# Performance work log

Hardware: AMD Instinct MI355X
Metric: run time of the kernel (lower is better)

Reference implementation:

```python
"""Hybrid YOCO-style decoder trunk: one inference step for a prompt group and a sample group.

Layers 0..N_A_LAYERS-1: chunked spatial-gating token MLP (gMLP SGU, causal 128-chunks) + ConvFFN.
The residual stream after the last of these layers (including its ConvFFN) produces ONE shared
MLA key/value side: normalised compressed latent c_kv and a decoupled rotary key k_rope.
Layers N_A_LAYERS..DEPTH-1: multi-head latent attention (own query side) over that shared latent + ConvFFN.
Every sub-layer uses sandwich RMSNorm: x = x + post_norm(f(pre_norm(x))).

Inputs:
  x_prompt   (BATCH, SEQ, D_MODEL)        positions 0..SEQ-1
  x_sample   (DEC_BATCH, DEC_SEQ, D_MODEL) positions PAST_LEN..PAST_LEN+DEC_SEQ-1
  cache_ckv  (N_POOL, PAGE_SIZE, KV_LORA)  paged shared MLA latent rows
  cache_kr   (N_POOL, PAGE_SIZE, QK_ROPE)  paged shared rotary key rows
  state_conv (DEPTH, DEC_BATCH, CONV_W-1, 2*D_FF) last up-projected rows of every ConvFFN
  page_table (DEC_BATCH, PAST_LEN // PAGE_SIZE) int32 logical->physical page map
  followed by the weights.
Output tuple:
  y_prompt          (BATCH, SEQ, D_MODEL)
  y_sample          (DEC_BATCH, DEC_SEQ, D_MODEL)
  new_ckv_prompt    (BATCH, SEQ, KV_LORA)
  new_kr_prompt     (BATCH, SEQ, QK_ROPE)
  new_conv_prompt   (DEPTH, BATCH, CONV_W-1, 2*D_FF)
  new_ckv_sample    (DEC_BATCH, DEC_SEQ, KV_LORA)
  new_kr_sample     (DEC_BATCH, DEC_SEQ, QK_ROPE)
  new_conv_sample   (DEPTH, DEC_BATCH, CONV_W-1, 2*D_FF)
  new_chunkv_sample (N_A_LAYERS, DEC_BATCH, DEC_SEQ, SGU_WIDTH) v rows opening the new 128-chunk
"""
import jax, jax.numpy as jnp
from jax import lax

D_MODEL = 1024
BATCH = 8
SEQ = 2048
DEPTH = 4
DEC_BATCH = 128
DEC_SEQ = 1
PAST_LEN = 8192
PAGE_SIZE = 128

N_A_LAYERS = DEPTH // 2
N_B_LAYERS = DEPTH - N_A_LAYERS
CHUNK = 128
SGU_WIDTH = 2 * D_MODEL
SGU_GROUPS = 8
SGU_GROUP_DIM = SGU_WIDTH // SGU_GROUPS
N_HEADS = 8
QK_NOPE = 128
QK_ROPE = 64
V_HEAD = 128
Q_LORA = D_MODEL // 2
KV_LORA = D_MODEL // 4
ROPE_THETA = 10000.0
Q_BLOCK = 128
ATTN_SCALE = (QK_NOPE + QK_ROPE) ** -0.5
D_FF = 11 * D_MODEL // 4
CONV_W = 3
EPS = 1e-6


def rms_norm(x, g):
    xf = x.astype(jnp.float32)
    y = xf * lax.rsqrt(jnp.mean(xf * xf, axis=-1, keepdims=True) + EPS)
    return (y * g.astype(jnp.float32)).astype(x.dtype)


def rope(x, pos):
    half = QK_ROPE // 2
    inv = 1.0 / (ROPE_THETA ** (jnp.arange(half, dtype=jnp.float32) / half))
    ang = pos.astype(jnp.float32)[:, None] * inv[None, :]
    shp = (ang.shape[0],) + (1,) * (x.ndim - 3) + (half,)
    cos, sin = jnp.cos(ang).reshape(shp), jnp.sin(ang).reshape(shp)
    xf = x.astype(jnp.float32)
    x1, x2 = xf[..., :half], xf[..., half:]
    return jnp.concatenate([x1 * cos - x2 * sin, x2 * cos + x1 * sin], axis=-1).astype(x.dtype)


def sgu_mixer(h, w_in, sgu_g, w_s, b_s, w_out):
    """h (N,T,D), sequence starts at a chunk boundary. Returns (y (N,T,D), v (N,T,SGU_WIDTH))."""
    n, t, _ = h.shape
    z = jax.nn.gelu(h @ w_in, approximate=False)
    u, v = jnp.split(z, 2, axis=-1)
    v = rms_norm(v, sgu_g)
    cl = CHUNK if t >= CHUNK else t
    pad = (-t) % cl
    n_chunks = (t + pad) // cl
    vp = jnp.pad(v, ((0, 0), (0, pad), (0, 0))).reshape(n, n_chunks, cl, SGU_GROUPS, SGU_GROUP_DIM)
    causal = jnp.tril(jnp.ones((cl, cl), dtype=bool))
    wm = jnp.where(causal[None], w_s[:, :cl, :cl], 0)
    s = jnp.einsum('gts,ncsgd->nctgd', wm, vp) + b_s[:, :cl].T[:, :, None]
    s = s.reshape(n, n_chunks * cl, SGU_WIDTH)[:, :t]
    return (u * s) @ w_out, v


def conv_ffn(h, conv_prev, w_up, conv_w, conv_b, w_down):
    """Gated MLP with causal depthwise conv (width CONV_W) on the up-projection."""
    t = h.shape[1]
    a = h @ w_up
    ap = jnp.concatenate([conv_prev.astype(a.dtype), a], axis=1)
    c = conv_b + ap[:, 0:t] * conv_w[0]
    for k in range(1, CONV_W):
        c = c + ap[:, k:k + t] * conv_w[k]
    g, u = jnp.split(c, 2, axis=-1)
    return (jax.nn.gelu(g, approximate=True) * u) @ w_down, ap[:, t:]


def kv_side(h, pos, kv_in_g, w_dkv, kv_g):
    """Shared MLA key/value side: normalised latent (N,T,KV_LORA) and rotary key (N,T,QK_ROPE)."""
    kv = rms_norm(h, kv_in_g) @ w_dkv
    return rms_norm(kv[..., :KV_LORA], kv_g), rope(kv[..., KV_LORA:], pos)


def mla_attend(q_lat, q_pe, q_pos, ckv, kr, k_pos):
    """Causal softmax over latent keys, sweeping query blocks.
    q_lat (N,T,H,KV_LORA), q_pe (N,T,H,QK_ROPE), ckv (N,S,KV_LORA), kr (N,S,QK_ROPE)."""
    n, t = q_lat.shape[:2]
    qb = Q_BLOCK if t % Q_BLOCK == 0 else t
    nb = t // qb

    def block(args):
        ql, qp, pq = args
        s = (jnp.einsum('nthc,nsc->nhts', ql, ckv, preferred_element_type=jnp.float32)
             + jnp.einsum('nthr,nsr->nhts', qp, kr, preferred_element_type=jnp.float32)) * ATTN_SCALE
        s = jnp.where(k_pos[None, None, None, :] <= pq[None, None, :, None], s, -jnp.inf)
        p = jax.nn.softmax(s, axis=-1).astype(ckv.dtype)
        return jnp.einsum('nhts,nsc->nthc', p, ckv)

    qlb = q_lat.reshape(n, nb, qb, N_HEADS, KV_LORA).transpose(1, 0, 2, 3, 4)
    qpb = q_pe.reshape(n, nb, qb, N_HEADS, QK_ROPE).transpose(1, 0, 2, 3, 4)
    out = lax.map(block, (qlb, qpb, q_pos.reshape(nb, qb)))
    return out.transpose(1, 0, 2, 3, 4).reshape(n, t, N_HEADS, KV_LORA)


def mla_mixer(h, pos, ckv, kr, k_pos, w_dq, q_g, w_uq, w_uk, w_uv, w_o):
    n, t, _ = h.shape
    cq = rms_norm(h @ w_dq, q_g)
    q = (cq @ w_uq).reshape(n, t, N_HEADS, QK_NOPE + QK_ROPE)
    q_pe = rope(q[..., QK_NOPE:], pos)
    q_lat = jnp.einsum('nthd,chd->nthc', q[..., :QK_NOPE], w_uk)
    o_lat = mla_attend(q_lat, q_pe, pos, ckv, kr, k_pos)
    o = jnp.einsum('nthc,chd->nthd', o_lat, w_uv).reshape(n, t, N_HEADS * V_HEAD)
    return o @ w_o


def run_group(x, pos, past_ckv, past_kr, conv_prev, p):
    """Runs DEPTH layers. past_ckv/past_kr are None for the prompt group."""
    v_rows, conv_new = [], []
    ckv_new = kr_new = ckv_all = kr_all = k_pos = None
    for layer in range(DEPTH):
        if layer == N_A_LAYERS:
            ckv_new, kr_new = kv_side(x, pos, p['kv_in_g'], p['w_dkv'], p['kv_g'])
            if past_ckv is None:
                ckv_all, kr_all, k_pos = ckv_new, kr_new, pos
            else:
                past_len = past_ckv.shape[1]
                ckv_all = jnp.concatenate([past_ckv.astype(ckv_new.dtype), ckv_new], axis=1)
                kr_all = jnp.concatenate([past_kr.astype(kr_new.dtype), kr_new], axis=1)
                k_pos = jnp.concatenate([jnp.arange(past_len, dtype=jnp.int32), pos])
        h = rms_norm(x, p['pre_mix_g'][layer])
        if layer < N_A_LAYERS:
            m, v = sgu_mixer(h, p['w_in_a'][layer], p['sgu_g'][layer], p['w_s'][layer],
                             p['b_s'][layer], p['w_out_a'][layer])
            v_rows.append(v)
        else:
            j = layer - N_A_LAYERS
            m = mla_mixer(h, pos, ckv_all, kr_all, k_pos, p['w_dq'][j], p['q_g'][j], p['w_uq'][j],
                          p['w_uk'], p['w_uv'], p['w_o'][j])
        x = x + rms_norm(m, p['post_mix_g'][layer])
        h = rms_norm(x, p['pre_ffn_g'][layer])
        f, cs = conv_ffn(h, conv_prev[layer], p['w_up'][layer], p['conv_w'][layer],
                         p['conv_b'][layer], p['w_down'][layer])
        conv_new.append(cs)
        x = x + rms_norm(f, p['post_ffn_g'][layer])
    return x, ckv_new, kr_new, jnp.stack(conv_new), jnp.stack(v_rows)


def setup_inputs(seed: int = 0) -> dict:
    key = jax.random.key(seed)
    ks = iter(jax.random.split(key, 40))
    f32 = jnp.float32

    def nrm(shape, scale):
        return jax.random.normal(next(ks), shape, f32) * scale

    def gain(shape):
        return 1.0 + 0.1 * jax.random.normal(next(ks), shape, f32)

    n_pages = PAST_LEN // PAGE_SIZE
    n_used = DEC_BATCH * n_pages
    n_pool = n_used + max(1, n_used // 4)
    page_table = jax.random.permutation(next(ks), n_pool)[:n_used].reshape(DEC_BATCH, n_pages).astype(jnp.int32)
    return {
        'x_prompt': nrm((BATCH, SEQ, D_MODEL), 1.0),
        'x_sample': nrm((DEC_BATCH, DEC_SEQ, D_MODEL), 1.0),
        'cache_ckv': nrm((n_pool, PAGE_SIZE, KV_LORA), 1.0),
        'cache_kr': nrm((n_pool, PAGE_SIZE, QK_ROPE), 1.0),
        'state_conv': nrm((DEPTH, DEC_BATCH, CONV_W - 1, 2 * D_FF), 1.0),
        'page_table': page_table,
        'pre_mix_g': gain((DEPTH, D_MODEL)),
        'post_mix_g': gain((DEPTH, D_MODEL)),
        'pre_ffn_g': gain((DEPTH, D_MODEL)),
        'post_ffn_g': gain((DEPTH, D_MODEL)),
        'w_in_a': nrm((N_A_LAYERS, D_MODEL, 2 * SGU_WIDTH), D_MODEL ** -0.5),
        'sgu_g': gain((N_A_LAYERS, SGU_WIDTH)),
        'w_s': nrm((N_A_LAYERS, SGU_GROUPS, CHUNK, CHUNK), CHUNK ** -0.5),
        'b_s': gain((N_A_LAYERS, SGU_GROUPS, CHUNK)),
        'w_out_a': nrm((N_A_LAYERS, SGU_WIDTH, D_MODEL), SGU_WIDTH ** -0.5),
        'kv_in_g': gain((D_MODEL,)),
        'w_dkv': nrm((D_MODEL, KV_LORA + QK_ROPE), D_MODEL ** -0.5),
        'kv_g': gain((KV_LORA,)),
        'w_uk': nrm((KV_LORA, N_HEADS, QK_NOPE), KV_LORA ** -0.5),
        'w_uv': nrm((KV_LORA, N_HEADS, V_HEAD), KV_LORA ** -0.5),
        'w_dq': nrm((N_B_LAYERS, D_MODEL, Q_LORA), D_MODEL ** -0.5),
        'q_g': gain((N_B_LAYERS, Q_LORA)),
        'w_uq': nrm((N_B_LAYERS, Q_LORA, N_HEADS * (QK_NOPE + QK_ROPE)), Q_LORA ** -0.5),
        'w_o': nrm((N_B_LAYERS, N_HEADS * V_HEAD, D_MODEL), (N_HEADS * V_HEAD) ** -0.5),
        'w_up': nrm((DEPTH, D_MODEL, 2 * D_FF), D_MODEL ** -0.5),
        'conv_w': nrm((DEPTH, CONV_W, 2 * D_FF), CONV_W ** -0.5),
        'conv_b': nrm((DEPTH, 2 * D_FF), 0.01),
        'w_down': nrm((DEPTH, D_FF, D_MODEL), D_FF ** -0.5),
    }


def reference(x_prompt, x_sample, cache_ckv, cache_kr, state_conv, page_table,
              pre_mix_g, post_mix_g, pre_ffn_g, post_ffn_g,
              w_in_a, sgu_g, w_s, b_s, w_out_a,
              kv_in_g, w_dkv, kv_g, w_uk, w_uv,
              w_dq, q_g, w_uq, w_o,
              w_up, conv_w, conv_b, w_down):
    p = dict(pre_mix_g=pre_mix_g, post_mix_g=post_mix_g, pre_ffn_g=pre_ffn_g, post_ffn_g=post_ffn_g,
             w_in_a=w_in_a, sgu_g=sgu_g, w_s=w_s, b_s=b_s, w_out_a=w_out_a,
             kv_in_g=kv_in_g, w_dkv=w_dkv, kv_g=kv_g, w_uk=w_uk, w_uv=w_uv,
             w_dq=w_dq, q_g=q_g, w_uq=w_uq, w_o=w_o,
             w_up=w_up, conv_w=conv_w, conv_b=conv_b, w_down=w_down)

    bp, tp, _ = x_prompt.shape
    pos_p = jnp.arange(tp, dtype=jnp.int32)
    conv0 = jnp.zeros((DEPTH, bp, CONV_W - 1, 2 * D_FF), x_prompt.dtype)
    y_prompt, new_ckv_prompt, new_kr_prompt, new_conv_prompt, _ = run_group(
        x_prompt, pos_p, None, None, conv0, p)

    nb, n_pages = page_table.shape
    past_len = n_pages * PAGE_SIZE
    past_ckv = cache_ckv[page_table].reshape(nb, past_len, KV_LORA)
    past_kr = cache_kr[page_table].reshape(nb, past_len, QK_ROPE)
    pos_s = past_len + jnp.arange(x_sample.shape[1], dtype=jnp.int32)
    y_sample, new_ckv_sample, new_kr_sample, new_conv_sample, new_chunkv_sample = run_group(
        x_sample, pos_s, past_ckv, past_kr, state_conv, p)

    return (y_prompt, y_sample, new_ckv_prompt, new_kr_prompt, new_conv_prompt,
            new_ckv_sample, new_kr_sample, new_conv_sample, new_chunkv_sample)
```

## Files before the change

### kernel.hip

```cpp
#include <hip/hip_runtime.h>
#include <cstdio>
#include <cstdint>

constexpr int D_MODEL = 1024, BATCH = 8, SEQ = 2048, DEPTH = 4, DEC_BATCH = 128, PAST_LEN = 8192, PAGE = 128;
constexpr int N_A = 2, CHUNK = 128, SGU_W = 2048, SGU_G = 8, SGU_GD = 256;
constexpr int NH = 8, QK_NOPE = 128, QK_ROPE = 64, V_HEAD = 128, Q_LORA = 512, KV_LORA = 256;
constexpr int D_FF = 2816, FF2 = 5632;
constexpr float EPS = 1e-6f;
constexpr int MP = BATCH * SEQ;
constexpr int MS = DEC_BATCH;
constexpr int NPAGES = PAST_LEN / PAGE;

__device__ __forceinline__ float block_sum_256(float v, float* red) {
    for (int o = 32; o >= 1; o >>= 1) v += __shfl_xor(v, o);
    const int w = threadIdx.x >> 6;
    __syncthreads();
    if ((threadIdx.x & 63) == 0) red[w] = v;
    __syncthreads();
    float s = red[0] + red[1] + red[2] + red[3];
    return s;
}
__device__ __forceinline__ float block_max_256(float v, float* red) {
    for (int o = 32; o >= 1; o >>= 1) v = fmaxf(v, __shfl_xor(v, o));
    const int w = threadIdx.x >> 6;
    __syncthreads();
    if ((threadIdx.x & 63) == 0) red[w] = v;
    __syncthreads();
    return fmaxf(fmaxf(red[0], red[1]), fmaxf(red[2], red[3]));
}

__global__ void __launch_bounds__(256) nk_rmsnorm(const float* in, int ldi, const float* g, float* out, int ldo, int D) {
    __shared__ float red[4];
    const float* r = in + (size_t)blockIdx.x * ldi; float* o = out + (size_t)blockIdx.x * ldo;
    float s = 0.f;
    for (int i = threadIdx.x; i < D; i += 256) { const float v = r[i]; s += v * v; }
    s = block_sum_256(s, red);
    const float rstd = rsqrtf(s / (float)D + EPS);
    for (int i = threadIdx.x; i < D; i += 256) o[i] = r[i] * rstd * g[i];
}
__global__ void __launch_bounds__(256) nk_resid_rmsnorm(float* x, const float* m, const float* g, int D) {
    __shared__ float red[4];
    const float* r = m + (size_t)blockIdx.x * D; float* o = x + (size_t)blockIdx.x * D;
    float s = 0.f;
    for (int i = threadIdx.x; i < D; i += 256) { const float v = r[i]; s += v * v; }
    s = block_sum_256(s, red);
    const float rstd = rsqrtf(s / (float)D + EPS);
    for (int i = threadIdx.x; i < D; i += 256) o[i] += r[i] * rstd * g[i];
}

template <bool TB>
__global__ void __launch_bounds__(256) nk_gemm(const float* __restrict__ A, int lda, const float* __restrict__ B, int ldb, float* C, int ldc, int M, int N, int K, int accum) {
    __shared__ float As[16][65];
    __shared__ float Bs[16][65];
    const int tx = threadIdx.x & 15, ty = threadIdx.x >> 4;
    const int m0 = blockIdx.y * 64, n0 = blockIdx.x * 64;
    float acc[4][4];
#pragma unroll
    for (int i = 0; i < 4; ++i)
#pragma unroll
        for (int j = 0; j < 4; ++j) acc[i][j] = 0.f;
    for (int k0 = 0; k0 < K; k0 += 16) {
#pragma unroll
        for (int i = 0; i < 4; ++i) { const int idx = threadIdx.x + i * 256; const int r = idx >> 4, c = idx & 15; As[c][r] = A[(size_t)(m0 + r) * lda + k0 + c]; }
        if (TB) {
#pragma unroll
            for (int i = 0; i < 4; ++i) { const int idx = threadIdx.x + i * 256; const int r = idx >> 4, c = idx & 15; Bs[c][r] = B[(size_t)(n0 + r) * ldb + k0 + c]; }
        } else {
#pragma unroll
            for (int i = 0; i < 4; ++i) { const int idx = threadIdx.x + i * 256; const int r = idx >> 6, c = idx & 63; Bs[r][c] = B[(size_t)(k0 + r) * ldb + n0 + c]; }
        }
        __syncthreads();
#pragma unroll
        for (int kk = 0; kk < 16; ++kk) {
            float a[4], b[4];
#pragma unroll
            for (int i = 0; i < 4; ++i) { a[i] = As[kk][ty * 4 + i]; b[i] = Bs[kk][tx * 4 + i]; }
#pragma unroll
            for (int i = 0; i < 4; ++i)
#pragma unroll
                for (int j = 0; j < 4; ++j) acc[i][j] += a[i] * b[j];
        }
        __syncthreads();
    }
#pragma unroll
    for (int i = 0; i < 4; ++i)
#pragma unroll
        for (int j = 0; j < 4; ++j) { float* p = C + (size_t)(m0 + ty * 4 + i) * ldc + n0 + tx * 4 + j; *p = accum ? (*p + acc[i][j]) : acc[i][j]; }
}

__global__ void nk_gelu_exact(float* z, size_t n) {
    for (size_t i = (size_t)blockIdx.x * blockDim.x + threadIdx.x; i < n; i += (size_t)gridDim.x * blockDim.x) { const float v = z[i]; z[i] = 0.5f * v * (1.0f + erff(v * 0.70710678118654752f)); }
}

__global__ void __launch_bounds__(256) nk_sgu(const float* Z, const float* ws_, const float* bs_, float* G2, int cl) {
    const int chunk = blockIdx.x, g = blockIdx.y, d = threadIdx.x;
    const float* w = ws_ + (size_t)g * CHUNK * CHUNK; const float* b = bs_ + (size_t)g * CHUNK;
    for (int t = 0; t < cl; ++t) {
        float acc = 0.f;
        for (int s = 0; s <= t; ++s) acc += w[t * CHUNK + s] * Z[(size_t)(chunk * cl + s) * 4096 + 2048 + g * 256 + d];
        acc += b[t];
        const size_t row = (size_t)(chunk * cl + t);
        G2[row * 2048 + g * 256 + d] = Z[row * 4096 + g * 256 + d] * acc;
    }
}

__device__ __forceinline__ float gelu_tanh_f(float x) { const float u = 0.7978845608028654f * (x + 0.044715f * x * x * x); return 0.5f * x * (1.0f + tanhf(u)); }
__global__ void nk_conv_gate(const float* A, const float* prev, const float* cw, const float* cb, float* GU, float* newconv, int nb, int T) {
    const size_t total = (size_t)nb * T * D_FF;
    for (size_t i = (size_t)blockIdx.x * blockDim.x + threadIdx.x; i < total; i += (size_t)gridDim.x * blockDim.x) {
        const int j = (int)(i % D_FF); const size_t row = i / D_FF; const int t = (int)(row % T), b = (int)(row / T);
        float c2[2];
#pragma unroll
        for (int half = 0; half < 2; ++half) {
            const int col = j + half * D_FF; float c = cb[col];
#pragma unroll
            for (int k = 0; k < 3; ++k) { const int tt = t + k - 2; float v;
                if (tt >= 0) v = A[((size_t)b * T + tt) * FF2 + col]; else v = prev ? prev[((size_t)b * 2 + (tt + 2)) * FF2 + col] : 0.f;
                c += v * cw[k * FF2 + col]; }
            c2[half] = c; }
        GU[row * D_FF + j] = gelu_tanh_f(c2[0]) * c2[1];
    }
    const size_t tot2 = (size_t)nb * 2 * FF2;
    for (size_t i = (size_t)blockIdx.x * blockDim.x + threadIdx.x; i < tot2; i += (size_t)gridDim.x * blockDim.x) {
        const int col = (int)(i % FF2); const int r = (int)((i / FF2) % 2); const int b = (int)(i / (2 * FF2));
        const int tt = T - 2 + r; float v;
        if (tt >= 0) v = A[((size_t)b * T + tt) * FF2 + col]; else v = prev ? prev[((size_t)b * 2 + (tt + 2)) * FF2 + col] : 0.f;
        newconv[i] = v;
    }
}

__global__ void nk_rope(const float* X, int ldx, int col0, int cstride, int nblk, float* Y, int ldy, int ycol0, int ycstride, int M, int T, int pos0) {
    const size_t total = (size_t)M * nblk * 32;
    for (size_t i = (size_t)blockIdx.x * blockDim.x + threadIdx.x; i < total; i += (size_t)gridDim.x * blockDim.x) {
        const int k = (int)(i % 32); const int blk = (int)((i / 32) % nblk); const size_t row = i / (32 * nblk);
        const int pos = pos0 + (int)(row % T);
        const float inv = 1.0f / powf(10000.0f, (float)k / 32.0f);
        const float ang = (float)pos * inv;
        float sn, cs; sincosf(ang, &sn, &cs);
        const float x1 = X[row * ldx + col0 + blk * cstride + k], x2 = X[row * ldx + col0 + blk * cstride + k + 32];
        Y[row * ldy + ycol0 + blk * ycstride + k] = x1 * cs - x2 * sn;
        Y[row * ldy + ycol0 + blk * ycstride + k + 32] = x2 * cs + x1 * sn;
    }
}
__global__ void nk_copy2d(const float* X, int ldx, float* Y, int ldy, int rows, int cols) {
    const size_t total = (size_t)rows * cols;
    for (size_t i = (size_t)blockIdx.x * blockDim.x + threadIdx.x; i < total; i += (size_t)gridDim.x * blockDim.x) { const size_t r = i / cols; const int c = (int)(i % cols); Y[r * ldy + c] = X[r * ldx + c]; }
}
__global__ void __launch_bounds__(256) nk_softmax_causal(float* S, int T, float scale) {
    __shared__ float red[4];
    const int t = blockIdx.x; float* r = S + (size_t)t * T;
    float mx = -3.0e38f;
    for (int s = threadIdx.x; s <= t; s += 256) mx = fmaxf(mx, r[s] * scale);
    mx = block_max_256(mx, red);
    float sum = 0.f;
    for (int s = threadIdx.x; s < T; s += 256) { float p = 0.f; if (s <= t) p = __expf(r[s] * scale - mx); r[s] = p; sum += p; }
    sum = block_sum_256(sum, red);
    const float inv = 1.0f / sum;
    for (int s = threadIdx.x; s <= t; s += 256) r[s] *= inv;
}

constexpr int SKEYS = PAST_LEN + 1, SLD = 8200;
__global__ void __launch_bounds__(256) nk_sattn_scores(const float* QL, const float* QP, const float* cache_ckv, const float* cache_kr, const int* page_table, const float* CKVn, const float* KRn, float* Ss, float scale) {
    __shared__ float q[8][320];
    const int b = blockIdx.x;
    for (int i = threadIdx.x; i < 8 * 320; i += 256) { const int h = i / 320, c = i % 320; q[h][c] = c < 256 ? QL[((size_t)b * 8 + h) * 256 + c] : QP[((size_t)b * 8 + h) * 64 + (c - 256)]; }
    __syncthreads();
    for (int key = threadIdx.x; key < SKEYS; key += 256) {
        const float *cr, *kr;
        if (key < PAST_LEN) { const int page = page_table[b * NPAGES + key / PAGE]; const size_t slot = (size_t)page * PAGE + (key % PAGE); cr = cache_ckv + slot * KV_LORA; kr = cache_kr + slot * QK_ROPE; }
        else { cr = CKVn + (size_t)b * KV_LORA; kr = KRn + (size_t)b * QK_ROPE; }
        float acc[8];
#pragma unroll
        for (int h = 0; h < 8; ++h) acc[h] = 0.f;
        for (int c = 0; c < 256; ++c) { const float kv = cr[c];
#pragma unroll
            for (int h = 0; h < 8; ++h) acc[h] += q[h][c] * kv; }
        for (int c = 0; c < 64; ++c) { const float kv = kr[c];
#pragma unroll
            for (int h = 0; h < 8; ++h) acc[h] += q[h][256 + c] * kv; }
#pragma unroll
        for (int h = 0; h < 8; ++h) Ss[((size_t)b * 8 + h) * SLD + key] = acc[h] * scale;
    }
}
__global__ void __launch_bounds__(256) nk_sattn_softmax(float* Ss) {
    __shared__ float red[4];
    float* r = Ss + (size_t)blockIdx.x * SLD;
    float mx = -3.0e38f;
    for (int s = threadIdx.x; s < SKEYS; s += 256) mx = fmaxf(mx, r[s]);
    mx = block_max_256(mx, red);
    float sum = 0.f;
    for (int s = threadIdx.x; s < SKEYS; s += 256) { const float p = __expf(r[s] - mx); r[s] = p; sum += p; }
    sum = block_sum_256(sum, red);
    const float inv = 1.0f / sum;
    for (int s = threadIdx.x; s < SKEYS; s += 256) r[s] *= inv;
}
__global__ void __launch_bounds__(256) nk_sattn_pv(const float* Ss, const float* cache_ckv, const int* page_table, const float* CKVn, float* OL) {
    const int b = blockIdx.x, c = threadIdx.x;
    float acc[8];
#pragma unroll
    for (int h = 0; h < 8; ++h) acc[h] = 0.f;
    for (int key = 0; key < SKEYS; ++key) {
        const float* cr;
        if (key < PAST_LEN) { const int page = page_table[b * NPAGES + key / PAGE]; cr = cache_ckv + ((size_t)page * PAGE + (key % PAGE)) * KV_LORA; } else cr = CKVn + (size_t)b * KV_LORA;
        const float v = cr[c];
#pragma unroll
        for (int h = 0; h < 8; ++h) acc[h] += Ss[((size_t)b * 8 + h) * SLD + key] * v;
    }
#pragma unroll
    for (int h = 0; h < 8; ++h) OL[((size_t)b * 8 + h) * 256 + c] = acc[h];
}

namespace pg8 {
#define PG8_LAS __attribute__((address_space(3)))
typedef unsigned short bf16_t;
typedef short bf16x8 __attribute__((ext_vector_type(8)));
typedef float f32x4 __attribute__((ext_vector_type(4)));
typedef unsigned u32x4 __attribute__((ext_vector_type(4)));
constexpr int BM = 256, BK = 64, HALF = 128, HTB = HALF * BK * 2  , STAGE_BYTES = 8 * HTB, NXCD = 8, WGM = 8;

__host__ __device__ __forceinline__ int lds_byte(int r, int c) { const int st = (r >> 4) * 2 + (c >> 5), rr = r & 15, cc = c & 31, ob = rr * 64 + cc * 2; return st * 1024 + (ob ^ (((ob >> 9) & 1) << 5)); }
__host__ __device__ __forceinline__ void stage_rc(int b, int& R, int& C) { const int st = b / 1024, sb = b % 1024, swz = sb ^ (((sb >> 9) & 1) << 5); R = (st >> 1) * 16 + swz / 64; C = (st & 1) * 32 + (swz % 64) / 2; }
__host__ __device__ __forceinline__ int perm32(int rho) { const int n = rho >> 4, i = rho & 15; return 8 * (i >> 2) + 4 * n + (i & 3); }

__device__ __forceinline__ int lane_id_opaque() { int l; asm volatile("v_mbcnt_lo_u32_b32 %0, -1, 0\n\tv_mbcnt_hi_u32_b32 %0, -1, %0" : "=v"(l)); return l; }
struct Unit { int pm, pn; };
struct Gemm { const bf16_t* A; const bf16_t* Bt; int M, N, K; };

struct StaticOrder {
    int nM, nN, nwg, G, c;
    __host__ __device__ void init(int M, int N, int G_, int c_) { nM = M / BM; nN = N / BM; nwg = nM * nN; G = G_; c = c_; }
    __host__ __device__ bool next(int i, Unit& u) const {
        const long L = (long)i * G + c; if (L >= nwg) return false;
        int wgid = (int)L; { const int q = nwg / NXCD, r = nwg % NXCD, xcd = wgid % NXCD, off = wgid / NXCD; wgid = (xcd < r ? xcd * (q + 1) : r * (q + 1) + (xcd - r) * q) + off; }
        const int nig = WGM * nN, gid = wgid / nig, fm = gid * WGM, gsz = (nM - fm) < WGM ? (nM - fm) : WGM;
        u.pm = fm + ((wgid % nig) % gsz); u.pn = (wgid % nig) / gsz; return true;
    }
    __device__ __forceinline__ void a_ready(const Unit&) const {}
    __device__ __forceinline__ void done(const Unit&) const {}
};

__device__ __forceinline__ unsigned cvt_pk_bf16(float lo, float hi) { unsigned r; asm volatile("v_cvt_pk_bf16_f32 %0, %1, %2" : "=v"(r) : "v"(lo), "v"(hi)); return r; }
typedef float f32x2 __attribute__((ext_vector_type(2)));
__device__ __forceinline__ f32x2 gelu_pk(f32x2 v) {
    const f32x2 av = __builtin_elementwise_abs(v), d = av * 0.2316418882f + 1.0f;
    f32x2 t; t.x = __builtin_amdgcn_rcpf(d.x); t.y = __builtin_amdgcn_rcpf(d.y);
    f32x2 q = t * 0.5307027145f + (-0.7265760135f); q = q * t + 0.7107068705f; q = q * t + (-0.142248368f); q = q * t + 0.127414796f; q = q * t;
    const f32x2 s = (v * v) * (-0.72134752044f);
    f32x2 e; e.x = __builtin_amdgcn_exp2f(s.x); e.y = __builtin_amdgcn_exp2f(s.y);
    const f32x2 m = v * (q * e), r = v - m;
    f32x2 o; o.x = v.x < 0.f ? m.x : r.x; o.y = v.y < 0.f ? m.y : r.y; return o;
}

__device__ __forceinline__ float half_reduce_fq(float s) { s += __shfl_xor(s, 16); s += __shfl_xor(s, 32); return s; }
struct EpiF32SS {
    static constexpr bool PERM = false, AFTER_DRAIN = false;
    float* C; int ldc; float* ss; int ssld;
    __device__ __forceinline__ void operator()(const f32x4 (&acc)[2][2][4][2], const Unit& u, int wr, int wc, int fr, int fq) const {
        const int row0 = u.pm * BM + wr * 64 + fr, col0 = u.pn * BM + wc * 32 + 4 * fq;
#pragma unroll
        for (int ai = 0; ai < 2; ++ai)
#pragma unroll
            for (int m = 0; m < 4; ++m) { const int row = row0 + ai * HALF + m * 16; float* rowp = C + (size_t)row * ldc + col0; float s = 0.f;
#pragma unroll
                for (int bj = 0; bj < 2; ++bj)
#pragma unroll
                    for (int n = 0; n < 2; ++n) { const f32x4 v = acc[ai][bj][m][n]; *(f32x4*)(rowp + bj * HALF + n * 16) = v; s += (v[0] * v[0] + v[1] * v[1]) + (v[2] * v[2] + v[3] * v[3]); }
                s = half_reduce_fq(s);
                if (fq == 0) ss[(size_t)row * ssld + u.pn * 4 + wc] = s; }
    }
};
struct EpiZ {
    static constexpr bool PERM = true, AFTER_DRAIN = false;
    bf16_t* U; bf16_t* V; const float* rstd; float* vss;
    __device__ __forceinline__ void operator()(const f32x4 (&acc)[2][2][4][2], const Unit& u, int wr, int wc, int fr, int fq) const {
        const int row0 = u.pm * BM + wr * 64 + fr; const bool isv = u.pn >= 8; bf16_t* base = isv ? V : U; const int col0 = (u.pn & 7) * BM + wc * 32 + 8 * fq;
#pragma unroll
        for (int ai = 0; ai < 2; ++ai)
#pragma unroll
            for (int m = 0; m < 4; ++m) { const int row = row0 + ai * HALF + m * 16; const float rs = rstd[row]; bf16_t* rowp = base + (size_t)row * 2048 + col0; float s = 0.f;
#pragma unroll
                for (int bj = 0; bj < 2; ++bj) { f32x4 v0 = acc[ai][bj][m][0] * rs, v1 = acc[ai][bj][m][1] * rs;
                    { f32x2 a = gelu_pk((f32x2){v0[0], v0[1]}), b = gelu_pk((f32x2){v0[2], v0[3]}), c = gelu_pk((f32x2){v1[0], v1[1]}), d = gelu_pk((f32x2){v1[2], v1[3]});
                      v0 = (f32x4){a.x, a.y, b.x, b.y}; v1 = (f32x4){c.x, c.y, d.x, d.y}; }
                    s += (v0[0] * v0[0] + v0[1] * v0[1]) + (v0[2] * v0[2] + v0[3] * v0[3]) + (v1[0] * v1[0] + v1[1] * v1[1]) + (v1[2] * v1[2] + v1[3] * v1[3]);
                    u32x4 w; w.x = cvt_pk_bf16(v0[0], v0[1]); w.y = cvt_pk_bf16(v0[2], v0[3]); w.z = cvt_pk_bf16(v1[0], v1[1]); w.w = cvt_pk_bf16(v1[2], v1[3]);
                    *(u32x4*)(rowp + bj * HALF) = w; }
                if (isv) { s = half_reduce_fq(s); if (fq == 0) vss[(size_t)row * 32 + (u.pn - 8) * 4 + wc] = s; } }
    }
};
struct EpiUp {
    static constexpr bool PERM = true, AFTER_DRAIN = false;
    bf16_t* AB; const float* rstd; float* conv_out;
    __device__ __forceinline__ void operator()(const f32x4 (&acc)[2][2][4][2], const Unit& u, int wr, int wc, int fr, int fq) const {
        const int row0 = u.pm * BM + wr * 64 + fr, col0 = u.pn * BM + wc * 32 + 8 * fq;
#pragma unroll
        for (int ai = 0; ai < 2; ++ai)
#pragma unroll
            for (int m = 0; m < 4; ++m) { const int row = row0 + ai * HALF + m * 16; const float rs = rstd[row]; bf16_t* rowp = AB + (size_t)row * 5632 + col0; const int t = row & 2047;
#pragma unroll
                for (int bj = 0; bj < 2; ++bj) { const f32x4 v0 = acc[ai][bj][m][0] * rs, v1 = acc[ai][bj][m][1] * rs;
                    u32x4 w; w.x = cvt_pk_bf16(v0[0], v0[1]); w.y = cvt_pk_bf16(v0[2], v0[3]); w.z = cvt_pk_bf16(v1[0], v1[1]); w.w = cvt_pk_bf16(v1[2], v1[3]);
                    *(u32x4*)(rowp + bj * HALF) = w;
                    if (t >= 2046) { float* o = conv_out + ((size_t)(row >> 11) * 2 + (t - 2046)) * 5632 + col0 + bj * HALF; *(f32x4*)o = v0; *(f32x4*)(o + 4) = v1; } } }
    }
};
struct EpiDq {
    static constexpr bool PERM = true, AFTER_DRAIN = false;
    bf16_t* CQ; const float* rstd; float* cqss; float* KVR;
    __device__ __forceinline__ void operator()(const f32x4 (&acc)[2][2][4][2], const Unit& u, int wr, int wc, int fr, int fq) const {
        const int row0 = u.pm * BM + wr * 64 + fr, col0 = u.pn * BM + wc * 32 + 8 * fq; const bool iscq = u.pn < 2;
#pragma unroll
        for (int ai = 0; ai < 2; ++ai)
#pragma unroll
            for (int m = 0; m < 4; ++m) { const int row = row0 + ai * HALF + m * 16; const float rs = rstd[row]; float s = 0.f;
#pragma unroll
                for (int bj = 0; bj < 2; ++bj) { const f32x4 v0 = acc[ai][bj][m][0] * rs, v1 = acc[ai][bj][m][1] * rs; const int c = col0 + bj * HALF;
                    if (iscq) { s += (v0[0] * v0[0] + v0[1] * v0[1]) + (v0[2] * v0[2] + v0[3] * v0[3]) + (v1[0] * v1[0] + v1[1] * v1[1]) + (v1[2] * v1[2] + v1[3] * v1[3]);
                        u32x4 w; w.x = cvt_pk_bf16(v0[0], v0[1]); w.y = cvt_pk_bf16(v0[2], v0[3]); w.z = cvt_pk_bf16(v1[0], v1[1]); w.w = cvt_pk_bf16(v1[2], v1[3]);
                        *(u32x4*)(CQ + (size_t)row * 512 + c) = w; }
                    else if (c - 512 < 320) { float* o = KVR + (size_t)row * 320 + (c - 512); *(f32x4*)o = v0; *(f32x4*)(o + 4) = v1; } }
                if (iscq) { s = half_reduce_fq(s); if (fq == 0) cqss[(size_t)row * 8 + u.pn * 4 + wc] = s; } }
    }
};
struct EpiQ {
    static constexpr bool PERM = true, AFTER_DRAIN = false;
    bf16_t* Q; const float* cqss; const float* rope;
    __device__ __forceinline__ void operator()(const f32x4 (&acc)[2][2][4][2], const Unit& u, int wr, int wc, int fr, int fq) const {
        const int row0 = u.pm * BM + wr * 64 + fr, col0 = u.pn * BM + wc * 32 + 8 * fq;
#pragma unroll
        for (int ai = 0; ai < 2; ++ai)
#pragma unroll
            for (int m = 0; m < 4; ++m) { const int row = row0 + ai * HALF + m * 16; const f32x4 p0 = *(const f32x4*)(cqss + (size_t)row * 8), p1 = *(const f32x4*)(cqss + (size_t)row * 8 + 4);
                const float rs = rsqrtf(((p0[0] + p0[1]) + (p0[2] + p0[3]) + (p1[0] + p1[1]) + (p1[2] + p1[3])) * (1.0f / 512.0f) + 1e-6f); const int pos = row & 2047;
#pragma unroll
                for (int bj = 0; bj < 2; ++bj) { f32x4 v0 = acc[ai][bj][m][0] * rs, v1 = acc[ai][bj][m][1] * rs; const int c = col0 + bj * HALF; const int cin = c % 192;
                    if (cin >= 128) { const int i0 = (cin - 128) >> 1; const f32x4 t0 = *(const f32x4*)(rope + ((size_t)pos * 32 + i0) * 2), t1 = *(const f32x4*)(rope + ((size_t)pos * 32 + i0 + 2) * 2);
                        const f32x4 a = v0, b = v1;
                        v0[0] = a[0] * t0[0] - a[1] * t0[1]; v0[1] = a[1] * t0[0] + a[0] * t0[1]; v0[2] = a[2] * t0[2] - a[3] * t0[3]; v0[3] = a[3] * t0[2] + a[2] * t0[3];
                        v1[0] = b[0] * t1[0] - b[1] * t1[1]; v1[1] = b[1] * t1[0] + b[0] * t1[1]; v1[2] = b[2] * t1[2] - b[3] * t1[3]; v1[3] = b[3] * t1[2] + b[2] * t1[3]; }
                    u32x4 w; w.x = cvt_pk_bf16(v0[0], v0[1]); w.y = cvt_pk_bf16(v0[2], v0[3]); w.z = cvt_pk_bf16(v1[0], v1[1]); w.w = cvt_pk_bf16(v1[2], v1[3]);
                    *(u32x4*)(Q + (size_t)row * 1536 + c) = w; } }
    }
};
struct EpiBf {
    static constexpr bool PERM = true, AFTER_DRAIN = false;
    bf16_t* O; int ldc;
    __device__ __forceinline__ void operator()(const f32x4 (&acc)[2][2][4][2], const Unit& u, int wr, int wc, int fr, int fq) const {
        const int row0 = u.pm * BM + wr * 64 + fr, col0 = u.pn * BM + wc * 32 + 8 * fq;
#pragma unroll
        for (int ai = 0; ai < 2; ++ai)
#pragma unroll
            for (int m = 0; m < 4; ++m) { bf16_t* rowp = O + (size_t)(row0 + ai * HALF + m * 16) * ldc + col0;
#pragma unroll
                for (int bj = 0; bj < 2; ++bj) { const f32x4 v0 = acc[ai][bj][m][0], v1 = acc[ai][bj][m][1];
                    u32x4 w; w.x = cvt_pk_bf16(v0[0], v0[1]); w.y = cvt_pk_bf16(v0[2], v0[3]); w.z = cvt_pk_bf16(v1[0], v1[1]); w.w = cvt_pk_bf16(v1[2], v1[3]);
                    *(u32x4*)(rowp + bj * HALF) = w; } }
    }
};
template <class Epi, class Sched, bool ALIGN_EPI = false, bool SP2 = false>
__device__ __forceinline__ void gemm_phase(PG8_LAS unsigned char* lds, const Gemm g, const Sched& S, const Epi& E, const int wave_id_) {
    const int tid_ = wave_id_ * 64 + lane_id_opaque();
    const int tid = tid_, wid = __builtin_amdgcn_readfirstlane(tid >> 6), lane = tid & 63, wr = wid >> 2, wc = wid & 3, fr = lane & 15, fq = lane >> 4;
    const int K = g.K, nt = K / BK;
    unsigned voffA[2], voffB[2];
#pragma unroll
    for (int i = 0; i < 2; ++i) { int R, C; stage_rc(tid * 16 + i * 8192, R, C); const int Rb = Epi::PERM ? ((R & ~31) + perm32(R & 31)) : R;
        voffA[i] = (unsigned)(R * K + C) * 2u; voffB[i] = (unsigned)(Rb * K + C) * 2u; }
    const size_t kstep = (size_t)(BK * 2);
    const size_t hstep = (size_t)HALF * K * 2;
    const size_t tstep = 2 * hstep;
    const unsigned ldsw = (unsigned)wid * 1024u;
    const int aoff = lds_byte(wr * 64 + fr, fq * 8), boff = lds_byte(wc * 32 + fr, fq * 8);
#define PG8_SA(b, h) (((b) * 2 + (h)) * HTB)
#define PG8_SB(b, h) ((4 + (b) * 2 + (h)) * HTB)
#define PG8_STAGE(bufoff, gbase, voff) do { _Pragma("unroll") for (int _i = 0; _i < 2; ++_i) \
        __builtin_amdgcn_global_load_lds((const unsigned*)((const char*)(gbase) + (voff)[_i]), (PG8_LAS unsigned*)(lds + (bufoff) + ldsw + _i * 8192), 16, 0, 0); } while (0)
#define PG8_LDA(dst, b, h) do { _Pragma("unroll") for (int m = 0; m < 4; ++m) _Pragma("unroll") for (int k = 0; k < 2; ++k) dst[m][k] = *(const PG8_LAS bf16x8*)(lds + PG8_SA(b, h) + aoff + m * 2048 + k * 1024); } while (0)
#define PG8_LDB(dst, b, h) do { _Pragma("unroll") for (int n = 0; n < 2; ++n) _Pragma("unroll") for (int k = 0; k < 2; ++k) dst[n][k] = *(const PG8_LAS bf16x8*)(lds + PG8_SB(b, h) + boff + n * 2048 + k * 1024); } while (0)
#define PG8_MMA(ai, bj, At, Bt) do { __builtin_amdgcn_s_setprio(1); _Pragma("unroll") for (int m = 0; m < 4; ++m) _Pragma("unroll") for (int n = 0; n < 2; ++n) _Pragma("unroll") for (int k = 0; k < 2; ++k) \
        acc[ai][bj][m][n] = __builtin_amdgcn_mfma_f32_16x16x32_bf16(Bt[n][k], At[m][k], acc[ai][bj][m][n], 0, 0, 0); __builtin_amdgcn_s_setprio(0); } while (0)
#define PG8_WAIT_V(n) asm volatile("s_waitcnt vmcnt(" #n ")" ::: "memory")
#define PG8_WAIT_L(n) asm volatile("s_waitcnt lgkmcnt(" #n ")" ::: "memory")
#define PG8_BAR __builtin_amdgcn_s_barrier()
#define PG8_SCHED __builtin_amdgcn_sched_barrier(0)
    Unit cur, nxt; int ui = 0;
    if (!S.next(0, cur)) return;
    f32x4 acc[2][2][4][2];
#pragma unroll
    for (int a = 0; a < 2; ++a)
#pragma unroll
        for (int b = 0; b < 2; ++b)
#pragma unroll
            for (int m = 0; m < 4; ++m)
#pragma unroll
                for (int n = 0; n < 2; ++n) acc[a][b][m][n] = (f32x4){0.f, 0.f, 0.f, 0.f};
    bf16x8 At[4][2], B0[2][2], B1[2][2];
    const char* cA = (const char*)g.A + (size_t)cur.pm * tstep; const char* cB = (const char*)g.Bt + (size_t)cur.pn * tstep;
    S.a_ready(cur);
    if constexpr (SP2) {
        PG8_STAGE(PG8_SB(0, 0), cB, voffB); PG8_STAGE(PG8_SB(0, 1), cB + hstep, voffB); PG8_STAGE(PG8_SA(0, 0), cA, voffA); PG8_STAGE(PG8_SA(0, 1), cA + hstep, voffA);
        if (wr == 1) PG8_BAR;
        PG8_WAIT_V(2); PG8_BAR;
        PG8_STAGE(PG8_SB(1, 0), cB + kstep, voffB); PG8_STAGE(PG8_SA(1, 0), cA + kstep, voffA); PG8_STAGE(PG8_SB(1, 1), cB + hstep + kstep, voffB);
        PG8_WAIT_V(6); PG8_BAR;
    } else {
        PG8_STAGE(PG8_SB(0, 0), cB, voffB); PG8_STAGE(PG8_SA(0, 0), cA, voffA); PG8_STAGE(PG8_SB(0, 1), cB + hstep, voffB); PG8_STAGE(PG8_SA(0, 1), cA + hstep, voffA);
        if (wr == 1) PG8_BAR;
        PG8_WAIT_V(4); PG8_BAR;
        PG8_STAGE(PG8_SB(1, 0), cB + kstep, voffB); PG8_STAGE(PG8_SA(1, 0), cA + kstep, voffA); PG8_STAGE(PG8_SB(1, 1), cB + hstep + kstep, voffB);
        PG8_WAIT_V(6); PG8_BAR;
    }
    for (;;) {
        const bool has_next = S.next(ui + 1, nxt);
        const char* nA = has_next ? (const char*)g.A + (size_t)nxt.pm * tstep : cA; const char* nB = has_next ? (const char*)g.Bt + (size_t)nxt.pn * tstep : cB;
        for (int t = 0; t < nt; t += 2) {
            const bool last = (t == nt - 2);
            const char* a1 = cA + (size_t)(t + 1) * kstep;
            const char* a2 = last ? nA : cA + (size_t)(t + 2) * kstep; const char* b2 = last ? nB : cB + (size_t)(t + 2) * kstep;
            const char* a3 = a2 + kstep; const char* b3 = b2 + kstep;
            if (last && has_next) S.a_ready(nxt);
            if constexpr (SP2) {
            PG8_LDB(B0, 0, 0); PG8_LDB(B1, 0, 1); PG8_SCHED; PG8_LDA(At, 0, 0); PG8_STAGE(PG8_SA(1, 1), a1 + hstep, voffA);
            PG8_WAIT_V(8); PG8_WAIT_L(0); PG8_BAR; PG8_MMA(0, 0, At, B0); PG8_MMA(0, 1, At, B1); PG8_BAR; PG8_SCHED;
            PG8_LDA(At, 0, 1); PG8_STAGE(PG8_SB(0, 0), b2, voffB); PG8_STAGE(PG8_SB(0, 1), b2 + hstep, voffB); PG8_STAGE(PG8_SA(0, 0), a2, voffA);
            PG8_WAIT_V(8); PG8_WAIT_L(0); PG8_BAR; PG8_MMA(1, 0, At, B0); PG8_MMA(1, 1, At, B1); PG8_BAR; PG8_SCHED;
            PG8_LDB(B0, 1, 0); PG8_LDB(B1, 1, 1); PG8_SCHED; PG8_LDA(At, 1, 0); PG8_STAGE(PG8_SA(0, 1), a2 + hstep, voffA);
            PG8_WAIT_V(8); PG8_WAIT_L(0); PG8_BAR; PG8_MMA(0, 0, At, B0); PG8_MMA(0, 1, At, B1); PG8_BAR; PG8_SCHED;
            PG8_LDA(At, 1, 1); PG8_STAGE(PG8_SB(1, 0), b3, voffB); PG8_STAGE(PG8_SB(1, 1), b3 + hstep, voffB); PG8_STAGE(PG8_SA(1, 0), a3, voffA);
            PG8_WAIT_V(8); PG8_WAIT_L(0); PG8_BAR; PG8_MMA(1, 0, At, B0); PG8_MMA(1, 1, At, B1); PG8_BAR; PG8_SCHED;
            } else {
            PG8_LDB(B0, 0, 0); PG8_SCHED; PG8_LDA(At, 0, 0); PG8_STAGE(PG8_SA(1, 1), a1 + hstep, voffA);
            PG8_WAIT_L(8); PG8_BAR; PG8_WAIT_L(0); PG8_MMA(0, 0, At, B0); PG8_BAR; PG8_SCHED;
            PG8_LDB(B1, 0, 1); PG8_STAGE(PG8_SB(0, 0), b2, voffB);
            PG8_BAR; PG8_WAIT_L(0); PG8_MMA(0, 1, At, B1); PG8_BAR;
            PG8_LDA(At, 0, 1); PG8_STAGE(PG8_SA(0, 0), a2, voffA);
            PG8_BAR; PG8_WAIT_L(0); PG8_MMA(1, 0, At, B0); PG8_BAR; PG8_SCHED;
            PG8_STAGE(PG8_SB(0, 1), b2 + hstep, voffB);
            PG8_WAIT_V(6); PG8_BAR; PG8_MMA(1, 1, At, B1); PG8_BAR;
            PG8_LDB(B0, 1, 0); PG8_SCHED; PG8_LDA(At, 1, 0); PG8_STAGE(PG8_SA(0, 1), a2 + hstep, voffA);
            PG8_WAIT_L(8); PG8_BAR; PG8_WAIT_L(0); PG8_MMA(0, 0, At, B0); PG8_BAR; PG8_SCHED;
            PG8_LDB(B1, 1, 1); PG8_STAGE(PG8_SB(1, 0), b3, voffB);
            PG8_BAR; PG8_WAIT_L(0); PG8_MMA(0, 1, At, B1); PG8_BAR;
            PG8_LDA(At, 1, 1); PG8_STAGE(PG8_SA(1, 0), a3, voffA);
            PG8_BAR; PG8_WAIT_L(0); PG8_MMA(1, 0, At, B0); PG8_BAR; PG8_SCHED;
            PG8_STAGE(PG8_SB(1, 1), b3 + hstep, voffB);
            PG8_WAIT_V(6); PG8_BAR; PG8_MMA(1, 1, At, B1); PG8_BAR;
            }
        }
        if constexpr (ALIGN_EPI) { if (wr == 0) PG8_BAR; }
        if constexpr (!Epi::AFTER_DRAIN) { E(acc, cur, wr, wc, fr, fq); S.done(cur); }
        if (!has_next) break;
#pragma unroll
        for (int a = 0; a < 2; ++a)
#pragma unroll
            for (int b = 0; b < 2; ++b)
#pragma unroll
                for (int m = 0; m < 4; ++m)
#pragma unroll
                    for (int n = 0; n < 2; ++n) acc[a][b][m][n] = (f32x4){0.f, 0.f, 0.f, 0.f};
        cur = nxt; cA = nA; cB = nB; ++ui;
        if constexpr (ALIGN_EPI) { if (wr == 1) PG8_BAR; }
    }
    PG8_WAIT_V(0);
    if constexpr (!ALIGN_EPI) { if (wr == 0) PG8_BAR; }
    PG8_BAR;
    if constexpr (Epi::AFTER_DRAIN) { E.fused(acc, cur, wr, wc, fr, fq, lds, wid, lane); S.done(cur); }
#undef PG8_SA
#undef PG8_SB
#undef PG8_STAGE
#undef PG8_LDA
#undef PG8_LDB
#undef PG8_MMA
#undef PG8_WAIT_V
#undef PG8_WAIT_L
#undef PG8_BAR
#undef PG8_SCHED
}
}
#define GAS __attribute__((address_space(1)))
#define LAS __attribute__((address_space(3)))
typedef unsigned short bf16;
typedef unsigned v4u __attribute__((ext_vector_type(4)));
typedef unsigned v2u __attribute__((ext_vector_type(2)));
typedef float f32x4 __attribute__((ext_vector_type(4)));
typedef float f32x2 __attribute__((ext_vector_type(2)));
typedef float f32x16 __attribute__((ext_vector_type(16)));
typedef short bf16x8 __attribute__((ext_vector_type(8)));
typedef short s16x4 __attribute__((ext_vector_type(4)));
typedef GAS unsigned gu32;
#define LDS_WAIT() asm volatile("s_waitcnt lgkmcnt(0)" ::: "memory")
#define VM_WAIT() asm volatile("s_waitcnt vmcnt(0)" ::: "memory")
__device__ __forceinline__ unsigned f2bf(float f) { unsigned u = __builtin_bit_cast(unsigned, f); return (u + 0x7fffu + ((u >> 16) & 1u)) >> 16; }
__device__ __forceinline__ unsigned pk2(float lo, float hi) { return f2bf(lo) | (f2bf(hi) << 16); }
__device__ __forceinline__ float bflo(unsigned w) { return __builtin_bit_cast(float, w << 16); }
__device__ __forceinline__ float bfhi(unsigned w) { return __builtin_bit_cast(float, w & 0xffff0000u); }
#define XB_TMO      128
#define XB_XCNT(j)  (256  + 64 * (j))
#define XB_XSUB(j)  (1280 + 64 * (j))
#define XB_XGEN(j)  (2304 + 64 * (j))
#define XB_TOP      3328
#define XB_TOPGEN   3392
#define XCD_BAR_WORDS 3456
#define XB_SPIN_CAP (1u << 18)

__device__ __forceinline__ unsigned xb_ld(unsigned* p)              { return __hip_atomic_load(p, __ATOMIC_RELAXED, __HIP_MEMORY_SCOPE_AGENT); }
__device__ __forceinline__ unsigned xb_add(unsigned* p, unsigned v) { return __hip_atomic_fetch_add(p, v, __ATOMIC_RELAXED, __HIP_MEMORY_SCOPE_AGENT); }
__device__ __forceinline__ unsigned xb_xcc_id() { return (unsigned)__builtin_amdgcn_s_getreg((3 << 11) | 20) & 0xFu; }
#define XB_SPIN(cond, bar) do { unsigned _sp = 0; while (cond) { __builtin_amdgcn_s_sleep(1); \
    if ((++_sp & 255u) == 0u) { if (xb_ld(&(bar)[XB_TMO])) break; if (_sp > XB_SPIN_CAP) { atomicAdd(&(bar)[XB_TMO], 1u); break; } } } } while (0)

struct XcdBarrier {
    unsigned* bar; unsigned x;
    volatile LAS unsigned* st;
};

__device__ __forceinline__ XcdBarrier xcd_barrier_post(unsigned* bar, volatile LAS unsigned* st, const bool thread0) {
    XcdBarrier b; b.bar = bar; b.x = xb_xcc_id(); b.st = st;
    if (thread0) (void)xb_add(&bar[XB_XCNT(b.x)], 1u);
    return b;
}
__device__ __forceinline__ void xcd_barrier_complete(unsigned* bar, unsigned x, unsigned& nloc, unsigned& nx) {
    const unsigned G = gridDim.x * gridDim.y * gridDim.z;
    unsigned sum, cnt, mine, sp = 0u;
    for (;;) {
        sum = 0u; cnt = 0u; mine = 0u;
#pragma unroll
        for (unsigned j = 0; j < 16; ++j) { const unsigned c = xb_ld(&bar[XB_XCNT(j)]); sum += c; cnt += (c > 0u) ? 1u : 0u; mine = (j == x) ? c : mine; }
        if (sum == G) break;
        __builtin_amdgcn_s_sleep(1);
        if ((++sp & 255u) == 0u) { if (xb_ld(&bar[XB_TMO])) break; if (sp > XB_SPIN_CAP) { atomicAdd(&bar[XB_TMO], 1u); break; } }
    }
    nloc = mine > 0u ? mine : 1u; nx = cnt > 0u ? cnt : 1u;
}

__device__ __forceinline__ void xcd_barrier(const XcdBarrier& b, const bool thread0) {
    asm volatile("s_waitcnt vmcnt(0)" ::: "memory");
    __syncthreads();
    if (thread0) {
        unsigned* bar = b.bar;
        __builtin_amdgcn_s_waitcnt(0);
        unsigned nloc = b.st[0], nx = b.st[1];
        if (nloc == 0u) { xcd_barrier_complete(bar, b.x, nloc, nx); b.st[0] = nloc; b.st[1] = nx; }
        const unsigned old = xb_add(&bar[XB_XSUB(b.x)], 1u);
        const unsigned gen = old / nloc;
        if (old + 1u == (gen + 1u) * nloc) {
            __builtin_amdgcn_fence(__ATOMIC_RELEASE, "agent");
            asm volatile("s_waitcnt vmcnt(0)" ::: "memory");
            const unsigned og = xb_add(&bar[XB_TOP], 1u);
            const unsigned tg = og / nx;
            if (og + 1u == (tg + 1u) * nx) xb_add(&bar[XB_TOPGEN], 1u);
            else XB_SPIN(xb_ld(&bar[XB_TOPGEN]) == tg, bar);
            __builtin_amdgcn_fence(__ATOMIC_ACQUIRE, "agent");
            xb_add(&bar[XB_XGEN(b.x)], 1u);
            asm volatile("s_waitcnt vmcnt(0)" ::: "memory");
        } else {
            XB_SPIN(xb_ld(&bar[XB_XGEN(b.x)]) == gen, bar);
            __builtin_amdgcn_fence(__ATOMIC_ACQUIRE, "agent");
            asm volatile("s_waitcnt vmcnt(0)" ::: "memory");
        }
    }
    __syncthreads();
}
constexpr size_t MiB = 1u << 20;
constexpr size_t WS_CTL = 0, CTL_ZERO_BYTES = 1 * MiB;
constexpr size_t WS_WIN = 2 * MiB;
constexpr size_t WS_WOUT = WS_WIN + 16 * MiB;
constexpr size_t WS_WUP = WS_WOUT + 8 * MiB;
constexpr size_t WS_WDN = WS_WUP + 44 * MiB;
constexpr size_t WS_WDQ0 = WS_WDN + 22 * MiB;
constexpr size_t WS_WDQ1 = WS_WDQ0 + 2 * MiB;
constexpr size_t WS_WUQ = WS_WDQ1 + 1 * MiB;
constexpr size_t WS_WKV = WS_WUQ + 3 * MiB;
constexpr size_t WS_WUKN = WS_WKV + 1 * MiB;
constexpr size_t WS_WO = WS_WUKN + 1 * MiB;
constexpr size_t WS_ROPE = WS_WO + 4 * MiB;
constexpr size_t WS_X = WS_ROPE + 1 * MiB;
constexpr size_t WS_XB = WS_X + 64 * MiB;
constexpr size_t WS_RSTD = WS_XB + 32 * MiB;
constexpr size_t WS_U = WS_RSTD + 1 * MiB;
constexpr size_t WS_V = WS_U + 64 * MiB;
constexpr size_t WS_VSS = WS_V + 64 * MiB;
constexpr size_t WS_G2 = WS_VSS + 2 * MiB;
constexpr size_t WS_MO = WS_G2 + 64 * MiB;
constexpr size_t WS_MSS = WS_MO + 64 * MiB;
constexpr size_t WS_AB = WS_MSS + 1 * MiB;
constexpr size_t WS_GU = WS_AB + 176 * MiB;
constexpr size_t WS_CQ = WS_GU + 88 * MiB;
constexpr size_t WS_CQSS = WS_CQ + 16 * MiB;
constexpr size_t WS_KVR = WS_CQSS + 1 * MiB;
constexpr size_t WS_Q = WS_KVR + 20 * MiB;
constexpr size_t WS_CKVB = WS_Q + 48 * MiB;
constexpr size_t WS_KRB = WS_CKVB + 8 * MiB;
constexpr size_t WS_KN = WS_KRB + 2 * MiB;
constexpr size_t WS_VT = WS_KN + 32 * MiB;
constexpr size_t WS_OB = WS_VT + 32 * MiB;
constexpr size_t WS_FAST_END = WS_OB + 32 * MiB;
constexpr size_t WS_NAIVE = 1024 * MiB;
static_assert(WS_FAST_END <= WS_NAIVE, "ws map");
constexpr int CW_TMO = 0, CW_CODE = 1, CW_BAR = 4096;
constexpr int RING_OFF = 0, RING_BYTES = 131072;
constexpr int LDSCTL_OFF = RING_BYTES, MISC_OFF = LDSCTL_OFF + 320;
constexpr int LDS_BYTES = 147456;
constexpr int NWAVES = 8;
constexpr float LOG2E = 1.4426950408889634f;

struct Frame { LAS unsigned char* lds; volatile LAS unsigned* MISC; gu32* ctl; int tid, lane, wave, vcu, G; };
#define CAS __attribute__((address_space(4)))
struct Args {
    const GAS float *x_prompt, *x_sample, *cache_ckv, *cache_kr, *state_conv; const GAS int* page_table;
    const GAS float *pre_mix_g, *post_mix_g, *pre_ffn_g, *post_ffn_g, *w_in_a, *sgu_g, *w_s, *b_s, *w_out_a, *kv_in_g, *w_dkv, *kv_g, *w_uk, *w_uv, *w_dq, *q_g, *w_uq, *w_o, *w_up, *conv_w, *conv_b, *w_down;
    GAS float* out; GAS unsigned char* ws; int ph_lo, ph_hi;
};
typedef const CAS Args* ArgsP;
__device__ __forceinline__ float wave_sum(float v) {
#pragma unroll
    for (int o = 1; o < 64; o <<= 1) v += __shfl_xor(v, o);
    return v;
}
__device__ __forceinline__ void p0_transpose_item(const float* W, int K, int N, bf16* WT, int row_off, const float* kscale, float cscale, int mode, LAS float* scr, int item, int lane) {
    const int nblk = N / 32, kb = item / nblk, nb = item % nblk, k0 = 64 * kb, n0 = 32 * nb;
#pragma unroll 8
    for (int i = 0; i < 32; ++i) { const int kk = 2 * i + (lane >> 5); const float sc = (kscale ? kscale[k0 + kk] : 1.0f) * cscale; scr[kk * 33 + (lane & 31)] = W[(size_t)(k0 + kk) * N + n0 + (lane & 31)] * sc; }
    LDS_WAIT(); asm volatile("" ::: "memory");
    const int c = lane & 7;
#pragma unroll
    for (int j = 0; j < 4; ++j) { const int n = (lane >> 3) + 8 * j; const LAS float* s = scr + (8 * c) * 33 + n;
        v4u o; o.x = pk2(s[0 * 33], s[1 * 33]); o.y = pk2(s[2 * 33], s[3 * 33]); o.z = pk2(s[4 * 33], s[5 * 33]); o.w = pk2(s[6 * 33], s[7 * 33]);
        int dr = n0 + n;
        if (mode == 2) { const int h = dr / 192, cin = dr % 192; if (cin >= 128) { const int i = cin - 128; dr = h * 192 + 128 + 2 * (i & 31) + (i >> 5); } }
        *(GAS v4u*)(WT + (size_t)(row_off + dr) * K + k0 + 8 * c) = o; }
    LDS_WAIT(); asm volatile("" ::: "memory");
}
__device__ __forceinline__ void p0_prologue(Frame& F, ArgsP Ap) {
    GAS unsigned char* ws = Ap->ws;
    LAS float* scr = (LAS float*)(F.lds + RING_OFF + F.wave * 16384);
    const int gw = F.vcu * NWAVES + F.wave, NGW = F.G * NWAVES;
    constexpr int I_IN = 16 * 128, I_OUT = 32 * 32, I_UP = 16 * 176, I_DN = 44 * 32, I_DQ = 16 * 16, I_DKV = 16 * 10, I_UQ = 8 * 48, I_KV = 4 * 32, I_O = 16 * 32;
    constexpr int NITEMS = 2 * I_IN + 2 * I_OUT + 4 * I_UP + 4 * I_DN + 2 * I_DQ + I_DKV + 2 * I_UQ + 2 * I_KV + 2 * I_O;
    for (int it = gw; it < NITEMS; it += NGW) {
        int r = it;
        if (r < 2 * I_IN) { const int l = r / I_IN; p0_transpose_item(((const float*)Ap->w_in_a) + (size_t)l * 1024 * 4096, 1024, 4096, (bf16*)(ws + WS_WIN) + (size_t)l * 4096 * 1024, 0, ((const float*)Ap->pre_mix_g) + l * 1024, 1.0f, 0, scr, r % I_IN, F.lane); continue; } r -= 2 * I_IN;
        if (r < 2 * I_OUT) { const int l = r / I_OUT; p0_transpose_item(((const float*)Ap->w_out_a) + (size_t)l * 2048 * 1024, 2048, 1024, (bf16*)(ws + WS_WOUT) + (size_t)l * 1024 * 2048, 0, nullptr, 1.0f, 0, scr, r % I_OUT, F.lane); continue; } r -= 2 * I_OUT;
        if (r < 4 * I_UP) { const int l = r / I_UP; p0_transpose_item(((const float*)Ap->w_up) + (size_t)l * 1024 * 5632, 1024, 5632, (bf16*)(ws + WS_WUP) + (size_t)l * 5632 * 1024, 0, ((const float*)Ap->pre_ffn_g) + l * 1024, 1.0f, 0, scr, r % I_UP, F.lane); continue; } r -= 4 * I_UP;
        if (r < 4 * I_DN) { const int l = r / I_DN; p0_transpose_item(((const float*)Ap->w_down) + (size_t)l * 2816 * 1024, 2816, 1024, (bf16*)(ws + WS_WDN) + (size_t)l * 1024 * 2816, 0, nullptr, 1.0f, 0, scr, r % I_DN, F.lane); continue; } r -= 4 * I_DN;
        if (r < 2 * I_DQ) { const int j = r / I_DQ; p0_transpose_item(((const float*)Ap->w_dq) + (size_t)j * 1024 * 512, 1024, 512, (bf16*)(ws + (j ? WS_WDQ1 : WS_WDQ0)), 0, ((const float*)Ap->pre_mix_g) + (2 + j) * 1024, 1.0f, 0, scr, r % I_DQ, F.lane); continue; } r -= 2 * I_DQ;
        if (r < I_DKV) { p0_transpose_item(((const float*)Ap->w_dkv), 1024, 320, (bf16*)(ws + WS_WDQ0), 512, ((const float*)Ap->kv_in_g), 1.0f, 0, scr, r, F.lane); continue; } r -= I_DKV;
        if (r < 2 * I_UQ) { const int j = r / I_UQ; p0_transpose_item(((const float*)Ap->w_uq) + (size_t)j * 512 * 1536, 512, 1536, (bf16*)(ws + WS_WUQ) + (size_t)j * 1536 * 512, 0, ((const float*)Ap->q_g) + j * 512, 0.07216878364870322f * LOG2E, 2, scr, r % I_UQ, F.lane); continue; } r -= 2 * I_UQ;
        if (r < 2 * I_KV) { const int j = r / I_KV; p0_transpose_item(j ? ((const float*)Ap->w_uv) : ((const float*)Ap->w_uk), 256, 1024, (bf16*)(ws + WS_WKV), j * 1024, nullptr, 1.0f, 0, scr, r % I_KV, F.lane); continue; } r -= 2 * I_KV;
        { const int j = r / I_O; p0_transpose_item(((const float*)Ap->w_o) + (size_t)j * 1024 * 1024, 1024, 1024, (bf16*)(ws + WS_WO) + (size_t)j * 1024 * 1024, 0, nullptr, 1.0f, 0, scr, r % I_O, F.lane); }
    }
    { const int gt = F.vcu * 512 + F.tid, NT = F.G * 512; GAS v4u* z = (GAS v4u*)(ws + WS_WDQ0 + (size_t)832 * 1024 * 2);
      for (int i = gt; i < 192 * 1024 * 2 / 16; i += NT) z[i] = (v4u){0u, 0u, 0u, 0u}; }
    { const int gt = F.vcu * 512 + F.tid, NT = F.G * 512; GAS unsigned* o = (GAS unsigned*)(ws + WS_WUKN);
      for (int i = gt; i < 256 * 1024 / 2; i += NT) o[i] = pk2(((const float*)Ap->w_uk)[2 * i], ((const float*)Ap->w_uk)[2 * i + 1]); }
    { const int gt = F.vcu * 512 + F.tid, NT = F.G * 512; GAS float* tab = (GAS float*)(ws + WS_ROPE);
      for (int i = gt; i < 2049 * 32; i += NT) { const int p = i >> 5, k = i & 31; const int pos = p == 2048 ? 8192 : p;
          const float inv = 1.0f / powf(10000.0f, (float)k / 32.0f); const float ang = (float)pos * inv; float sn, cs; sincosf(ang, &sn, &cs); tab[2 * i] = cs; tab[2 * i + 1] = sn; } }
    { GAS float* X = (GAS float*)(ws + WS_X); GAS float* RS = (GAS float*)(ws + WS_RSTD);
      for (int m = gw; m < MP; m += NGW) {
          const GAS f32x4* xr = (const GAS f32x4*)(((const float*)Ap->x_prompt) + (size_t)m * 1024) + F.lane; GAS f32x4* xo = (GAS f32x4*)(X + (size_t)m * 1024) + F.lane;
          GAS v2u* xb = (GAS v2u*)(ws + WS_XB + (size_t)m * 2048) + F.lane; float s = 0.f;
#pragma unroll
          for (int j = 0; j < 4; ++j) { const f32x4 v = xr[64 * j]; xo[64 * j] = v; s += (v.x * v.x + v.y * v.y) + (v.z * v.z + v.w * v.w); xb[64 * j] = (v2u){pk2(v.x, v.y), pk2(v.z, v.w)}; }
          s = wave_sum(s); if (F.lane == 0) RS[m] = rsqrtf(s * (1.0f / 1024.0f) + EPS); } }
}
__device__ __forceinline__ void thin_post(Frame& F, const float* MO, const float* SS, const float* gain, float* X, bf16* XB, float* RSTD, float* Y) {
    const int gw = F.vcu * NWAVES + F.wave, NGW = F.G * NWAVES;
    for (int m = gw; m < MP; m += NGW) {
        float ss = SS[(size_t)m * 16 + (F.lane & 15)]; ss += __shfl_xor(ss, 1); ss += __shfl_xor(ss, 2); ss += __shfl_xor(ss, 4); ss += __shfl_xor(ss, 8);
        const float rm = rsqrtf(ss * (1.0f / 1024.0f) + EPS);
        const GAS f32x4* mr = (const GAS f32x4*)(MO + (size_t)m * 1024) + F.lane; const GAS f32x4* gr = (const GAS f32x4*)gain + F.lane; GAS f32x4* xr = (GAS f32x4*)(X + (size_t)m * 1024) + F.lane;
        GAS v2u* xb = (GAS v2u*)(XB + (size_t)m * 1024) + F.lane; float s = 0.f;
#pragma unroll
        for (int j = 0; j < 4; ++j) { const f32x4 mv = mr[64 * j], g = gr[64 * j]; f32x4 x = xr[64 * j]; x = x + mv * rm * g; xr[64 * j] = x; if (Y) ((GAS f32x4*)(Y + (size_t)m * 1024) + F.lane)[64 * j] = x;
            s += (x.x * x.x + x.y * x.y) + (x.z * x.z + x.w * x.w); xb[64 * j] = (v2u){pk2(x.x, x.y), pk2(x.z, x.w)}; }
        s = wave_sum(s); if (F.lane == 0) RSTD[m] = rsqrtf(s * (1.0f / 1024.0f) + EPS);
    }
}
typedef short v4i16_t __attribute__((__vector_size__(4 * sizeof(short))));
__device__ __forceinline__ s16x4 tr_read(LAS unsigned char* p) { return __builtin_bit_cast(s16x4, __builtin_amdgcn_ds_read_tr16_b64_v4i16((LAS v4i16_t*)p)); }
__device__ __forceinline__ void sgu_phase(Frame& F, const bf16* U, const bf16* V, const float* VSS, const float* w_s, const float* b_s, const float* sgu_g, bf16* G2) {
    constexpr int WSM_OFF = 0, WSM_LD = 272, VT_OFF = 34816, VT_LD = 528, RS_OFF = 102400;
    LAS unsigned char* lds = F.lds; LAS float* RS = (LAS float*)(lds + RS_OFF);
    const int lane = F.lane, w = F.wave, q = lane >> 4, i16 = lane & 15;
    for (int unit = F.vcu; unit < 1024; unit += F.G) {
        const int chunk = unit >> 3, g = unit & 7, row0 = chunk * 128;
        __syncthreads();
        if (F.tid < 128) { const GAS f32x4* p = (const GAS f32x4*)(VSS + (size_t)(row0 + F.tid) * 32); float s = 0.f;
#pragma unroll
            for (int k = 0; k < 8; ++k) { const f32x4 v = p[k]; s += (v.x + v.y) + (v.z + v.w); }
            RS[F.tid] = rsqrtf(s * (1.0f / 2048.0f) + EPS); }
        __syncthreads();
#pragma unroll
        for (int k = 0; k < 8; ++k) { const int idx = F.tid + 512 * k, t = idx >> 5, s4 = (idx & 31) * 4; const f32x4 wv = *(const GAS f32x4*)(w_s + ((size_t)g * 128 + t) * 128 + s4);
            const float a0 = s4 + 0 <= t ? wv.x * RS[s4 + 0] : 0.f, a1 = s4 + 1 <= t ? wv.y * RS[s4 + 1] : 0.f, a2 = s4 + 2 <= t ? wv.z * RS[s4 + 2] : 0.f, a3 = s4 + 3 <= t ? wv.w * RS[s4 + 3] : 0.f;
            *(LAS v2u*)(lds + WSM_OFF + t * WSM_LD + s4 * 2) = (v2u){pk2(a0, a1), pk2(a2, a3)}; }
#pragma unroll
        for (int k = 0; k < 8; ++k) { const int idx = F.tid + 512 * k, s = idx >> 5, ch = idx & 31; const v4u vv = *(const GAS v4u*)(V + (size_t)(row0 + s) * 2048 + g * 256 + ch * 8);
            *(LAS v4u*)(lds + VT_OFF + s * VT_LD + ch * 16) = vv; }
        __syncthreads();
        f32x4 acc[8][2];
#pragma unroll
        for (int tb = 0; tb < 8; ++tb) { acc[tb][0] = (f32x4){0.f, 0.f, 0.f, 0.f}; acc[tb][1] = (f32x4){0.f, 0.f, 0.f, 0.f}; }
#pragma unroll
        for (int ks = 0; ks < 4; ++ks) {
            bf16x8 xf[2];
#pragma unroll
            for (int dbi = 0; dbi < 2; ++dbi) { LAS unsigned char* p = lds + VT_OFF + (32 * ks + 8 * q + (i16 >> 2)) * VT_LD + (16 * (2 * w + dbi) + 4 * (i16 & 3)) * 2;
                const s16x4 lo = tr_read(p), hi = tr_read(p + 4 * VT_LD); xf[dbi] = (bf16x8){lo[0], lo[1], lo[2], lo[3], hi[0], hi[1], hi[2], hi[3]}; }
#pragma unroll
            for (int tb = 2 * ks; tb < 8; ++tb) { const bf16x8 yf = *(const LAS bf16x8*)(lds + WSM_OFF + (16 * tb + i16) * WSM_LD + (32 * ks + 8 * q) * 2);
                acc[tb][0] = __builtin_amdgcn_mfma_f32_16x16x32_bf16(xf[0], yf, acc[tb][0], 0, 0, 0);
                acc[tb][1] = __builtin_amdgcn_mfma_f32_16x16x32_bf16(xf[1], yf, acc[tb][1], 0, 0, 0); }
        }
#pragma unroll
        for (int dbi = 0; dbi < 2; ++dbi) { const int d = g * 256 + 16 * (2 * w + dbi) + 4 * q; const f32x4 gg = *(const GAS f32x4*)(sgu_g + d);
#pragma unroll
            for (int tb = 0; tb < 8; ++tb) { const int t = 16 * tb + i16; const float bb = b_s[g * 128 + t]; const size_t off = (size_t)(row0 + t) * 2048 + d;
                const v2u uu = *(const GAS v2u*)(U + off); const f32x4 a = acc[tb][dbi];
                const float o0 = bflo(uu.x) * (a[0] * gg[0] + bb), o1 = bfhi(uu.x) * (a[1] * gg[1] + bb), o2 = bflo(uu.y) * (a[2] * gg[2] + bb), o3 = bfhi(uu.y) * (a[3] * gg[3] + bb);
                *(GAS v2u*)(G2 + off) = (v2u){pk2(o0, o1), pk2(o2, o3)}; } }
    }
    __syncthreads();
}
__device__ __forceinline__ float gelu_tanh_fast(float x) { const float u = 0.7978845608028654f * (x + 0.044715f * x * x * x); const float e = __builtin_amdgcn_exp2f(-2.0f * LOG2E * u); return x * __builtin_amdgcn_rcpf(1.0f + e); }
__device__ __forceinline__ void unpack8(const v4u v, float (&f)[8]) { f[0] = bflo(v.x); f[1] = bfhi(v.x); f[2] = bflo(v.y); f[3] = bfhi(v.y); f[4] = bflo(v.z); f[5] = bfhi(v.z); f[6] = bflo(v.w); f[7] = bfhi(v.w); }
__device__ __forceinline__ void conv_phase(Frame& F, const bf16* AB, const float* cw, const float* cb, bf16* GU) {
    const int gt = F.vcu * 512 + F.tid, NT = F.G * 512;
    for (int item = gt; item < 1024 * 352; item += NT) {
        const int rb = item / 352, jc = item % 352, j0 = jc * 8, r0 = rb * 16;
        float wg[3][8], wu[3][8], bg[8], bu[8];
#pragma unroll
        for (int k = 0; k < 3; ++k)
#pragma unroll
            for (int e = 0; e < 8; ++e) { wg[k][e] = cw[k * 5632 + j0 + e]; wu[k][e] = cw[k * 5632 + 2816 + j0 + e]; }
#pragma unroll
        for (int e = 0; e < 8; ++e) { bg[e] = cb[j0 + e]; bu[e] = cb[2816 + j0 + e]; }
        float g2[8], g1[8], u2[8], u1[8];
        if ((r0 & 2047) != 0) {
            unpack8(*(const GAS v4u*)(AB + (size_t)(r0 - 2) * 5632 + j0), g2); unpack8(*(const GAS v4u*)(AB + (size_t)(r0 - 1) * 5632 + j0), g1);
            unpack8(*(const GAS v4u*)(AB + (size_t)(r0 - 2) * 5632 + 2816 + j0), u2); unpack8(*(const GAS v4u*)(AB + (size_t)(r0 - 1) * 5632 + 2816 + j0), u1);
        } else {
#pragma unroll
            for (int e = 0; e < 8; ++e) { g2[e] = 0.f; g1[e] = 0.f; u2[e] = 0.f; u1[e] = 0.f; }
        }
#pragma unroll 1
        for (int i = 0; i < 16; ++i) {
            float g0[8], u0[8], o[8];
            unpack8(*(const GAS v4u*)(AB + (size_t)(r0 + i) * 5632 + j0), g0); unpack8(*(const GAS v4u*)(AB + (size_t)(r0 + i) * 5632 + 2816 + j0), u0);
#pragma unroll
            for (int e = 0; e < 8; ++e) { const float cg = bg[e] + wg[0][e] * g2[e] + wg[1][e] * g1[e] + wg[2][e] * g0[e]; const float cu = bu[e] + wu[0][e] * u2[e] + wu[1][e] * u1[e] + wu[2][e] * u0[e];
                o[e] = gelu_tanh_fast(cg) * cu; g2[e] = g1[e]; g1[e] = g0[e]; u2[e] = u1[e]; u1[e] = u0[e]; }
            *(GAS v4u*)(GU + (size_t)(r0 + i) * 2816 + j0) = (v4u){pk2(o[0], o[1]), pk2(o[2], o[3]), pk2(o[4], o[5]), pk2(o[6], o[7])};
        }
    }
}
__device__ __forceinline__ void kvfinal_phase(Frame& F, const float* KVR, const float* kv_g, const float* rope, float* out_ckv, float* out_kr, bf16* CKVB, bf16* KRB) {
    const int gw = F.vcu * NWAVES + F.wave, NGW = F.G * NWAVES, lane = F.lane;
    for (int m = gw; m < MP; m += NGW) {
        const float* r = KVR + (size_t)m * 320;
        const f32x4 v = *(const GAS f32x4*)(r + 4 * lane); const f32x4 g = *(const GAS f32x4*)(kv_g + 4 * lane);
        float s = (v.x * v.x + v.y * v.y) + (v.z * v.z + v.w * v.w); s = wave_sum(s);
        const float rs = rsqrtf(s * (1.0f / 256.0f) + EPS);
        const f32x4 o = v * rs * g;
        *(GAS f32x4*)(out_ckv + (size_t)m * 256 + 4 * lane) = o;
        *(GAS v2u*)(CKVB + (size_t)m * 256 + 4 * lane) = (v2u){pk2(o.x, o.y), pk2(o.z, o.w)};
        if (lane < 32) { const float x1 = r[256 + lane], x2 = r[288 + lane]; const int pos = m & 2047; const f32x2 cs = *(const GAS f32x2*)(rope + ((size_t)pos * 32 + lane) * 2);
            const float o1 = x1 * cs.x - x2 * cs.y, o2 = x2 * cs.x + x1 * cs.y;
            out_kr[(size_t)m * 64 + lane] = o1; out_kr[(size_t)m * 64 + 32 + lane] = o2;
            *(GAS unsigned*)(KRB + (size_t)m * 64 + 2 * lane) = pk2(o1, o2); }
    }
}
constexpr int AT_KLD = 400, AT_VLD = 136, AT_VOFF = 25600, AT_STAGE = 43008;
__device__ __forceinline__ void attn_phase(Frame& F, const bf16* Q, const bf16* KN, const bf16* KRB, const bf16* VT, bf16* OB) {
    const int lane = F.lane, w = F.wave, tid = F.tid, r32 = lane & 31, hh = lane >> 5;
    LAS unsigned char* lds = F.lds;
    for (int p = F.vcu; p < 256; p += F.G) {
#pragma unroll 1
        for (int half = 0; half < 2; ++half) {
            const int bh = p >> 2, sidx = p & 3, qb = half ? 7 - sidx : sidx, b = bh >> 3, h = bh & 7;
            const int q0 = 256 * qb + 32 * w; const int nt = 4 * (qb + 1);
            const GAS unsigned char* q_t = (const GAS unsigned char*)(Q + ((size_t)b * 2048 + 256 * qb) * 1536 + h * 192);
            asm volatile("" : "+s"(q_t));
            const unsigned qoff = (unsigned)(32 * w + r32) * 3072u + (unsigned)hh * 16u;
            bf16x8 qf[12];
#pragma unroll
            for (int ks = 0; ks < 12; ++ks) qf[ks] = *(const GAS bf16x8*)(q_t + qoff + 32 * ks);
            v4u kreg[3], vreg[2];
            const GAS unsigned char* kn_t = (const GAS unsigned char*)(KN + ((size_t)b * 2048) * 1024 + h * 128);
            const GAS unsigned char* kr_t = (const GAS unsigned char*)(KRB + ((size_t)b * 2048) * 64);
            const GAS unsigned char* vt_t = (const GAS unsigned char*)(VT + ((size_t)h * 128) * MP + (size_t)b * 2048);
#define AT_LOAD(j) do { \
                const GAS unsigned char* kb_ = kn_t + (size_t)(j) * (64 * 2048); const GAS unsigned char* rb_ = kr_t + (size_t)(j) * (64 * 128); const GAS unsigned char* vb_ = vt_t + (size_t)(j) * 128; \
                asm volatile("" : "+s"(kb_), "+s"(rb_), "+s"(vb_));     \
                _Pragma("unroll") for (int i = 0; i < 2; ++i) { const unsigned c = tid + 512 * i; kreg[i] = *(const GAS v4u*)(kb_ + ((c >> 4) * 2048u + (c & 15u) * 16u)); } \
                kreg[2] = *(const GAS v4u*)(rb_ + (((unsigned)tid >> 3) * 128u + ((unsigned)tid & 7u) * 16u)); \
                _Pragma("unroll") for (int i = 0; i < 2; ++i) { const unsigned c = tid + 512 * i; vreg[i] = *(const GAS v4u*)(vb_ + ((c >> 3) * (unsigned)(MP * 2) + (c & 7u) * 16u)); } } while (0)
#define AT_STORE(st) do { \
                _Pragma("unroll") for (int i = 0; i < 2; ++i) { const unsigned c = tid + 512 * i; *(LAS v4u*)((st) + (c >> 4) * AT_KLD + (c & 15u) * 16u) = kreg[i]; } \
                *(LAS v4u*)((st) + ((unsigned)tid >> 3) * AT_KLD + 256 + ((unsigned)tid & 7u) * 16u) = kreg[2]; \
                _Pragma("unroll") for (int i = 0; i < 2; ++i) { const unsigned c = tid + 512 * i; LAS unsigned char* vp_ = (st) + AT_VOFF + (c >> 3) * AT_VLD + (c & 7u) * 16u; \
                    *(LAS v2u*)vp_ = (v2u){vreg[i].x, vreg[i].y}; *(LAS v2u*)(vp_ + 8) = (v2u){vreg[i].z, vreg[i].w}; } } while (0)
            AT_LOAD(0);
            float m_run = -1.0e30f, l_run = 0.f;
            f32x16 O[4];
#pragma unroll
            for (int db = 0; db < 4; ++db)
#pragma unroll
                for (int e = 0; e < 16; ++e) O[db][e] = 0.f;
            __syncthreads();
#pragma unroll 1
            for (int j = 0; j < nt; ++j) {
                LAS unsigned char* st = lds + (j & 1) * AT_STAGE;
                AT_STORE(st);
                __syncthreads();
                if (j + 1 < nt) AT_LOAD(j + 1);
                if (64 * j > q0 + 31) continue;
                f32x16 S[2];
#pragma unroll
                for (int kb = 0; kb < 2; ++kb) {
#pragma unroll
                    for (int e = 0; e < 16; ++e) S[kb][e] = 0.f;
#pragma unroll
                    for (int ks = 0; ks < 12; ++ks) { const bf16x8 kf = *(const LAS bf16x8*)(st + (32 * kb + r32) * AT_KLD + (16 * ks + 8 * hh) * 2);
                        S[kb] = __builtin_amdgcn_mfma_f32_32x32x16_bf16(kf, qf[ks], S[kb], 0, 0, 0);
                        if ((ks & 3) == 3) asm volatile("" ::: "memory"); }
                }
                if (64 * j + 63 > q0) {
                    const int qa = q0 + r32;
#pragma unroll
                    for (int kb = 0; kb < 2; ++kb)
#pragma unroll
                        for (int e = 0; e < 16; ++e) { const int ka = 64 * j + 32 * kb + (e & 3) + 8 * (e >> 2) + 4 * hh; if (ka > qa) S[kb][e] = -1.0e30f; }
                }
                float mx = S[0][0];
#pragma unroll
                for (int kb = 0; kb < 2; ++kb)
#pragma unroll
                    for (int e = 0; e < 16; ++e) mx = fmaxf(mx, S[kb][e]);
                mx = fmaxf(mx, __shfl_xor(mx, 32));
                const float m_new = fmaxf(m_run, mx); const float alpha = __builtin_amdgcn_exp2f(m_run - m_new); m_run = m_new;
                float rsum = 0.f;
#pragma unroll
                for (int kb = 0; kb < 2; ++kb)
#pragma unroll
                    for (int e = 0; e < 16; ++e) { const float pv = __builtin_amdgcn_exp2f(S[kb][e] - m_new); S[kb][e] = pv; rsum += pv; }
                rsum += __shfl_xor(rsum, 32);
                l_run = l_run * alpha + rsum;
#pragma unroll
                for (int db = 0; db < 4; ++db)
#pragma unroll
                    for (int e = 0; e < 16; ++e) O[db][e] *= alpha;
                bf16x8 pf[2][2];
#pragma unroll
                for (int kb = 0; kb < 2; ++kb)
#pragma unroll
                    for (int s = 0; s < 2; ++s) { const unsigned a0 = pg8::cvt_pk_bf16(S[kb][8 * s + 0], S[kb][8 * s + 1]), a1 = pg8::cvt_pk_bf16(S[kb][8 * s + 2], S[kb][8 * s + 3]),
                                                                 a2 = pg8::cvt_pk_bf16(S[kb][8 * s + 4], S[kb][8 * s + 5]), a3 = pg8::cvt_pk_bf16(S[kb][8 * s + 6], S[kb][8 * s + 7]);
                        pf[kb][s] = __builtin_bit_cast(bf16x8, (v4u){a0, a1, a2, a3}); }
#pragma unroll
                for (int db = 0; db < 4; ++db)
#pragma unroll
                    for (int kb = 0; kb < 2; ++kb)
#pragma unroll
                        for (int s = 0; s < 2; ++s) { LAS unsigned char* vp = st + AT_VOFF + (32 * db + r32) * AT_VLD + (32 * kb + 16 * s + 4 * hh) * 2;
                            const v2u lo = *(const LAS v2u*)vp, hi = *(const LAS v2u*)(vp + 16);
                            const bf16x8 vf = __builtin_bit_cast(bf16x8, (v4u){lo.x, lo.y, hi.x, hi.y});
                            O[db] = __builtin_amdgcn_mfma_f32_32x32x16_bf16(vf, pf[kb][s], O[db], 0, 0, 0); if (kb == 1 && s == 1) asm volatile("" ::: "memory"); }
            }
            const float inv = 1.0f / l_run;
            GAS unsigned char* o_t = (GAS unsigned char*)(OB + ((size_t)b * 2048 + 256 * qb) * 1024 + h * 128); const unsigned ooff = (unsigned)(32 * w + r32) * 2048u; asm volatile("" : "+s"(o_t));
#pragma unroll
            for (int db = 0; db < 4; ++db)
#pragma unroll
                for (int g4 = 0; g4 < 4; ++g4) { const int d = 32 * db + 8 * g4 + 4 * hh;
                    *(GAS v2u*)(o_t + ooff + 2 * d) = (v2u){pk2(O[db][4 * g4 + 0] * inv, O[db][4 * g4 + 1] * inv), pk2(O[db][4 * g4 + 2] * inv, O[db][4 * g4 + 3] * inv)}; }
#undef AT_LOAD
#undef AT_STORE
        }
    }
    __syncthreads();
}
constexpr size_t WS_S0 = WS_FAST_END;
constexpr size_t WS_XS = WS_S0;
constexpr size_t WS_XSB = WS_XS + 512 * 1024;
constexpr size_t WS_RSTDS = WS_XSB + 256 * 1024;
constexpr size_t WS_SR = WS_RSTDS + 4096;
constexpr size_t WS_SRDQ = WS_SR + 128 * 5632 * 4;
constexpr size_t WS_SRUQ = WS_SRDQ + 128 * 832 * 4;
constexpr size_t WS_SQL = WS_SRUQ + 128 * 1536 * 4;
constexpr size_t WS_DQSS = WS_SQL + 128 * 2048 * 4;
constexpr size_t WS_SG2 = WS_DQSS + 128 * 64 * 4;
constexpr size_t WS_SGU = WS_SG2 + 128 * 2048 * 2;
constexpr size_t WS_SOL = WS_SGU + 128 * 2816 * 2;
constexpr size_t WS_SOB = WS_SOL + 128 * 2048 * 2;
constexpr int NSPLIT = 8;
constexpr size_t WS_PART = WS_SOB + 128 * 1024 * 2;
constexpr size_t WS_PM = WS_PART + (size_t)128 * NSPLIT * 8 * 256 * 4;
constexpr size_t WS_PL = WS_PM + 128 * NSPLIT * 8 * 4;
constexpr size_t WS_S_END = WS_PL + 128 * NSPLIT * 8 * 4;
static_assert(WS_S_END <= WS_NAIVE, "ws map (sample)");

template <bool AF32, bool OUTBF>
__device__ __forceinline__ void sgemm_phase(Frame& F, const void* Ap, int lda, size_t a_hs, const bf16* Btp, int ldb, size_t b_hs, int nheads, int Nh, int K, float* C, bf16* Cb, int ldc, size_t c_hs, float* ss, int ssld) {
    const int lane = F.lane, w = F.wave, i16 = lane & 15, q = lane >> 4, nks = K >> 5, uph = Nh >> 4;
    LAS float* red = (LAS float*)F.lds;
    for (int u = F.vcu; u < nheads * uph; u += F.G) {
        const int h = u / uph, n0 = 16 * (u % uph);
        const bf16* Bt = Btp + (size_t)h * b_hs + (size_t)(n0 + i16) * ldb + 8 * q;
        f32x4 acc[8];
#pragma unroll
        for (int m = 0; m < 8; ++m) acc[m] = (f32x4){0.f, 0.f, 0.f, 0.f};
        for (int ks = w; ks < nks; ks += 8) {
            const bf16x8 bfr = *(const GAS bf16x8*)(Bt + 32 * ks);
#pragma unroll
            for (int m = 0; m < 8; ++m) { bf16x8 afr;
                if (AF32) { const float* ap = (const float*)Ap + (size_t)h * a_hs + (size_t)(16 * m + i16) * lda + 32 * ks + 8 * q; const f32x4 x0 = *(const GAS f32x4*)ap, x1 = *(const GAS f32x4*)(ap + 4);
                    afr = __builtin_bit_cast(bf16x8, (v4u){pk2(x0.x, x0.y), pk2(x0.z, x0.w), pk2(x1.x, x1.y), pk2(x1.z, x1.w)}); }
                else afr = *(const GAS bf16x8*)((const bf16*)Ap + (size_t)h * a_hs + (size_t)(16 * m + i16) * lda + 32 * ks + 8 * q);
                acc[m] = __builtin_amdgcn_mfma_f32_16x16x32_bf16(bfr, afr, acc[m], 0, 0, 0); }
        }
        __syncthreads();
#pragma unroll
        for (int m = 0; m < 8; ++m) *(LAS f32x4*)(red + ((w * 128 + 16 * m + i16) * 16 + 4 * q)) = acc[m];
        __syncthreads();
        { const int row = F.tid >> 2, c4 = (F.tid & 3) * 4; f32x4 s = (f32x4){0.f, 0.f, 0.f, 0.f};
#pragma unroll
          for (int w2 = 0; w2 < 8; ++w2) s += *(const LAS f32x4*)(red + ((w2 * 128 + row) * 16 + c4));
          if (OUTBF) *(GAS v2u*)(Cb + (size_t)h * c_hs + (size_t)row * ldc + n0 + c4) = (v2u){pk2(s.x, s.y), pk2(s.z, s.w)};
          else *(GAS f32x4*)(C + (size_t)h * c_hs + (size_t)row * ldc + n0 + c4) = s;
          if (ss) { float sq = (s.x * s.x + s.y * s.y) + (s.z * s.z + s.w * s.w); sq += __shfl_xor(sq, 1); sq += __shfl_xor(sq, 2); if ((F.tid & 3) == 0) ss[(size_t)row * ssld + u] = sq; } }
    }
    __syncthreads();
}
__device__ __forceinline__ float block_sum512(Frame& F, float v, LAS float* red) {
    v = wave_sum(v); __syncthreads(); if (F.lane == 0) red[F.wave] = v; __syncthreads();
    return ((red[0] + red[1]) + (red[2] + red[3])) + ((red[4] + red[5]) + (red[6] + red[7]));
}
__device__ __forceinline__ float gelu_erf_f(float v) { return 0.5f * v * (1.0f + erff(v * 0.70710678118654752f)); }
__device__ __forceinline__ void s_rowA2(Frame& F, const float* SR, const float* RSTDS, const float* sgu_g, const float* w_s, const float* b_s, float* chunkv_out, bf16* SG2) {
    LAS float* ub = (LAS float*)F.lds; LAS float* red = ub + 2048;
    for (int row = F.vcu; row < MS; row += F.G) {
        const float rs = RSTDS[row]; const int c0 = 8 * F.tid; float z[8];
        { const f32x4 a = *(const GAS f32x4*)(SR + (size_t)row * 4096 + c0), b = *(const GAS f32x4*)(SR + (size_t)row * 4096 + c0 + 4);
          z[0] = gelu_erf_f(a.x * rs); z[1] = gelu_erf_f(a.y * rs); z[2] = gelu_erf_f(a.z * rs); z[3] = gelu_erf_f(a.w * rs); z[4] = gelu_erf_f(b.x * rs); z[5] = gelu_erf_f(b.y * rs); z[6] = gelu_erf_f(b.z * rs); z[7] = gelu_erf_f(b.w * rs); }
        float sq = 0.f;
        if (F.tid >= 256) {
#pragma unroll
            for (int e = 0; e < 8; ++e) sq += z[e] * z[e]; }
        else {
#pragma unroll
            for (int e = 0; e < 8; ++e) ub[c0 + e] = z[e]; }
        const float tot = block_sum512(F, sq, red);
        if (F.tid >= 256) { const float rv = rsqrtf(tot * (1.0f / 2048.0f) + EPS); const int cv = c0 - 2048, g = cv >> 8; const float wg = w_s[(size_t)g * 128 * 128], bg = b_s[g * 128]; float o[8];
#pragma unroll
            for (int e = 0; e < 8; ++e) { const float vn = z[e] * rv * sgu_g[cv + e]; chunkv_out[(size_t)row * 2048 + cv + e] = vn; o[e] = ub[cv + e] * (wg * vn + bg); }
            *(GAS v4u*)(SG2 + (size_t)row * 2048 + cv) = (v4u){pk2(o[0], o[1]), pk2(o[2], o[3]), pk2(o[4], o[5]), pk2(o[6], o[7])}; }
        __syncthreads();
    }
}
__device__ __forceinline__ void s_rowpost(Frame& F, const float* SR, const float* gain, float* XS, bf16* XSB, float* RSTDS, float* Y) {
    const int gw = F.vcu * NWAVES + F.wave, NGW = F.G * NWAVES;
    for (int m = gw; m < MS; m += NGW) {
        const GAS f32x4* mr = (const GAS f32x4*)(SR + (size_t)m * 1024) + F.lane; const GAS f32x4* gr = (const GAS f32x4*)gain + F.lane; GAS f32x4* xr = (GAS f32x4*)(XS + (size_t)m * 1024) + F.lane;
        f32x4 mv[4]; float ss = 0.f;
#pragma unroll
        for (int j = 0; j < 4; ++j) { mv[j] = mr[64 * j]; ss += (mv[j].x * mv[j].x + mv[j].y * mv[j].y) + (mv[j].z * mv[j].z + mv[j].w * mv[j].w); }
        const float rm = rsqrtf(wave_sum(ss) * (1.0f / 1024.0f) + EPS);
        GAS v2u* xb = (GAS v2u*)(XSB + (size_t)m * 1024) + F.lane; float s = 0.f;
#pragma unroll
        for (int j = 0; j < 4; ++j) { f32x4 x = xr[64 * j]; x = x + mv[j] * rm * gr[64 * j]; xr[64 * j] = x; if (Y) ((GAS f32x4*)(Y + (size_t)m * 1024) + F.lane)[64 * j] = x;
            s += (x.x * x.x + x.y * x.y) + (x.z * x.z + x.w * x.w); xb[64 * j] = (v2u){pk2(x.x, x.y), pk2(x.z, x.w)}; }
        s = wave_sum(s); if (F.lane == 0) RSTDS[m] = rsqrtf(s * (1.0f / 1024.0f) + EPS);
    }
}
__device__ __forceinline__ void s_rowconv(Frame& F, const float* SR, const float* RSTDS, const float* state  , const float* cw, const float* cb, float* conv_out  , bf16* SGUb) {
    for (int row = F.vcu; row < MS; row += F.G) {
        const float rs = RSTDS[row]; const float* s0 = state + (size_t)row * 2 * 5632; const float* s1 = s0 + 5632; const float* a = SR + (size_t)row * 5632; float* o0 = conv_out + (size_t)row * 2 * 5632; float* o1 = o0 + 5632;
        for (int j = F.tid; j < 2816; j += 512) {
            const float ag = a[j] * rs, au = a[j + 2816] * rs, p1g = s1[j], p1u = s1[j + 2816];
            o0[j] = p1g; o0[j + 2816] = p1u; o1[j] = ag; o1[j + 2816] = au;
            const float cg = cb[j] + s0[j] * cw[j] + p1g * cw[5632 + j] + ag * cw[2 * 5632 + j];
            const float cu = cb[j + 2816] + s0[j + 2816] * cw[j + 2816] + p1u * cw[5632 + j + 2816] + au * cw[2 * 5632 + j + 2816];
            SGUb[(size_t)row * 2816 + j] = (bf16)f2bf(gelu_tanh_fast(cg) * cu);
        }
    }
}
__device__ __forceinline__ float s_qscale(const float* RSTDS, const float* DQSS, int b) {
    const float rx = RSTDS[b]; float s = 0.f;
#pragma unroll
    for (int k = 0; k < 8; ++k) { const f32x4 v = *(const GAS f32x4*)(DQSS + (size_t)b * 64 + 4 * k); s += (v.x + v.y) + (v.z + v.w); }
    return rx * rsqrtf(rx * rx * s * (1.0f / 512.0f) + EPS);
}
constexpr int SA_LD = 656, SA_TILE = 16 * SA_LD;
__device__ __forceinline__ void sattn_phase(Frame& F, const float* SQL, const float* SRUQ, const float* RSTDS, const float* DQSS, const float* rope, const float* cache_ckv, const float* cache_kr, const int* page_table,
                                            float* PART, float* PM, float* PL) {
    const int lane = F.lane, w = F.wave, i16 = lane & 15, q = lane >> 4;
    LAS unsigned char* tile = F.lds + w * SA_TILE;
    for (int u = F.vcu; u < MS * NSPLIT; u += F.G) {
        const int b = u / NSPLIT, sp = u % NSPLIT;
        const float qs = s_qscale(RSTDS, DQSS, b);
        bf16x8 qf[10];
        if (i16 < 8) {
#pragma unroll
            for (int ks = 0; ks < 8; ++ks) { const float* p = SQL + ((size_t)b * 8 + i16) * 256 + 32 * ks + 8 * q; const f32x4 x0 = *(const GAS f32x4*)p * qs, x1 = *(const GAS f32x4*)(p + 4) * qs;
                qf[ks] = __builtin_bit_cast(bf16x8, (v4u){pk2(x0.x, x0.y), pk2(x0.z, x0.w), pk2(x1.x, x1.y), pk2(x1.z, x1.w)}); }
            const float* pp = SRUQ + (size_t)b * 1536 + i16 * 192 + 128 + 16 * q; float x1[8], x2[8], o1[8], o2[8];
            { const f32x4 a = *(const GAS f32x4*)pp, bb = *(const GAS f32x4*)(pp + 4), c = *(const GAS f32x4*)(pp + 8), d = *(const GAS f32x4*)(pp + 12);
              x1[0] = a.x; x2[0] = a.y; x1[1] = a.z; x2[1] = a.w; x1[2] = bb.x; x2[2] = bb.y; x1[3] = bb.z; x2[3] = bb.w; x1[4] = c.x; x2[4] = c.y; x1[5] = c.z; x2[5] = c.w; x1[6] = d.x; x2[6] = d.y; x1[7] = d.z; x2[7] = d.w; }
#pragma unroll
            for (int e = 0; e < 8; ++e) { const f32x2 cs = *(const GAS f32x2*)(rope + ((size_t)2048 * 32 + 8 * q + e) * 2); o1[e] = (x1[e] * cs.x - x2[e] * cs.y) * qs; o2[e] = (x2[e] * cs.x + x1[e] * cs.y) * qs; }
            qf[8] = __builtin_bit_cast(bf16x8, (v4u){pk2(o1[0], o1[1]), pk2(o1[2], o1[3]), pk2(o1[4], o1[5]), pk2(o1[6], o1[7])});
            qf[9] = __builtin_bit_cast(bf16x8, (v4u){pk2(o2[0], o2[1]), pk2(o2[2], o2[3]), pk2(o2[4], o2[5]), pk2(o2[6], o2[7])});
        } else {
#pragma unroll
            for (int ks = 0; ks < 10; ++ks) qf[ks] = (bf16x8){0, 0, 0, 0, 0, 0, 0, 0};
        }
        f32x4 raw[10][2];
#define SA_LOAD(gi) do { const int key0_ = sp * (PAST_LEN / NSPLIT) + 16 * (gi); const int page_ = page_table[b * NPAGES + (key0_ >> 7)]; const size_t slot_ = (size_t)page_ * PAGE + (key0_ & 127) + i16; \
            const float* cr_ = cache_ckv + slot_ * KV_LORA + 8 * q; const float* kr_ = cache_kr + slot_ * QK_ROPE + 8 * q; \
            _Pragma("unroll") for (int ks = 0; ks < 8; ++ks) { raw[ks][0] = *(const GAS f32x4*)(cr_ + 32 * ks); raw[ks][1] = *(const GAS f32x4*)(cr_ + 32 * ks + 4); } \
            _Pragma("unroll") for (int ks = 0; ks < 2; ++ks) { raw[8 + ks][0] = *(const GAS f32x4*)(kr_ + 32 * ks); raw[8 + ks][1] = *(const GAS f32x4*)(kr_ + 32 * ks + 4); } } while (0)
        SA_LOAD(w);
        float m_run = -1.0e30f, l_run = 0.f;
        f32x4 O[16];
#pragma unroll
        for (int cb = 0; cb < 16; ++cb) O[cb] = (f32x4){0.f, 0.f, 0.f, 0.f};
        __syncthreads();
#pragma unroll 1
        for (int i = 0; i < (PAST_LEN / NSPLIT / 16) / 8; ++i) {
#pragma unroll
            for (int ks = 0; ks < 10; ++ks) { const f32x4 x0 = raw[ks][0], x1 = raw[ks][1];
                *(LAS v4u*)(tile + i16 * SA_LD + (32 * ks + 8 * q) * 2) = (v4u){pk2(x0.x, x0.y), pk2(x0.z, x0.w), pk2(x1.x, x1.y), pk2(x1.z, x1.w)}; }
            if (i + 1 < (PAST_LEN / NSPLIT / 16) / 8) SA_LOAD(w + 8 * (i + 1));
            LDS_WAIT();
            f32x4 sacc = (f32x4){0.f, 0.f, 0.f, 0.f};
#pragma unroll
            for (int ks = 0; ks < 10; ++ks) { const bf16x8 kf = *(const LAS bf16x8*)(tile + i16 * SA_LD + (32 * ks + 8 * q) * 2); sacc = __builtin_amdgcn_mfma_f32_16x16x32_bf16(kf, qf[ks], sacc, 0, 0, 0); }
            float mx = fmaxf(fmaxf(sacc[0], sacc[1]), fmaxf(sacc[2], sacc[3])); mx = fmaxf(mx, __shfl_xor(mx, 16)); mx = fmaxf(mx, __shfl_xor(mx, 32));
            const float m_new = fmaxf(m_run, mx), alpha = __builtin_amdgcn_exp2f(m_run - m_new); m_run = m_new;
            const float p0 = __builtin_amdgcn_exp2f(sacc[0] - m_new), p1 = __builtin_amdgcn_exp2f(sacc[1] - m_new), p2 = __builtin_amdgcn_exp2f(sacc[2] - m_new), p3 = __builtin_amdgcn_exp2f(sacc[3] - m_new);
            float rsum = (p0 + p1) + (p2 + p3); rsum += __shfl_xor(rsum, 16); rsum += __shfl_xor(rsum, 32);
            l_run = l_run * alpha + rsum;
            const bf16x8 pf = __builtin_bit_cast(bf16x8, (v4u){pk2(p0, p1), pk2(p2, p3), 0u, 0u});
#pragma unroll
            for (int cb = 0; cb < 16; ++cb) { const s16x4 t4 = tr_read(tile + (4 * q + (i16 >> 2)) * SA_LD + (16 * cb + 4 * (i16 & 3)) * 2);
                const bf16x8 vf = (bf16x8){t4[0], t4[1], t4[2], t4[3], 0, 0, 0, 0};
                O[cb] = O[cb] * alpha; O[cb] = __builtin_amdgcn_mfma_f32_16x16x32_bf16(vf, pf, O[cb], 0, 0, 0); }
            LDS_WAIT();
        }
#undef SA_LOAD
        __syncthreads();
        { LAS float* Ob = (LAS float*)F.lds; LAS float* mb = (LAS float*)(F.lds + 65536); LAS float* lb = mb + 64;
          if (i16 < 8) {
#pragma unroll
              for (int cb = 0; cb < 16; ++cb) *(LAS f32x4*)(Ob + ((w * 8 + i16) * 256 + 16 * cb + 4 * q)) = O[cb];
              if (q == 0) { mb[w * 8 + i16] = m_run; lb[w * 8 + i16] = l_run; } }
          __syncthreads();
          const int hd = F.tid >> 6, c4 = (F.tid & 63) * 4; float M = mb[hd];
#pragma unroll
          for (int w2 = 1; w2 < 8; ++w2) M = fmaxf(M, mb[w2 * 8 + hd]);
          f32x4 acc = (f32x4){0.f, 0.f, 0.f, 0.f}; float L = 0.f;
#pragma unroll
          for (int w2 = 0; w2 < 8; ++w2) { const float sc = __builtin_amdgcn_exp2f(mb[w2 * 8 + hd] - M); acc += *(const LAS f32x4*)(Ob + ((w2 * 8 + hd) * 256 + c4)) * sc; L += lb[w2 * 8 + hd] * sc; }
          *(GAS f32x4*)(PART + ((size_t)u * 8 + hd) * 256 + c4) = acc;
          if ((F.tid & 63) == 0) { PM[(size_t)u * 8 + hd] = M; PL[(size_t)u * 8 + hd] = L; } }
    }
    __syncthreads();
}
__device__ __forceinline__ void scombine_phase(Frame& F, int first, const float* SRDQ, const float* SQL, const float* SRUQ, const float* RSTDS, const float* DQSS, const float* rope, const float* kv_g,
                                               const float* PART, const float* PM, const float* PL, float* out_ckv, float* out_kr, bf16* SOL) {
    LAS float* ckn = (LAS float*)F.lds; LAS float* krn = ckn + 256; LAS float* red = krn + 64;
    for (int b = F.vcu; b < MS; b += F.G) {
        __syncthreads();
        if (first) {
            const float rx = RSTDS[b]; float v = 0.f, sq = 0.f;
            if (F.tid < 256) { v = SRDQ[(size_t)b * 832 + 512 + F.tid] * rx; sq = v * v; }
            const float tot = block_sum512(F, sq, red);
            if (F.tid < 256) { const float o = v * rsqrtf(tot * (1.0f / 256.0f) + EPS) * kv_g[F.tid]; ckn[F.tid] = o; out_ckv[(size_t)b * 256 + F.tid] = o; }
            else if (F.tid < 288) { const int i = F.tid - 256; const float x1 = SRDQ[(size_t)b * 832 + 768 + i] * rx, x2 = SRDQ[(size_t)b * 832 + 800 + i] * rx; const f32x2 cs = *(const GAS f32x2*)(rope + ((size_t)2048 * 32 + i) * 2);
                const float o1 = x1 * cs.x - x2 * cs.y, o2 = x2 * cs.x + x1 * cs.y; krn[i] = o1; krn[32 + i] = o2; out_kr[(size_t)b * 64 + i] = o1; out_kr[(size_t)b * 64 + 32 + i] = o2; }
        } else {
            if (F.tid < 256) ckn[F.tid] = out_ckv[(size_t)b * 256 + F.tid]; else if (F.tid < 320) krn[F.tid - 256] = out_kr[(size_t)b * 64 + (F.tid - 256)];
        }
        __syncthreads();
        const float qs = s_qscale(RSTDS, DQSS, b);
        const int hd = F.wave, c4 = F.lane * 4;
        const f32x4 ql = *(const GAS f32x4*)(SQL + ((size_t)b * 8 + hd) * 256 + c4); const f32x4 cn = *(const LAS f32x4*)(ckn + c4);
        float dot = (ql.x * cn.x + ql.y * cn.y) + (ql.z * cn.z + ql.w * cn.w);
        if (F.lane < 32) { const float* pp = SRUQ + (size_t)b * 1536 + hd * 192 + 128; const float x1 = pp[2 * F.lane], x2 = pp[2 * F.lane + 1]; const f32x2 cs = *(const GAS f32x2*)(rope + ((size_t)2048 * 32 + F.lane) * 2);
            dot += (x1 * cs.x - x2 * cs.y) * krn[F.lane] + (x2 * cs.x + x1 * cs.y) * krn[32 + F.lane]; }
        const float sn = wave_sum(dot) * qs;
        float M = sn;
#pragma unroll
        for (int sp = 0; sp < NSPLIT; ++sp) M = fmaxf(M, PM[((size_t)b * NSPLIT + sp) * 8 + hd]);
        const float en = __builtin_amdgcn_exp2f(sn - M); float L = en; f32x4 acc = cn * en;
#pragma unroll
        for (int sp = 0; sp < NSPLIT; ++sp) { const size_t pi = ((size_t)b * NSPLIT + sp) * 8 + hd; const float sc = __builtin_amdgcn_exp2f(PM[pi] - M); L += PL[pi] * sc; acc += *(const GAS f32x4*)(PART + pi * 256 + c4) * sc; }
        const float inv = 1.0f / L;
        *(GAS v2u*)(SOL + ((size_t)b * 8 + hd) * 256 + c4) = (v2u){pk2(acc.x * inv, acc.y * inv), pk2(acc.z * inv, acc.w * inv)};
    }
    __syncthreads();
}
__device__ __forceinline__ void s_prologue(Frame& F, const float* x_sample, float* XS, bf16* XSB, float* RSTDS) {
    const int gw = F.vcu * NWAVES + F.wave, NGW = F.G * NWAVES;
    for (int m = gw; m < MS; m += NGW) {
        const GAS f32x4* xr = (const GAS f32x4*)(x_sample + (size_t)m * 1024) + F.lane; GAS f32x4* xo = (GAS f32x4*)(XS + (size_t)m * 1024) + F.lane; GAS v2u* xb = (GAS v2u*)(XSB + (size_t)m * 1024) + F.lane; float s = 0.f;
#pragma unroll
        for (int j = 0; j < 4; ++j) { const f32x4 v = xr[64 * j]; xo[64 * j] = v; s += (v.x * v.x + v.y * v.y) + (v.z * v.z + v.w * v.w); xb[64 * j] = (v2u){pk2(v.x, v.y), pk2(v.z, v.w)}; }
        s = wave_sum(s); if (F.lane == 0) RSTDS[m] = rsqrtf(s * (1.0f / 1024.0f) + EPS);
    }
}
constexpr int NPH_A = 8;
constexpr int NPH_FAST = 1 + 2 * NPH_A + 12 + 12;
#define X ((float*)(ws + WS_X))
#define XB ((bf16*)(ws + WS_XB))
#define RSTD ((float*)(ws + WS_RSTD))
#define U ((bf16*)(ws + WS_U))
#define V ((bf16*)(ws + WS_V))
#define VSS ((float*)(ws + WS_VSS))
#define G2 ((bf16*)(ws + WS_G2))
#define MO ((float*)(ws + WS_MO))
#define MSS ((float*)(ws + WS_MSS))
#define AB ((bf16*)(ws + WS_AB))
#define GU ((bf16*)(ws + WS_GU))
#define CQ ((bf16*)(ws + WS_CQ))
#define CQSS ((float*)(ws + WS_CQSS))
#define KVR ((float*)(ws + WS_KVR))
#define Qb ((bf16*)(ws + WS_Q))
#define CKVB ((bf16*)(ws + WS_CKVB))
#define KRB ((bf16*)(ws + WS_KRB))
#define KN ((bf16*)(ws + WS_KN))
#define VT ((bf16*)(ws + WS_VT))
#define OB ((bf16*)(ws + WS_OB))
#define ROPE ((const float*)(ws + WS_ROPE))
#define y_prompt ((float*)Ap->out)
#define y_sample ((float*)Ap->out + (size_t)MP * D_MODEL)
#define ckv_s (conv_p + (size_t)DEPTH * BATCH * 2 * FF2)
#define kr_s (ckv_s + (size_t)MS * KV_LORA)
#define conv_s (kr_s + (size_t)MS * QK_ROPE)
#define chunkv_s (conv_s + (size_t)DEPTH * MS * 2 * FF2)
#define XS ((float*)(ws + WS_XS))
#define XSB ((bf16*)(ws + WS_XSB))
#define RSTDS ((float*)(ws + WS_RSTDS))
#define SR ((float*)(ws + WS_SR))
#define SRDQ ((float*)(ws + WS_SRDQ))
#define SRUQ ((float*)(ws + WS_SRUQ))
#define SQL ((float*)(ws + WS_SQL))
#define DQSS ((float*)(ws + WS_DQSS))
#define SG2 ((bf16*)(ws + WS_SG2))
#define SGUB ((bf16*)(ws + WS_SGU))
#define SOL ((bf16*)(ws + WS_SOL))
#define SOB ((bf16*)(ws + WS_SOB))
#define PART ((float*)(ws + WS_PART))
#define PMx ((float*)(ws + WS_PM))
#define PLx ((float*)(ws + WS_PL))
#define ckv_p ((float*)Ap->out + (size_t)MP * D_MODEL + (size_t)MS * D_MODEL)
#define kr_p (ckv_p + (size_t)MP * KV_LORA)
#define conv_p (kr_p + (size_t)MP * QK_ROPE)

#define PHASE_BEGIN if (ph >= lo && ph < hi) { asm volatile("" : "+s"(Ap)); ws = Ap->ws; F.lane = pg8::lane_id_opaque(); F.tid = F.wave * 64 + F.lane;
#define RELANE() do { F.lane = pg8::lane_id_opaque(); F.tid = F.wave * 64 + F.lane; } while (0)
#define PHASE_END if (ph + 1 < hi) xcd_barrier(bar, F.tid == 0); } ++ph;
template <int LAYER> __device__ __forceinline__ void layer_phases(Frame& F, ArgsP& Ap, GAS unsigned char*& ws, const XcdBarrier& bar, int& ph, const int lo, const int hi) {
    constexpr int layer = LAYER;
#define SGEMM(AF, OB_, Ap, lda, ahs, Btp, ldb, bhs, nh, Nh, K, C, Cb, ldc, chs, ss, ssld) sgemm_phase<AF, OB_>(F, Ap, lda, ahs, Btp, ldb, bhs, nh, Nh, K, C, Cb, ldc, chs, ss, ssld)
    if (layer < 2) {
        PHASE_BEGIN {
            { pg8::Gemm g{XB, (const bf16*)(ws + WS_WIN) + (size_t)layer * 4096 * 1024, MP, 4096, 1024}; pg8::StaticOrder S; S.init(MP, 4096, F.G, (int)blockIdx.x);
              pg8::EpiZ E{U, V, RSTD, VSS};
              pg8::gemm_phase<pg8::EpiZ, pg8::StaticOrder, true, true>(F.lds + RING_OFF, g, S, E, F.wave); }
            RELANE(); SGEMM(false, false, XSB, 1024, 0, (const bf16*)(ws + WS_WIN) + (size_t)layer * 4096 * 1024, 1024, 0, 1, 4096, 1024, SR, nullptr, 4096, 0, nullptr, 0);
        } PHASE_END
        PHASE_BEGIN {
            sgu_phase(F, U, V, VSS, ((const float*)Ap->w_s) + (size_t)layer * 8 * 128 * 128, ((const float*)Ap->b_s) + (size_t)layer * 8 * 128, ((const float*)Ap->sgu_g) + (size_t)layer * 2048, G2);
            RELANE(); s_rowA2(F, SR, RSTDS, ((const float*)Ap->sgu_g) + (size_t)layer * 2048, ((const float*)Ap->w_s) + (size_t)layer * 8 * 128 * 128, ((const float*)Ap->b_s) + (size_t)layer * 8 * 128, chunkv_s + (size_t)layer * MS * 2048, SG2);
        } PHASE_END
        PHASE_BEGIN {
            { pg8::Gemm g{G2, (const bf16*)(ws + WS_WOUT) + (size_t)layer * 1024 * 2048, MP, 1024, 2048}; pg8::StaticOrder S; S.init(MP, 1024, F.G, (int)blockIdx.x);
              pg8::EpiF32SS E{MO, 1024, MSS, 16};
              pg8::gemm_phase<pg8::EpiF32SS, pg8::StaticOrder, true, true>(F.lds + RING_OFF, g, S, E, F.wave); }
            RELANE(); SGEMM(false, false, SG2, 2048, 0, (const bf16*)(ws + WS_WOUT) + (size_t)layer * 1024 * 2048, 2048, 0, 1, 1024, 2048, SR, nullptr, 1024, 0, nullptr, 0);
        } PHASE_END
        PHASE_BEGIN { thin_post(F, MO, MSS, ((const float*)Ap->post_mix_g) + layer * 1024, X, XB, RSTD, nullptr); RELANE(); s_rowpost(F, SR, ((const float*)Ap->post_mix_g) + layer * 1024, XS, XSB, RSTDS, nullptr); } PHASE_END
    } else {
        constexpr int j = layer - 2;
        PHASE_BEGIN {
            { pg8::Gemm g{XB, (const bf16*)(ws + (j ? WS_WDQ1 : WS_WDQ0)), MP, j ? 512 : 1024, 1024}; pg8::StaticOrder S; S.init(MP, j ? 512 : 1024, F.G, (int)blockIdx.x);
              pg8::EpiDq E{CQ, RSTD, CQSS, KVR};
              pg8::gemm_phase<pg8::EpiDq, pg8::StaticOrder, true, true>(F.lds + RING_OFF, g, S, E, F.wave); }
            RELANE(); SGEMM(false, false, XSB, 1024, 0, (const bf16*)(ws + (j ? WS_WDQ1 : WS_WDQ0)), 1024, 0, 1, j ? 512 : 832, 1024, SRDQ, nullptr, 832, 0, DQSS, 64);
        } PHASE_END
        PHASE_BEGIN {
            if (j == 0) kvfinal_phase(F, KVR, ((const float*)Ap->kv_g), ROPE, ckv_p, kr_p, CKVB, KRB);
            { pg8::Gemm g{CQ, (const bf16*)(ws + WS_WUQ) + (size_t)j * 1536 * 512, MP, 1536, 512}; pg8::StaticOrder S; S.init(MP, 1536, F.G, (int)blockIdx.x);
              pg8::EpiQ E{Qb, CQSS, ROPE};
              pg8::gemm_phase<pg8::EpiQ, pg8::StaticOrder, true, true>(F.lds + RING_OFF, g, S, E, F.wave); }
            RELANE(); SGEMM(true, false, SRDQ, 832, 0, (const bf16*)(ws + WS_WUQ) + (size_t)j * 1536 * 512, 512, 0, 1, 1536, 512, SRUQ, nullptr, 1536, 0, nullptr, 0);
        } PHASE_END
        PHASE_BEGIN {
            if (j == 0) {
                { pg8::Gemm g{CKVB, (const bf16*)(ws + WS_WKV), MP, 1024, 256}; pg8::StaticOrder S; S.init(MP, 1024, F.G, (int)blockIdx.x); pg8::EpiBf E{KN, 1024};
                  pg8::gemm_phase<pg8::EpiBf, pg8::StaticOrder, true, true>(F.lds + RING_OFF, g, S, E, F.wave); }
                { pg8::Gemm g{(const bf16*)(ws + WS_WKV) + (size_t)1024 * 256, CKVB, 1024, MP, 256}; pg8::StaticOrder S; S.init(1024, MP, F.G, (int)blockIdx.x); pg8::EpiBf E{VT, MP};
                  pg8::gemm_phase<pg8::EpiBf, pg8::StaticOrder, true, true>(F.lds + RING_OFF, g, S, E, F.wave); }
            }
            RELANE(); SGEMM(true, false, SRUQ, 1536, 192, (const bf16*)(ws + WS_WUKN), 1024, 128, 8, 256, 128, SQL, nullptr, 2048, 256, nullptr, 0);
        } PHASE_END
        PHASE_BEGIN {
            attn_phase(F, Qb, KN, KRB, VT, OB);
            RELANE(); sattn_phase(F, SQL, SRUQ, RSTDS, DQSS, ROPE, ((const float*)Ap->cache_ckv), ((const float*)Ap->cache_kr), ((const int*)Ap->page_table), PART, PMx, PLx);
        } PHASE_END
        PHASE_BEGIN {
            { pg8::Gemm g{OB, (const bf16*)(ws + WS_WO) + (size_t)j * 1024 * 1024, MP, 1024, 1024}; pg8::StaticOrder S; S.init(MP, 1024, F.G, (int)blockIdx.x);
              pg8::EpiF32SS E{MO, 1024, MSS, 16};
              pg8::gemm_phase<pg8::EpiF32SS, pg8::StaticOrder, true, true>(F.lds + RING_OFF, g, S, E, F.wave); }
            RELANE(); scombine_phase(F, j == 0, SRDQ, SQL, SRUQ, RSTDS, DQSS, ROPE, ((const float*)Ap->kv_g), PART, PMx, PLx, ckv_s, kr_s, SOL);
        } PHASE_END
        PHASE_BEGIN {
            thin_post(F, MO, MSS, ((const float*)Ap->post_mix_g) + layer * 1024, X, XB, RSTD, nullptr);
            RELANE(); SGEMM(false, true, SOL, 2048, 256, (const bf16*)(ws + WS_WKV) + (size_t)1024 * 256, 256, (size_t)128 * 256, 8, 128, 256, nullptr, SOB, 1024, 128, nullptr, 0);
        } PHASE_END
    }
    PHASE_BEGIN {
        { pg8::Gemm g{XB, (const bf16*)(ws + WS_WUP) + (size_t)layer * 5632 * 1024, MP, 5632, 1024}; pg8::StaticOrder S; S.init(MP, 5632, F.G, (int)blockIdx.x);
          pg8::EpiUp E{AB, RSTD, conv_p + (size_t)layer * 8 * 2 * 5632};
          pg8::gemm_phase<pg8::EpiUp, pg8::StaticOrder, true, true>(F.lds + RING_OFF, g, S, E, F.wave); }
        RELANE(); if (layer < 2) SGEMM(false, false, XSB, 1024, 0, (const bf16*)(ws + WS_WUP) + (size_t)layer * 5632 * 1024, 1024, 0, 1, 5632, 1024, SR, nullptr, 5632, 0, nullptr, 0);
        else SGEMM(false, false, SOB, 1024, 0, (const bf16*)(ws + WS_WO) + (size_t)(layer - 2) * 1024 * 1024, 1024, 0, 1, 1024, 1024, SR, nullptr, 1024, 0, nullptr, 0);
    } PHASE_END
    PHASE_BEGIN {
        conv_phase(F, AB, ((const float*)Ap->conv_w) + (size_t)layer * 3 * 5632, ((const float*)Ap->conv_b) + (size_t)layer * 5632, GU);
        RELANE(); if (layer < 2) s_rowconv(F, SR, RSTDS, ((const float*)Ap->state_conv) + (size_t)layer * MS * 2 * 5632, ((const float*)Ap->conv_w) + (size_t)layer * 3 * 5632, ((const float*)Ap->conv_b) + (size_t)layer * 5632, conv_s + (size_t)layer * MS * 2 * 5632, SGUB);
        else s_rowpost(F, SR, ((const float*)Ap->post_mix_g) + layer * 1024, XS, XSB, RSTDS, nullptr);
    } PHASE_END
    PHASE_BEGIN {
        { pg8::Gemm g{GU, (const bf16*)(ws + WS_WDN) + (size_t)layer * 1024 * 2816, MP, 1024, 2816}; pg8::StaticOrder S; S.init(MP, 1024, F.G, (int)blockIdx.x);
          pg8::EpiF32SS E{MO, 1024, MSS, 16};
          pg8::gemm_phase<pg8::EpiF32SS, pg8::StaticOrder, true, true>(F.lds + RING_OFF, g, S, E, F.wave); }
        RELANE(); if (layer < 2) SGEMM(false, false, SGUB, 2816, 0, (const bf16*)(ws + WS_WDN) + (size_t)layer * 1024 * 2816, 2816, 0, 1, 1024, 2816, SR, nullptr, 1024, 0, nullptr, 0);
        else SGEMM(false, false, XSB, 1024, 0, (const bf16*)(ws + WS_WUP) + (size_t)layer * 5632 * 1024, 1024, 0, 1, 5632, 1024, SR, nullptr, 5632, 0, nullptr, 0);
    } PHASE_END
    PHASE_BEGIN {
        thin_post(F, MO, MSS, ((const float*)Ap->post_ffn_g) + layer * 1024, X, XB, RSTD, layer == 3 ? y_prompt : nullptr);
        RELANE(); if (layer < 2) s_rowpost(F, SR, ((const float*)Ap->post_ffn_g) + layer * 1024, XS, XSB, RSTDS, nullptr);
        else s_rowconv(F, SR, RSTDS, ((const float*)Ap->state_conv) + (size_t)layer * MS * 2 * 5632, ((const float*)Ap->conv_w) + (size_t)layer * 3 * 5632, ((const float*)Ap->conv_b) + (size_t)layer * 5632, conv_s + (size_t)layer * MS * 2 * 5632, SGUB);
    } PHASE_END
    if (layer >= 2) {
        PHASE_BEGIN { SGEMM(false, false, SGUB, 2816, 0, (const bf16*)(ws + WS_WDN) + (size_t)layer * 1024 * 2816, 2816, 0, 1, 1024, 2816, SR, nullptr, 1024, 0, nullptr, 0); } PHASE_END
        PHASE_BEGIN { s_rowpost(F, SR, ((const float*)Ap->post_ffn_g) + layer * 1024, XS, XSB, RSTDS, layer == 3 ? y_sample : nullptr); } PHASE_END
    }
#undef SGEMM
}
__global__ void __launch_bounds__(NWAVES * 64, 2) fwd(Args A_) {
    extern __shared__ __attribute__((aligned(16))) unsigned char lds_raw[];
    Frame F;
    F.lds = (LAS unsigned char*)lds_raw;
    F.MISC = (volatile LAS unsigned*)(F.lds + MISC_OFF);
    F.tid = threadIdx.x; F.lane = F.tid & 63; F.wave = __builtin_amdgcn_readfirstlane(F.tid >> 6);
    F.G = gridDim.x; { const int bx = blockIdx.x; F.vcu = (F.G % 8 == 0) ? (bx % 8) * (F.G / 8) + bx / 8 : bx; }
    ArgsP Ap = (ArgsP)__builtin_amdgcn_kernarg_segment_ptr();
    GAS unsigned char* ws = Ap->ws;
    F.ctl = (gu32*)(ws + WS_CTL);
    for (int u = F.tid; u < (LDS_BYTES - LDSCTL_OFF) / 4; u += NWAVES * 64) ((LAS unsigned*)(F.lds + LDSCTL_OFF))[u] = 0u;
    __syncthreads();
    XcdBarrier bar = xcd_barrier_post((unsigned*)(F.ctl + CW_BAR), F.MISC + 8, F.tid == 0);
    const int lo = Ap->ph_lo, hi = Ap->ph_hi; int ph = 0;
    PHASE_BEGIN { p0_prologue(F, Ap); RELANE(); s_prologue(F, ((const float*)Ap->x_sample), XS, XSB, RSTDS); } PHASE_END
    layer_phases<0>(F, Ap, ws, bar, ph, lo, hi);
    layer_phases<1>(F, Ap, ws, bar, ph, lo, hi);
    layer_phases<2>(F, Ap, ws, bar, ph, lo, hi);
    layer_phases<3>(F, Ap, ws, bar, ph, lo, hi);
}
#undef PHASE_BEGIN
#undef PHASE_END
#undef X
#undef XB
#undef RSTD
#undef U
#undef V
#undef VSS
#undef G2
#undef MO
#undef MSS
#undef AB
#undef GU
#undef CQ
#undef CQSS
#undef KVR
#undef Qb
#undef CKVB
#undef KRB
#undef KN
#undef VT
#undef OB
#undef ROPE
#undef y_prompt
#undef y_sample
#undef ckv_s
#undef kr_s
#undef conv_s
#undef chunkv_s
#undef XS
#undef XSB
#undef RSTDS
#undef SR
#undef SRDQ
#undef SRUQ
#undef SQL
#undef DQSS
#undef SG2
#undef SGUB
#undef SOL
#undef SOB
#undef PART
#undef PMx
#undef PLx
#undef ckv_p
#undef kr_p
#undef conv_p

struct Ptrs {
    const float *x_prompt, *x_sample, *cache_ckv, *cache_kr, *state_conv; const int* page_table;
    const float *pre_mix_g, *post_mix_g, *pre_ffn_g, *post_ffn_g, *w_in_a, *sgu_g, *w_s, *b_s, *w_out_a, *kv_in_g, *w_dkv, *kv_g, *w_uk, *w_uv, *w_dq, *q_g, *w_uq, *w_o, *w_up, *conv_w, *conv_b, *w_down;
};
static void gemm(hipStream_t st, bool tb, const float* A, int lda, const float* B, int ldb, float* C, int ldc, int M, int N, int K, int accum = 0) {
    dim3 grid(N / 64, M / 64);
    if (tb) hipLaunchKernelGGL(nk_gemm<true>, grid, dim3(256), 0, st, A, lda, B, ldb, C, ldc, M, N, K, accum);
    else hipLaunchKernelGGL(nk_gemm<false>, grid, dim3(256), 0, st, A, lda, B, ldb, C, ldc, M, N, K, accum);
}
struct Bufs { float *X, *H, *Z, *G2, *MO, *A, *GU, *KV, *CKV, *KR, *CQ, *Q, *QL, *QP, *OL, *O, *S, *Ss; };

static void run_group_naive(hipStream_t st, const Ptrs& P, Bufs W, const float* xin, int nb, int T, int pos0, bool sample, int first_layer,
                            float* y, float* out_ckv, float* out_kr, float* out_conv, float* out_chunkv) {
    const int M = nb * T;
    W.CKV = out_ckv; W.KR = out_kr;
    if (first_layer == 0) (void)hipMemcpyAsync(W.X, xin, (size_t)M * D_MODEL * 4, hipMemcpyDeviceToDevice, st);
    const float scale = 1.0f / sqrtf((float)(QK_NOPE + QK_ROPE));
    for (int layer = first_layer; layer < DEPTH; ++layer) {
        if (layer == N_A) {
            hipLaunchKernelGGL(nk_rmsnorm, dim3(M), dim3(256), 0, st, W.X, D_MODEL, P.kv_in_g, W.H, D_MODEL, D_MODEL);
            gemm(st, false, W.H, D_MODEL, P.w_dkv, 320, W.KV, 320, M, 320, D_MODEL);
            hipLaunchKernelGGL(nk_rmsnorm, dim3(M), dim3(256), 0, st, W.KV, 320, P.kv_g, W.CKV, KV_LORA, KV_LORA);
            hipLaunchKernelGGL(nk_rope, dim3(1024), dim3(256), 0, st, W.KV, 320, 256, 0, 1, W.KR, 64, 0, 0, M, T, pos0);
        }
        hipLaunchKernelGGL(nk_rmsnorm, dim3(M), dim3(256), 0, st, W.X, D_MODEL, P.pre_mix_g + layer * D_MODEL, W.H, D_MODEL, D_MODEL);
        if (layer < N_A) {
            gemm(st, false, W.H, D_MODEL, P.w_in_a + (size_t)layer * D_MODEL * 4096, 4096, W.Z, 4096, M, 4096, D_MODEL);
            hipLaunchKernelGGL(nk_gelu_exact, dim3(2048), dim3(256), 0, st, W.Z, (size_t)M * 4096);
            hipLaunchKernelGGL(nk_rmsnorm, dim3(M), dim3(256), 0, st, W.Z + 2048, 4096, P.sgu_g + layer * 2048, W.Z + 2048, 4096, 2048);
            if (sample) hipLaunchKernelGGL(nk_copy2d, dim3(256), dim3(256), 0, st, W.Z + 2048, 4096, out_chunkv + (size_t)layer * M * 2048, 2048, M, 2048);
            const int cl = T >= CHUNK ? CHUNK : T;
            hipLaunchKernelGGL(nk_sgu, dim3(M / cl, 8), dim3(256), 0, st, W.Z, P.w_s + (size_t)layer * 8 * CHUNK * CHUNK, P.b_s + (size_t)layer * 8 * CHUNK, W.G2, cl);
            gemm(st, false, W.G2, 2048, P.w_out_a + (size_t)layer * 2048 * D_MODEL, D_MODEL, W.MO, D_MODEL, M, D_MODEL, 2048);
        } else {
            const int j = layer - N_A;
            gemm(st, false, W.H, D_MODEL, P.w_dq + (size_t)j * D_MODEL * Q_LORA, Q_LORA, W.Q  , Q_LORA, M, Q_LORA, D_MODEL);
            hipLaunchKernelGGL(nk_rmsnorm, dim3(M), dim3(256), 0, st, W.Q, Q_LORA, P.q_g + j * Q_LORA, W.CQ, Q_LORA, Q_LORA);
            gemm(st, false, W.CQ, Q_LORA, P.w_uq + (size_t)j * Q_LORA * 1536, 1536, W.Q, 1536, M, 1536, Q_LORA);
            hipLaunchKernelGGL(nk_rope, dim3(1024), dim3(256), 0, st, W.Q, 1536, 128, 192, 8, W.QP, 512, 0, 64, M, T, pos0);
            for (int h = 0; h < NH; ++h) gemm(st, true, W.Q + h * 192, 1536, P.w_uk + h * 128, 1024, W.QL + h * 256, 2048, M, 256, 128);
            if (!sample) {
                for (int b = 0; b < nb; ++b) for (int h = 0; h < NH; ++h) {
                    gemm(st, true, W.QL + (size_t)b * T * 2048 + h * 256, 2048, W.CKV + (size_t)b * T * 256, 256, W.S, T, T, T, 256, 0);
                    gemm(st, true, W.QP + (size_t)b * T * 512 + h * 64, 512, W.KR + (size_t)b * T * 64, 64, W.S, T, T, T, 64, 1);
                    hipLaunchKernelGGL(nk_softmax_causal, dim3(T), dim3(256), 0, st, W.S, T, scale);
                    gemm(st, false, W.S, T, W.CKV + (size_t)b * T * 256, 256, W.OL + (size_t)b * T * 2048 + h * 256, 2048, T, 256, T, 0);
                }
            } else {
                hipLaunchKernelGGL(nk_sattn_scores, dim3(MS), dim3(256), 0, st, W.QL, W.QP, P.cache_ckv, P.cache_kr, P.page_table, W.CKV, W.KR, W.Ss, scale);
                hipLaunchKernelGGL(nk_sattn_softmax, dim3(MS * 8), dim3(256), 0, st, W.Ss);
                hipLaunchKernelGGL(nk_sattn_pv, dim3(MS), dim3(256), 0, st, W.Ss, P.cache_ckv, P.page_table, W.CKV, W.OL);
            }
            for (int h = 0; h < NH; ++h) gemm(st, false, W.OL + h * 256, 2048, P.w_uv + h * 128, 1024, W.O + h * 128, 1024, M, 128, 256);
            gemm(st, false, W.O, 1024, P.w_o + (size_t)j * 1024 * 1024, 1024, W.MO, 1024, M, 1024, 1024);
        }
        hipLaunchKernelGGL(nk_resid_rmsnorm, dim3(M), dim3(256), 0, st, W.X, W.MO, P.post_mix_g + layer * D_MODEL, D_MODEL);
        hipLaunchKernelGGL(nk_rmsnorm, dim3(M), dim3(256), 0, st, W.X, D_MODEL, P.pre_ffn_g + layer * D_MODEL, W.H, D_MODEL, D_MODEL);
        gemm(st, false, W.H, D_MODEL, P.w_up + (size_t)layer * D_MODEL * FF2, FF2, W.A, FF2, M, FF2, D_MODEL);
        hipLaunchKernelGGL(nk_conv_gate, dim3(4096), dim3(256), 0, st, W.A, sample ? P.state_conv + (size_t)layer * nb * 2 * FF2 : (const float*)nullptr,
                           P.conv_w + (size_t)layer * 3 * FF2, P.conv_b + (size_t)layer * FF2, W.GU, out_conv + (size_t)layer * nb * 2 * FF2, nb, T);
        gemm(st, false, W.GU, D_FF, P.w_down + (size_t)layer * D_FF * D_MODEL, D_MODEL, W.MO, D_MODEL, M, D_MODEL, D_FF);
        hipLaunchKernelGGL(nk_resid_rmsnorm, dim3(M), dim3(256), 0, st, W.X, W.MO, P.post_ffn_g + layer * D_MODEL, D_MODEL);
    }
    (void)hipMemcpyAsync(y, W.X, (size_t)M * D_MODEL * 4, hipMemcpyDeviceToDevice, st);
}

extern "C" void kernel_launch(void* const* d_in, const int* in_sizes, int n_in, void* d_out, int out_size, void* d_ws, size_t ws_size, hipStream_t stream) {
    Ptrs P;
    P.x_prompt = (const float*)d_in[0]; P.x_sample = (const float*)d_in[1]; P.cache_ckv = (const float*)d_in[2]; P.cache_kr = (const float*)d_in[3]; P.state_conv = (const float*)d_in[4];
    P.page_table = (const int*)d_in[5]; P.pre_mix_g = (const float*)d_in[6]; P.post_mix_g = (const float*)d_in[7]; P.pre_ffn_g = (const float*)d_in[8]; P.post_ffn_g = (const float*)d_in[9];
    P.w_in_a = (const float*)d_in[10]; P.sgu_g = (const float*)d_in[11]; P.w_s = (const float*)d_in[12]; P.b_s = (const float*)d_in[13]; P.w_out_a = (const float*)d_in[14];
    P.kv_in_g = (const float*)d_in[15]; P.w_dkv = (const float*)d_in[16]; P.kv_g = (const float*)d_in[17]; P.w_uk = (const float*)d_in[18]; P.w_uv = (const float*)d_in[19];
    P.w_dq = (const float*)d_in[20]; P.q_g = (const float*)d_in[21]; P.w_uq = (const float*)d_in[22]; P.w_o = (const float*)d_in[23]; P.w_up = (const float*)d_in[24];
    P.conv_w = (const float*)d_in[25]; P.conv_b = (const float*)d_in[26]; P.w_down = (const float*)d_in[27];

    float* out = (float*)d_out;
    float* y_prompt = out; float* y_sample = y_prompt + (size_t)MP * D_MODEL; float* ckv_p = y_sample + (size_t)MS * D_MODEL; float* kr_p = ckv_p + (size_t)MP * KV_LORA;
    float* conv_p = kr_p + (size_t)MP * QK_ROPE; float* ckv_s = conv_p + (size_t)DEPTH * BATCH * 2 * FF2; float* kr_s = ckv_s + (size_t)MS * KV_LORA;
    float* conv_s = kr_s + (size_t)MS * QK_ROPE; float* chunkv_s = conv_s + (size_t)DEPTH * MS * 2 * FF2;

    static int grid = 0;
    if (grid == 0) {
        int dev = 0, cus = 0;
        if (hipGetDevice(&dev) != hipSuccess || hipDeviceGetAttribute(&cus, hipDeviceAttributeMultiprocessorCount, dev) != hipSuccess) { fprintf(stderr, "kernel_launch: device query failed\n"); grid = -1; return; }
        if (hipFuncSetAttribute((const void*)fwd, hipFuncAttributeMaxDynamicSharedMemorySize, LDS_BYTES) != hipSuccess) { fprintf(stderr, "kernel_launch: hipFuncSetAttribute failed\n"); grid = -1; return; }
        (void)hipGetLastError();
        grid = cus;
    }
    if (grid < 0) return;

    float* w = (float*)((unsigned char*)d_ws + WS_NAIVE); size_t off = 0;
    auto take = [&](size_t n) { float* p = w + off; off += (n + 63) & ~(size_t)63; return p; };
    Bufs W;
    W.X = take((size_t)MP * 1024); W.H = take((size_t)MP * 1024); W.Z = take((size_t)MP * 4096); W.G2 = take((size_t)MP * 2048); W.MO = take((size_t)MP * 1024);
    W.A = take((size_t)MP * FF2); W.GU = take((size_t)MP * D_FF); W.KV = take((size_t)MP * 320); W.CKV = nullptr; W.KR = nullptr;
    W.CQ = take((size_t)MP * 512); W.Q = take((size_t)MP * 1536); W.QL = take((size_t)MP * 2048); W.QP = take((size_t)MP * 512); W.OL = take((size_t)MP * 2048);
    W.O = take((size_t)MP * 1024); W.S = take((size_t)SEQ * SEQ); W.Ss = take((size_t)MS * 8 * SLD);
    if (WS_NAIVE + off * 4 > ws_size) { fprintf(stderr, "workspace too small: need %zu have %zu\n", WS_NAIVE + off * 4, ws_size); return; }

    (void)hipMemsetAsync((char*)d_ws + WS_CTL, 0, CTL_ZERO_BYTES, stream);
    Args a{};
    a.x_prompt = (decltype(a.x_prompt))P.x_prompt; a.x_sample = (decltype(a.x_sample))P.x_sample; a.cache_ckv = (decltype(a.cache_ckv))P.cache_ckv; a.cache_kr = (decltype(a.cache_kr))P.cache_kr; a.state_conv = (decltype(a.state_conv))P.state_conv; a.page_table = (decltype(a.page_table))P.page_table;
    a.pre_mix_g = (decltype(a.pre_mix_g))P.pre_mix_g; a.post_mix_g = (decltype(a.post_mix_g))P.post_mix_g; a.pre_ffn_g = (decltype(a.pre_ffn_g))P.pre_ffn_g; a.post_ffn_g = (decltype(a.post_ffn_g))P.post_ffn_g; a.w_in_a = (decltype(a.w_in_a))P.w_in_a; a.sgu_g = (decltype(a.sgu_g))P.sgu_g; a.w_s = (decltype(a.w_s))P.w_s; a.b_s = (decltype(a.b_s))P.b_s;
    a.w_out_a = (decltype(a.w_out_a))P.w_out_a; a.kv_in_g = (decltype(a.kv_in_g))P.kv_in_g; a.w_dkv = (decltype(a.w_dkv))P.w_dkv; a.kv_g = (decltype(a.kv_g))P.kv_g; a.w_uk = (decltype(a.w_uk))P.w_uk; a.w_uv = (decltype(a.w_uv))P.w_uv; a.w_dq = (decltype(a.w_dq))P.w_dq; a.q_g = (decltype(a.q_g))P.q_g; a.w_uq = (decltype(a.w_uq))P.w_uq; a.w_o = (decltype(a.w_o))P.w_o;
    a.w_up = (decltype(a.w_up))P.w_up; a.conv_w = (decltype(a.conv_w))P.conv_w; a.conv_b = (decltype(a.conv_b))P.conv_b; a.w_down = (decltype(a.w_down))P.w_down; a.out = (GAS float*)out; a.ws = (GAS unsigned char*)d_ws;
#ifndef MK_PER_PHASE
    a.ph_lo = 0; a.ph_hi = NPH_FAST; hipLaunchKernelGGL(fwd, dim3(grid), dim3(NWAVES * 64), LDS_BYTES, stream, a);
#else
    for (int ph = 0; ph < NPH_FAST; ++ph) { a.ph_lo = ph; a.ph_hi = ph + 1; hipLaunchKernelGGL(fwd, dim3(grid), dim3(NWAVES * 64), LDS_BYTES, stream, a); }
#endif
    { const hipError_t le = hipPeekAtLastError(); if (le != hipSuccess) fprintf(stderr, "kernel_launch: launch failed: %s\n", hipGetErrorName(le)); }

}
```

Baseline: 4.006 ms.

## Fuse ConvFFN depthwise conv and gating into up-projection GEMM epilogue

New measurement: 3.591 ms. 1.12x faster.

```diff
diff --git a/kernel.hip b/kernel.hip
--- a/kernel.hip
+++ b/kernel.hip
@@ -288,20 +288,61 @@
                 if (isv) { s = half_reduce_fq(s); if (fq == 0) vss[(size_t)row * 32 + (u.pn - 8) * 4 + wc] = s; } }
     }
 };
-struct EpiUp {
+template <int CTRL> __device__ __forceinline__ float dppf(float old, float src) { return __builtin_bit_cast(float, __builtin_amdgcn_update_dpp(__builtin_bit_cast(int, old), __builtin_bit_cast(int, src), CTRL, 0xf, 0xf, false)); }
+__device__ __forceinline__ float row_prev1(float cur, float prevblk) { return dppf<0x111>(dppf<0x121>(0.f, prevblk), cur); }
+__device__ __forceinline__ float row_prev2(float cur, float prevblk) { return dppf<0x112>(dppf<0x122>(0.f, prevblk), cur); }
+__device__ __forceinline__ float gelu_tanh_e(float x) { const float uu = 0.7978845608028654f * (x + 0.044715f * x * x * x); const float e = __builtin_amdgcn_exp2f(-2.8853900817779268f * uu); return x * __builtin_amdgcn_rcpf(1.0f + e); }
+struct EpiUpConv {
     static constexpr bool PERM = true, AFTER_DRAIN = false;
-    bf16_t* AB; const float* rstd; float* conv_out;
+    bf16_t* GU; const float* rstd; const float* cw; const float* cb; float* conv_out; float* halo; PG8_LAS unsigned char* xl;
     __device__ __forceinline__ void operator()(const f32x4 (&acc)[2][2][4][2], const Unit& u, int wr, int wc, int fr, int fq) const {
-        const int row0 = u.pm * BM + wr * 64 + fr, col0 = u.pn * BM + wc * 32 + 8 * fq;
+        const int row0 = u.pm * BM + wr * 64 + fr; const int cl = wc * 32 + 8 * fq;
+        float rs[2][4];
 #pragma unroll
         for (int ai = 0; ai < 2; ++ai)
 #pragma unroll
-            for (int m = 0; m < 4; ++m) { const int row = row0 + ai * HALF + m * 16; const float rs = rstd[row]; bf16_t* rowp = AB + (size_t)row * 5632 + col0; const int t = row & 2047;
-#pragma unroll
-                for (int bj = 0; bj < 2; ++bj) { const f32x4 v0 = acc[ai][bj][m][0] * rs, v1 = acc[ai][bj][m][1] * rs;
-                    u32x4 w; w.x = cvt_pk_bf16(v0[0], v0[1]); w.y = cvt_pk_bf16(v0[2], v0[3]); w.z = cvt_pk_bf16(v1[0], v1[1]); w.w = cvt_pk_bf16(v1[2], v1[3]);
-                    *(u32x4*)(rowp + bj * HALF) = w;
-                    if (t >= 2046) { float* o = conv_out + ((size_t)(row >> 11) * 2 + (t - 2046)) * 5632 + col0 + bj * HALF; *(f32x4*)o = v0; *(f32x4*)(o + 4) = v1; } } }
+            for (int m = 0; m < 4; ++m) rs[ai][m] = rstd[row0 + ai * HALF + m * 16];
+        PG8_LAS f32x4* XL = (PG8_LAS f32x4*)xl;
+        if (fr >= 14) {
+#pragma unroll
+            for (int ai = 0; ai < 2; ++ai) { const int slot = ai * 2 + wr;
+#pragma unroll
+                for (int bj = 0; bj < 2; ++bj)
+#pragma unroll
+                    for (int n = 0; n < 2; ++n) { const f32x4 v = acc[ai][bj][3][n] * rs[ai][3];
+                        if (slot < 3) XL[((slot * 4 + wc) * 2 + (fr - 14)) * 16 + (bj * 2 + n) * 4 + fq] = v;
+                        else *(f32x4*)(halo + ((size_t)u.pm * 4 + 2 + (fr - 14)) * 5632 + bj * 2816 + u.pn * 128 + cl + 4 * n) = v; } }
+        }
+        if (wr == 0 && fr < 2) {
+#pragma unroll
+            for (int bj = 0; bj < 2; ++bj)
+#pragma unroll
+                for (int n = 0; n < 2; ++n) *(f32x4*)(halo + ((size_t)u.pm * 4 + fr) * 5632 + bj * 2816 + u.pn * 128 + cl + 4 * n) = acc[0][bj][0][n] * rs[0][0];
+        }
+        asm volatile("s_waitcnt lgkmcnt(0)" ::: "memory"); __builtin_amdgcn_s_barrier(); asm volatile("" ::: "memory");
+#pragma unroll
+        for (int n = 0; n < 2; ++n) {
+            const int gcol = u.pn * 128 + cl + 4 * n;
+            const f32x4 wg0 = *(const f32x4*)(cw + gcol), wg1 = *(const f32x4*)(cw + 5632 + gcol), wg2 = *(const f32x4*)(cw + 2 * 5632 + gcol), bg = *(const f32x4*)(cb + gcol);
+            const f32x4 wu0 = *(const f32x4*)(cw + 2816 + gcol), wu1 = *(const f32x4*)(cw + 5632 + 2816 + gcol), wu2 = *(const f32x4*)(cw + 2 * 5632 + 2816 + gcol), bu = *(const f32x4*)(cb + 2816 + gcol);
+#pragma unroll
+            for (int ai = 0; ai < 2; ++ai) {
+                f32x4 pg = (f32x4){0.f, 0.f, 0.f, 0.f}, pu = (f32x4){0.f, 0.f, 0.f, 0.f};
+                if (ai * 2 + wr > 0) { const int ps = ai * 2 + wr - 1; const int b0 = ((ps * 4 + wc) * 2) * 16 + fq;
+                    const f32x4 g0 = XL[b0 + n * 4], g1 = XL[b0 + 16 + n * 4], u0 = XL[b0 + (2 + n) * 4], u1 = XL[b0 + 16 + (2 + n) * 4];
+                    pg = fr == 15 ? g1 : g0; pu = fr == 15 ? u1 : u0; }
+#pragma unroll
+                for (int m = 0; m < 4; ++m) { const int row = row0 + ai * HALF + m * 16; const f32x4 cg = acc[ai][0][m][n] * rs[ai][m], cu = acc[ai][1][m][n] * rs[ai][m]; float o[4];
+#pragma unroll
+                    for (int i = 0; i < 4; ++i) { const float vg = bg[i] + wg0[i] * row_prev2(cg[i], pg[i]) + wg1[i] * row_prev1(cg[i], pg[i]) + wg2[i] * cg[i];
+                        const float vu = bu[i] + wu0[i] * row_prev2(cu[i], pu[i]) + wu1[i] * row_prev1(cu[i], pu[i]) + wu2[i] * cu[i]; o[i] = gelu_tanh_e(vg) * vu; }
+                    typedef unsigned u32x2 __attribute__((ext_vector_type(2)));
+                    *(u32x2*)(GU + (size_t)row * 2816 + gcol) = (u32x2){cvt_pk_bf16(o[0], o[1]), cvt_pk_bf16(o[2], o[3])};
+                    const int t = row & 2047;
+                    if (t >= 2046) { float* co = conv_out + ((size_t)(row >> 11) * 2 + (t - 2046)) * 5632 + gcol; *(f32x4*)co = cg; *(f32x4*)(co + 2816) = cu; }
+                    pg = cg; pu = cu; }
+            }
+        }
     }
 };
 struct EpiDq {
@@ -599,7 +640,8 @@
 static_assert(WS_FAST_END <= WS_NAIVE, "ws map");
 constexpr int CW_TMO = 0, CW_CODE = 1, CW_BAR = 4096;
 constexpr int RING_OFF = 0, RING_BYTES = 131072;
-constexpr int LDSCTL_OFF = RING_BYTES, MISC_OFF = LDSCTL_OFF + 320;
+constexpr int XL_OFF = 131072;
+constexpr int LDSCTL_OFF = 139264, MISC_OFF = LDSCTL_OFF + 320;
 constexpr int LDS_BYTES = 147456;
 constexpr int NWAVES = 8;
 constexpr float LOG2E = 1.4426950408889634f;
@@ -618,30 +660,38 @@
     return v;
 }
 __device__ __forceinline__ void p0_transpose_item(const float* W, int K, int N, bf16* WT, int row_off, const float* kscale, float cscale, int mode, LAS float* scr, int item, int lane) {
-    const int nblk = N / 32, kb = item / nblk, nb = item % nblk, k0 = 64 * kb, n0 = 32 * nb;
-#pragma unroll 8
-    for (int i = 0; i < 32; ++i) { const int kk = 2 * i + (lane >> 5); const float sc = (kscale ? kscale[k0 + kk] : 1.0f) * cscale; scr[kk * 33 + (lane & 31)] = W[(size_t)(k0 + kk) * N + n0 + (lane & 31)] * sc; }
+    const int nblk = N / 64, kb = item / nblk, nb = item % nblk, k0 = 64 * kb, n0 = 64 * nb;
+    float v[64];
+#pragma unroll
+    for (int i = 0; i < 64; ++i) v[i] = W[(size_t)(k0 + i) * N + n0 + lane];
+    if (kscale) {
+#pragma unroll
+        for (int i = 0; i < 64; i += 4) { const f32x4 sc = *(const GAS f32x4*)(kscale + k0 + i); v[i] *= sc.x; v[i + 1] *= sc.y; v[i + 2] *= sc.z; v[i + 3] *= sc.w; }
+    }
+#pragma unroll
+    for (int i = 0; i < 64; ++i) scr[i * 65 + lane] = v[i] * cscale;
     LDS_WAIT(); asm volatile("" ::: "memory");
     const int c = lane & 7;
 #pragma unroll
-    for (int j = 0; j < 4; ++j) { const int n = (lane >> 3) + 8 * j; const LAS float* s = scr + (8 * c) * 33 + n;
-        v4u o; o.x = pk2(s[0 * 33], s[1 * 33]); o.y = pk2(s[2 * 33], s[3 * 33]); o.z = pk2(s[4 * 33], s[5 * 33]); o.w = pk2(s[6 * 33], s[7 * 33]);
+    for (int j = 0; j < 8; ++j) { const int n = (lane >> 3) + 8 * j; const LAS float* s = scr + (8 * c) * 65 + n;
+        v4u o; o.x = pk2(s[0 * 65], s[1 * 65]); o.y = pk2(s[2 * 65], s[3 * 65]); o.z = pk2(s[4 * 65], s[5 * 65]); o.w = pk2(s[6 * 65], s[7 * 65]);
         int dr = n0 + n;
         if (mode == 2) { const int h = dr / 192, cin = dr % 192; if (cin >= 128) { const int i = cin - 128; dr = h * 192 + 128 + 2 * (i & 31) + (i >> 5); } }
+        if (mode == 1) { const int half = dr / 2816, jj = dr % 2816; dr = (jj >> 7) * 256 + half * 128 + (jj & 127); }
         *(GAS v4u*)(WT + (size_t)(row_off + dr) * K + k0 + 8 * c) = o; }
     LDS_WAIT(); asm volatile("" ::: "memory");
 }
 __device__ __forceinline__ void p0_prologue(Frame& F, ArgsP Ap) {
     GAS unsigned char* ws = Ap->ws;
-    LAS float* scr = (LAS float*)(F.lds + RING_OFF + F.wave * 16384);
+    LAS float* scr = (LAS float*)(F.lds + RING_OFF + F.wave * 16640);
     const int gw = F.vcu * NWAVES + F.wave, NGW = F.G * NWAVES;
-    constexpr int I_IN = 16 * 128, I_OUT = 32 * 32, I_UP = 16 * 176, I_DN = 44 * 32, I_DQ = 16 * 16, I_DKV = 16 * 10, I_UQ = 8 * 48, I_KV = 4 * 32, I_O = 16 * 32;
+    constexpr int I_IN = 16 * 64, I_OUT = 32 * 16, I_UP = 16 * 88, I_DN = 44 * 16, I_DQ = 16 * 8, I_DKV = 16 * 5, I_UQ = 8 * 24, I_KV = 4 * 16, I_O = 16 * 16;
     constexpr int NITEMS = 2 * I_IN + 2 * I_OUT + 4 * I_UP + 4 * I_DN + 2 * I_DQ + I_DKV + 2 * I_UQ + 2 * I_KV + 2 * I_O;
     for (int it = gw; it < NITEMS; it += NGW) {
         int r = it;
         if (r < 2 * I_IN) { const int l = r / I_IN; p0_transpose_item(((const float*)Ap->w_in_a) + (size_t)l * 1024 * 4096, 1024, 4096, (bf16*)(ws + WS_WIN) + (size_t)l * 4096 * 1024, 0, ((const float*)Ap->pre_mix_g) + l * 1024, 1.0f, 0, scr, r % I_IN, F.lane); continue; } r -= 2 * I_IN;
         if (r < 2 * I_OUT) { const int l = r / I_OUT; p0_transpose_item(((const float*)Ap->w_out_a) + (size_t)l * 2048 * 1024, 2048, 1024, (bf16*)(ws + WS_WOUT) + (size_t)l * 1024 * 2048, 0, nullptr, 1.0f, 0, scr, r % I_OUT, F.lane); continue; } r -= 2 * I_OUT;
-        if (r < 4 * I_UP) { const int l = r / I_UP; p0_transpose_item(((const float*)Ap->w_up) + (size_t)l * 1024 * 5632, 1024, 5632, (bf16*)(ws + WS_WUP) + (size_t)l * 5632 * 1024, 0, ((const float*)Ap->pre_ffn_g) + l * 1024, 1.0f, 0, scr, r % I_UP, F.lane); continue; } r -= 4 * I_UP;
+        if (r < 4 * I_UP) { const int l = r / I_UP; p0_transpose_item(((const float*)Ap->w_up) + (size_t)l * 1024 * 5632, 1024, 5632, (bf16*)(ws + WS_WUP) + (size_t)l * 5632 * 1024, 0, ((const float*)Ap->pre_ffn_g) + l * 1024, 1.0f, 1, scr, r % I_UP, F.lane); continue; } r -= 4 * I_UP;
         if (r < 4 * I_DN) { const int l = r / I_DN; p0_transpose_item(((const float*)Ap->w_down) + (size_t)l * 2816 * 1024, 2816, 1024, (bf16*)(ws + WS_WDN) + (size_t)l * 1024 * 2816, 0, nullptr, 1.0f, 0, scr, r % I_DN, F.lane); continue; } r -= 4 * I_DN;
         if (r < 2 * I_DQ) { const int j = r / I_DQ; p0_transpose_item(((const float*)Ap->w_dq) + (size_t)j * 1024 * 512, 1024, 512, (bf16*)(ws + (j ? WS_WDQ1 : WS_WDQ0)), 0, ((const float*)Ap->pre_mix_g) + (2 + j) * 1024, 1.0f, 0, scr, r % I_DQ, F.lane); continue; } r -= 2 * I_DQ;
         if (r < I_DKV) { p0_transpose_item(((const float*)Ap->w_dkv), 1024, 320, (bf16*)(ws + WS_WDQ0), 512, ((const float*)Ap->kv_in_g), 1.0f, 0, scr, r, F.lane); continue; } r -= I_DKV;
@@ -724,35 +774,16 @@
     __syncthreads();
 }
 __device__ __forceinline__ float gelu_tanh_fast(float x) { const float u = 0.7978845608028654f * (x + 0.044715f * x * x * x); const float e = __builtin_amdgcn_exp2f(-2.0f * LOG2E * u); return x * __builtin_amdgcn_rcpf(1.0f + e); }
-__device__ __forceinline__ void unpack8(const v4u v, float (&f)[8]) { f[0] = bflo(v.x); f[1] = bfhi(v.x); f[2] = bflo(v.y); f[3] = bfhi(v.y); f[4] = bflo(v.z); f[5] = bfhi(v.z); f[6] = bflo(v.w); f[7] = bfhi(v.w); }
-__device__ __forceinline__ void conv_phase(Frame& F, const bf16* AB, const float* cw, const float* cb, bf16* GU) {
-    const int gt = F.vcu * 512 + F.tid, NT = F.G * 512;
-    for (int item = gt; item < 1024 * 352; item += NT) {
-        const int rb = item / 352, jc = item % 352, j0 = jc * 8, r0 = rb * 16;
-        float wg[3][8], wu[3][8], bg[8], bu[8];
-#pragma unroll
-        for (int k = 0; k < 3; ++k)
-#pragma unroll
-            for (int e = 0; e < 8; ++e) { wg[k][e] = cw[k * 5632 + j0 + e]; wu[k][e] = cw[k * 5632 + 2816 + j0 + e]; }
-#pragma unroll
-        for (int e = 0; e < 8; ++e) { bg[e] = cb[j0 + e]; bu[e] = cb[2816 + j0 + e]; }
-        float g2[8], g1[8], u2[8], u1[8];
-        if ((r0 & 2047) != 0) {
-            unpack8(*(const GAS v4u*)(AB + (size_t)(r0 - 2) * 5632 + j0), g2); unpack8(*(const GAS v4u*)(AB + (size_t)(r0 - 1) * 5632 + j0), g1);
-            unpack8(*(const GAS v4u*)(AB + (size_t)(r0 - 2) * 5632 + 2816 + j0), u2); unpack8(*(const GAS v4u*)(AB + (size_t)(r0 - 1) * 5632 + 2816 + j0), u1);
-        } else {
-#pragma unroll
-            for (int e = 0; e < 8; ++e) { g2[e] = 0.f; g1[e] = 0.f; u2[e] = 0.f; u1[e] = 0.f; }
-        }
-#pragma unroll 1
-        for (int i = 0; i < 16; ++i) {
-            float g0[8], u0[8], o[8];
-            unpack8(*(const GAS v4u*)(AB + (size_t)(r0 + i) * 5632 + j0), g0); unpack8(*(const GAS v4u*)(AB + (size_t)(r0 + i) * 5632 + 2816 + j0), u0);
-#pragma unroll
-            for (int e = 0; e < 8; ++e) { const float cg = bg[e] + wg[0][e] * g2[e] + wg[1][e] * g1[e] + wg[2][e] * g0[e]; const float cu = bu[e] + wu[0][e] * u2[e] + wu[1][e] * u1[e] + wu[2][e] * u0[e];
-                o[e] = gelu_tanh_fast(cg) * cu; g2[e] = g1[e]; g1[e] = g0[e]; u2[e] = u1[e]; u1[e] = u0[e]; }
-            *(GAS v4u*)(GU + (size_t)(r0 + i) * 2816 + j0) = (v4u){pk2(o[0], o[1]), pk2(o[2], o[3]), pk2(o[4], o[5]), pk2(o[6], o[7])};
-        }
+__device__ __forceinline__ void conv_patch_panel(Frame& F, int pm, const float* halo, const float* cw, const float* cb, bf16* GU) {
+    if ((pm & 7) == 0) return;
+    const float* hm2 = halo + ((size_t)(pm - 1) * 4 + 2) * 5632; const float* hm1 = hm2 + 5632; const float* h0 = halo + ((size_t)pm * 4) * 5632; const float* h1 = h0 + 5632;
+    for (int j = F.tid; j < 2816; j += 512) {
+        const float g_2 = hm2[j], g_1 = hm1[j], g0 = h0[j], g1 = h1[j], u_2 = hm2[j + 2816], u_1 = hm1[j + 2816], u0 = h0[j + 2816], u1 = h1[j + 2816];
+        const float w0g = cw[j], w1g = cw[5632 + j], w2g = cw[2 * 5632 + j], bg = cb[j], w0u = cw[2816 + j], w1u = cw[5632 + 2816 + j], w2u = cw[2 * 5632 + 2816 + j], bu = cb[2816 + j];
+        const float cg0 = bg + w0g * g_2 + w1g * g_1 + w2g * g0, cu0 = bu + w0u * u_2 + w1u * u_1 + w2u * u0;
+        const float cg1 = bg + w0g * g_1 + w1g * g0 + w2g * g1, cu1 = bu + w0u * u_1 + w1u * u0 + w2u * u1;
+        GU[(size_t)(pm * 256) * 2816 + j] = (bf16)f2bf(gelu_tanh_fast(cg0) * cu0);
+        GU[(size_t)(pm * 256 + 1) * 2816 + j] = (bf16)f2bf(gelu_tanh_fast(cg1) * cu1);
     }
 }
 __device__ __forceinline__ void kvfinal_phase(Frame& F, const float* KVR, const float* kv_g, const float* rope, float* out_ckv, float* out_kr, bf16* CKVB, bf16* KRB) {
@@ -901,24 +932,38 @@
 constexpr size_t WS_S_END = WS_PL + 128 * NSPLIT * 8 * 4;
 static_assert(WS_S_END <= WS_NAIVE, "ws map (sample)");
 
+template <bool AF32> struct SgFrag { bf16x8 b; bf16x8 a[8]; };
+template <bool AF32>
+__device__ __forceinline__ void sg_load(SgFrag<AF32>& f, const void* Ap, size_t arow0, int lda, const bf16* Bt, int kk) {
+    f.b = *(const GAS bf16x8*)(Bt + kk);
+#pragma unroll
+    for (int m = 0; m < 8; ++m) {
+        if (AF32) { const float* ap = (const float*)Ap + arow0 + (size_t)(16 * m) * lda + kk; const f32x4 x0 = *(const GAS f32x4*)ap, x1 = *(const GAS f32x4*)(ap + 4);
+            f.a[m] = __builtin_bit_cast(bf16x8, (v4u){pk2(x0.x, x0.y), pk2(x0.z, x0.w), pk2(x1.x, x1.y), pk2(x1.z, x1.w)}); }
+        else f.a[m] = *(const GAS bf16x8*)((const bf16*)Ap + arow0 + (size_t)(16 * m) * lda + kk); }
+}
 template <bool AF32, bool OUTBF>
-__device__ __forceinline__ void sgemm_phase(Frame& F, const void* Ap, int lda, size_t a_hs, const bf16* Btp, int ldb, size_t b_hs, int nheads, int Nh, int K, float* C, bf16* Cb, int ldc, size_t c_hs, float* ss, int ssld) {
-    const int lane = F.lane, w = F.wave, i16 = lane & 15, q = lane >> 4, nks = K >> 5, uph = Nh >> 4;
+__device__ __forceinline__ void sgemm_phase(Frame& F, const void* Ap, int lda, size_t a_hs, const bf16* Btp, int ldb, size_t b_hs, int nheads, int Nh, int K, int ksplit, float* C, bf16* Cb, int ldc, size_t c_hs, size_t slab, float* ss, int ssld) {
+    const int lane = F.lane, w = F.wave, i16 = lane & 15, q = lane >> 4, nks = (K >> 5) / ksplit, uph = Nh >> 4, ncol = nheads * uph;
     LAS float* red = (LAS float*)F.lds;
-    for (int u = F.vcu; u < nheads * uph; u += F.G) {
-        const int h = u / uph, n0 = 16 * (u % uph);
-        const bf16* Bt = Btp + (size_t)h * b_hs + (size_t)(n0 + i16) * ldb + 8 * q;
+    for (int u = F.vcu; u < ncol * ksplit; u += F.G) {
+        const int uc = u % ncol, sp = u / ncol, h = uc / uph, n0 = 16 * (uc % uph);
+        const bf16* Bt = Btp + (size_t)h * b_hs + (size_t)(n0 + i16) * ldb + 8 * q + 32 * sp * nks;
+        const size_t arow0 = (size_t)h * a_hs + (size_t)i16 * lda + 8 * q + 32 * sp * nks;
         f32x4 acc[8];
 #pragma unroll
         for (int m = 0; m < 8; ++m) acc[m] = (f32x4){0.f, 0.f, 0.f, 0.f};
-        for (int ks = w; ks < nks; ks += 8) {
-            const bf16x8 bfr = *(const GAS bf16x8*)(Bt + 32 * ks);
-#pragma unroll
-            for (int m = 0; m < 8; ++m) { bf16x8 afr;
-                if (AF32) { const float* ap = (const float*)Ap + (size_t)h * a_hs + (size_t)(16 * m + i16) * lda + 32 * ks + 8 * q; const f32x4 x0 = *(const GAS f32x4*)ap, x1 = *(const GAS f32x4*)(ap + 4);
-                    afr = __builtin_bit_cast(bf16x8, (v4u){pk2(x0.x, x0.y), pk2(x0.z, x0.w), pk2(x1.x, x1.y), pk2(x1.z, x1.w)}); }
-                else afr = *(const GAS bf16x8*)((const bf16*)Ap + (size_t)h * a_hs + (size_t)(16 * m + i16) * lda + 32 * ks + 8 * q);
-                acc[m] = __builtin_amdgcn_mfma_f32_16x16x32_bf16(bfr, afr, acc[m], 0, 0, 0); }
+        SgFrag<AF32> f0, f1;
+        if (w < nks) sg_load<AF32>(f0, Ap, arow0, lda, Bt, 32 * w);
+        for (int ks = w; ks < nks; ks += 16) {
+            if (ks + 8 < nks) sg_load<AF32>(f1, Ap, arow0, lda, Bt, 32 * (ks + 8));
+#pragma unroll
+            for (int m = 0; m < 8; ++m) acc[m] = __builtin_amdgcn_mfma_f32_16x16x32_bf16(f0.b, f0.a[m], acc[m], 0, 0, 0);
+            if (ks + 8 < nks) {
+                if (ks + 16 < nks) sg_load<AF32>(f0, Ap, arow0, lda, Bt, 32 * (ks + 16));
+#pragma unroll
+                for (int m = 0; m < 8; ++m) acc[m] = __builtin_amdgcn_mfma_f32_16x16x32_bf16(f1.b, f1.a[m], acc[m], 0, 0, 0);
+            }
         }
         __syncthreads();
 #pragma unroll
@@ -928,8 +973,8 @@
 #pragma unroll
           for (int w2 = 0; w2 < 8; ++w2) s += *(const LAS f32x4*)(red + ((w2 * 128 + row) * 16 + c4));
           if (OUTBF) *(GAS v2u*)(Cb + (size_t)h * c_hs + (size_t)row * ldc + n0 + c4) = (v2u){pk2(s.x, s.y), pk2(s.z, s.w)};
-          else *(GAS f32x4*)(C + (size_t)h * c_hs + (size_t)row * ldc + n0 + c4) = s;
-          if (ss) { float sq = (s.x * s.x + s.y * s.y) + (s.z * s.z + s.w * s.w); sq += __shfl_xor(sq, 1); sq += __shfl_xor(sq, 2); if ((F.tid & 3) == 0) ss[(size_t)row * ssld + u] = sq; } }
+          else *(GAS f32x4*)(C + (size_t)sp * slab + (size_t)h * c_hs + (size_t)row * ldc + n0 + c4) = s;
+          if (ss) { float sq = (s.x * s.x + s.y * s.y) + (s.z * s.z + s.w * s.w); sq += __shfl_xor(sq, 1); sq += __shfl_xor(sq, 2); if ((F.tid & 3) == 0) ss[(size_t)row * ssld + uc] = sq; } }
     }
     __syncthreads();
 }
@@ -959,13 +1004,13 @@
         __syncthreads();
     }
 }
-__device__ __forceinline__ void s_rowpost(Frame& F, const float* SR, const float* gain, float* XS, bf16* XSB, float* RSTDS, float* Y) {
+__device__ __forceinline__ void s_rowpost(Frame& F, const float* SR, int nparts, const float* gain, float* XS, bf16* XSB, float* RSTDS, float* Y) {
     const int gw = F.vcu * NWAVES + F.wave, NGW = F.G * NWAVES;
     for (int m = gw; m < MS; m += NGW) {
         const GAS f32x4* mr = (const GAS f32x4*)(SR + (size_t)m * 1024) + F.lane; const GAS f32x4* gr = (const GAS f32x4*)gain + F.lane; GAS f32x4* xr = (GAS f32x4*)(XS + (size_t)m * 1024) + F.lane;
         f32x4 mv[4]; float ss = 0.f;
 #pragma unroll
-        for (int j = 0; j < 4; ++j) { mv[j] = mr[64 * j]; ss += (mv[j].x * mv[j].x + mv[j].y * mv[j].y) + (mv[j].z * mv[j].z + mv[j].w * mv[j].w); }
+        for (int j = 0; j < 4; ++j) { mv[j] = mr[64 * j]; for (int p = 1; p < nparts; ++p) mv[j] += mr[(size_t)p * (128 * 1024 / 4) + 64 * j]; ss += (mv[j].x * mv[j].x + mv[j].y * mv[j].y) + (mv[j].z * mv[j].z + mv[j].w * mv[j].w); }
         const float rm = rsqrtf(wave_sum(ss) * (1.0f / 1024.0f) + EPS);
         GAS v2u* xb = (GAS v2u*)(XSB + (size_t)m * 1024) + F.lane; float s = 0.f;
 #pragma unroll
@@ -978,7 +1023,8 @@
     for (int row = F.vcu; row < MS; row += F.G) {
         const float rs = RSTDS[row]; const float* s0 = state + (size_t)row * 2 * 5632; const float* s1 = s0 + 5632; const float* a = SR + (size_t)row * 5632; float* o0 = conv_out + (size_t)row * 2 * 5632; float* o1 = o0 + 5632;
         for (int j = F.tid; j < 2816; j += 512) {
-            const float ag = a[j] * rs, au = a[j + 2816] * rs, p1g = s1[j], p1u = s1[j + 2816];
+            const int jp = (j >> 7) * 256 + (j & 127);
+            const float ag = a[jp] * rs, au = a[jp + 128] * rs, p1g = s1[j], p1u = s1[j + 2816];
             o0[j] = p1g; o0[j + 2816] = p1u; o1[j] = ag; o1[j + 2816] = au;
             const float cg = cb[j] + s0[j] * cw[j] + p1g * cw[5632 + j] + ag * cw[2 * 5632 + j];
             const float cu = cb[j + 2816] + s0[j + 2816] * cw[j + 2816] + p1u * cw[5632 + j + 2816] + au * cw[2 * 5632 + j + 2816];
@@ -1123,6 +1169,7 @@
 #define MO ((float*)(ws + WS_MO))
 #define MSS ((float*)(ws + WS_MSS))
 #define AB ((bf16*)(ws + WS_AB))
+#define HALO ((float*)(ws + WS_AB + (size_t)120 * MiB))
 #define GU ((bf16*)(ws + WS_GU))
 #define CQ ((bf16*)(ws + WS_CQ))
 #define CQSS ((float*)(ws + WS_CQSS))
@@ -1159,98 +1206,111 @@
 #define kr_p (ckv_p + (size_t)MP * KV_LORA)
 #define conv_p (kr_p + (size_t)MP * QK_ROPE)
 
+#ifndef DUPMASK
+#define DUPMASK 0
+#endif
+#define DUP_GEMM(...) for (int r_ = 0; r_ < ((DUPMASK & 1) ? 2 : 1); ++r_) { __VA_ARGS__ }
+#define DUP_ATTN(...) for (int r_ = 0; r_ < ((DUPMASK & 2) ? 2 : 1); ++r_) { __VA_ARGS__ }
+#define DUP_SATTN(...) for (int r_ = 0; r_ < ((DUPMASK & 4) ? 2 : 1); ++r_) { __VA_ARGS__ }
+#define DUP_CONV(...) for (int r_ = 0; r_ < ((DUPMASK & 8) ? 2 : 1); ++r_) { __VA_ARGS__ }
+#define DUP_SGU(...) for (int r_ = 0; r_ < ((DUPMASK & 16) ? 2 : 1); ++r_) { __VA_ARGS__ }
 #define PHASE_BEGIN if (ph >= lo && ph < hi) { asm volatile("" : "+s"(Ap)); ws = Ap->ws; F.lane = pg8::lane_id_opaque(); F.tid = F.wave * 64 + F.lane;
 #define RELANE() do { F.lane = pg8::lane_id_opaque(); F.tid = F.wave * 64 + F.lane; } while (0)
-#define PHASE_END if (ph + 1 < hi) xcd_barrier(bar, F.tid == 0); } ++ph;
+#define PHASE_END if (ph + 1 < hi) { xcd_barrier(bar, F.tid == 0); if (DUPMASK & 32) xcd_barrier(bar, F.tid == 0); } } ++ph;
 template <int LAYER> __device__ __forceinline__ void layer_phases(Frame& F, ArgsP& Ap, GAS unsigned char*& ws, const XcdBarrier& bar, int& ph, const int lo, const int hi) {
     constexpr int layer = LAYER;
-#define SGEMM(AF, OB_, Ap, lda, ahs, Btp, ldb, bhs, nh, Nh, K, C, Cb, ldc, chs, ss, ssld) sgemm_phase<AF, OB_>(F, Ap, lda, ahs, Btp, ldb, bhs, nh, Nh, K, C, Cb, ldc, chs, ss, ssld)
+#define SGEMM(AF, OB_, Ap, lda, ahs, Btp, ldb, bhs, nh, Nh, K, C, Cb, ldc, chs, ss, ssld) for (int r_ = 0; r_ < ((DUPMASK & 128) ? 2 : 1); ++r_) sgemm_phase<AF, OB_>(F, Ap, lda, ahs, Btp, ldb, bhs, nh, Nh, K, 1, C, Cb, ldc, chs, 0, ss, ssld)
+#define SGEMM4(Ap, lda, Btp, ldb, K) for (int r_ = 0; r_ < ((DUPMASK & 128) ? 2 : 1); ++r_) sgemm_phase<false, false>(F, Ap, lda, 0, Btp, ldb, 0, 1, 1024, K, 4, SR, nullptr, 1024, 0, (size_t)128 * 1024, nullptr, 0)
     if (layer < 2) {
         PHASE_BEGIN {
-            { pg8::Gemm g{XB, (const bf16*)(ws + WS_WIN) + (size_t)layer * 4096 * 1024, MP, 4096, 1024}; pg8::StaticOrder S; S.init(MP, 4096, F.G, (int)blockIdx.x);
+            DUP_GEMM({ pg8::Gemm g{XB, (const bf16*)(ws + WS_WIN) + (size_t)layer * 4096 * 1024, MP, 4096, 1024}; pg8::StaticOrder S; S.init(MP, 4096, F.G, (int)blockIdx.x);
               pg8::EpiZ E{U, V, RSTD, VSS};
-              pg8::gemm_phase<pg8::EpiZ, pg8::StaticOrder, true, true>(F.lds + RING_OFF, g, S, E, F.wave); }
+              pg8::gemm_phase<pg8::EpiZ, pg8::StaticOrder, true, true>(F.lds + RING_OFF, g, S, E, F.wave); })
             RELANE(); SGEMM(false, false, XSB, 1024, 0, (const bf16*)(ws + WS_WIN) + (size_t)layer * 4096 * 1024, 1024, 0, 1, 4096, 1024, SR, nullptr, 4096, 0, nullptr, 0);
         } PHASE_END
         PHASE_BEGIN {
-            sgu_phase(F, U, V, VSS, ((const float*)Ap->w_s) + (size_t)layer * 8 * 128 * 128, ((const float*)Ap->b_s) + (size_t)layer * 8 * 128, ((const float*)Ap->sgu_g) + (size_t)layer * 2048, G2);
+            DUP_SGU(sgu_phase(F, U, V, VSS, ((const float*)Ap->w_s) + (size_t)layer * 8 * 128 * 128, ((const float*)Ap->b_s) + (size_t)layer * 8 * 128, ((const float*)Ap->sgu_g) + (size_t)layer * 2048, G2);)
             RELANE(); s_rowA2(F, SR, RSTDS, ((const float*)Ap->sgu_g) + (size_t)layer * 2048, ((const float*)Ap->w_s) + (size_t)layer * 8 * 128 * 128, ((const float*)Ap->b_s) + (size_t)layer * 8 * 128, chunkv_s + (size_t)layer * MS * 2048, SG2);
         } PHASE_END
         PHASE_BEGIN {
-            { pg8::Gemm g{G2, (const bf16*)(ws + WS_WOUT) + (size_t)layer * 1024 * 2048, MP, 1024, 2048}; pg8::StaticOrder S; S.init(MP, 1024, F.G, (int)blockIdx.x);
+            DUP_GEMM({ pg8::Gemm g{G2, (const bf16*)(ws + WS_WOUT) + (size_t)layer * 1024 * 2048, MP, 1024, 2048}; pg8::StaticOrder S; S.init(MP, 1024, F.G, (int)blockIdx.x);
               pg8::EpiF32SS E{MO, 1024, MSS, 16};
-              pg8::gemm_phase<pg8::EpiF32SS, pg8::StaticOrder, true, true>(F.lds + RING_OFF, g, S, E, F.wave); }
-            RELANE(); SGEMM(false, false, SG2, 2048, 0, (const bf16*)(ws + WS_WOUT) + (size_t)layer * 1024 * 2048, 2048, 0, 1, 1024, 2048, SR, nullptr, 1024, 0, nullptr, 0);
+              pg8::gemm_phase<pg8::EpiF32SS, pg8::StaticOrder, true, true>(F.lds + RING_OFF, g, S, E, F.wave); })
+            RELANE(); SGEMM4(SG2, 2048, (const bf16*)(ws + WS_WOUT) + (size_t)layer * 1024 * 2048, 2048, 2048);
         } PHASE_END
-        PHASE_BEGIN { thin_post(F, MO, MSS, ((const float*)Ap->post_mix_g) + layer * 1024, X, XB, RSTD, nullptr); RELANE(); s_rowpost(F, SR, ((const float*)Ap->post_mix_g) + layer * 1024, XS, XSB, RSTDS, nullptr); } PHASE_END
+        PHASE_BEGIN { thin_post(F, MO, MSS, ((const float*)Ap->post_mix_g) + layer * 1024, X, XB, RSTD, nullptr); if (DUPMASK & 64) { thin_post(F, MO, MSS, ((const float*)Ap->post_mix_g) + layer * 1024, (float*)(ws + WS_AB), (bf16*)(ws + WS_AB + (size_t)64 * MiB), (float*)(ws + WS_AB + (size_t)100 * MiB), nullptr); } RELANE(); s_rowpost(F, SR, 4, ((const float*)Ap->post_mix_g) + layer * 1024, XS, XSB, RSTDS, nullptr); } PHASE_END
     } else {
         constexpr int j = layer - 2;
         PHASE_BEGIN {
-            { pg8::Gemm g{XB, (const bf16*)(ws + (j ? WS_WDQ1 : WS_WDQ0)), MP, j ? 512 : 1024, 1024}; pg8::StaticOrder S; S.init(MP, j ? 512 : 1024, F.G, (int)blockIdx.x);
+            DUP_GEMM({ pg8::Gemm g{XB, (const bf16*)(ws + (j ? WS_WDQ1 : WS_WDQ0)), MP, j ? 512 : 1024, 1024}; pg8::StaticOrder S; S.init(MP, j ? 512 : 1024, F.G, (int)blockIdx.x);
               pg8::EpiDq E{CQ, RSTD, CQSS, KVR};
-              pg8::gemm_phase<pg8::EpiDq, pg8::StaticOrder, true, true>(F.lds + RING_OFF, g, S, E, F.wave); }
+              pg8::gemm_phase<pg8::EpiDq, pg8::StaticOrder, true, true>(F.lds + RING_OFF, g, S, E, F.wave); })
             RELANE(); SGEMM(false, false, XSB, 1024, 0, (const bf16*)(ws + (j ? WS_WDQ1 : WS_WDQ0)), 1024, 0, 1, j ? 512 : 832, 1024, SRDQ, nullptr, 832, 0, DQSS, 64);
         } PHASE_END
         PHASE_BEGIN {
             if (j == 0) kvfinal_phase(F, KVR, ((const float*)Ap->kv_g), ROPE, ckv_p, kr_p, CKVB, KRB);
-            { pg8::Gemm g{CQ, (const bf16*)(ws + WS_WUQ) + (size_t)j * 1536 * 512, MP, 1536, 512}; pg8::StaticOrder S; S.init(MP, 1536, F.G, (int)blockIdx.x);
+            DUP_GEMM({ pg8::Gemm g{CQ, (const bf16*)(ws + WS_WUQ) + (size_t)j * 1536 * 512, MP, 1536, 512}; pg8::StaticOrder S; S.init(MP, 1536, F.G, (int)blockIdx.x);
               pg8::EpiQ E{Qb, CQSS, ROPE};
-              pg8::gemm_phase<pg8::EpiQ, pg8::StaticOrder, true, true>(F.lds + RING_OFF, g, S, E, F.wave); }
+              pg8::gemm_phase<pg8::EpiQ, pg8::StaticOrder, true, true>(F.lds + RING_OFF, g, S, E, F.wave); })
             RELANE(); SGEMM(true, false, SRDQ, 832, 0, (const bf16*)(ws + WS_WUQ) + (size_t)j * 1536 * 512, 512, 0, 1, 1536, 512, SRUQ, nullptr, 1536, 0, nullptr, 0);
         } PHASE_END
         PHASE_BEGIN {
             if (j == 0) {
-                { pg8::Gemm g{CKVB, (const bf16*)(ws + WS_WKV), MP, 1024, 256}; pg8::StaticOrder S; S.init(MP, 1024, F.G, (int)blockIdx.x); pg8::EpiBf E{KN, 1024};
-                  pg8::gemm_phase<pg8::EpiBf, pg8::StaticOrder, true, true>(F.lds + RING_OFF, g, S, E, F.wave); }
-                { pg8::Gemm g{(const bf16*)(ws + WS_WKV) + (size_t)1024 * 256, CKVB, 1024, MP, 256}; pg8::StaticOrder S; S.init(1024, MP, F.G, (int)blockIdx.x); pg8::EpiBf E{VT, MP};
-                  pg8::gemm_phase<pg8::EpiBf, pg8::StaticOrder, true, true>(F.lds + RING_OFF, g, S, E, F.wave); }
+                DUP_GEMM({ pg8::Gemm g{CKVB, (const bf16*)(ws + WS_WKV), MP, 1024, 256}; pg8::StaticOrder S; S.init(MP, 1024, F.G, (int)blockIdx.x); pg8::EpiBf E{KN, 1024};
+                  pg8::gemm_phase<pg8::EpiBf, pg8::StaticOrder, true, true>(F.lds + RING_OFF, g, S, E, F.wave); })
+                DUP_GEMM({ pg8::Gemm g{(const bf16*)(ws + WS_WKV) + (size_t)1024 * 256, CKVB, 1024, MP, 256}; pg8::StaticOrder S; S.init(1024, MP, F.G, (int)blockIdx.x); pg8::EpiBf E{VT, MP};
+                  pg8::gemm_phase<pg8::EpiBf, pg8::StaticOrder, true, true>(F.lds + RING_OFF, g, S, E, F.wave); })
             }
             RELANE(); SGEMM(true, false, SRUQ, 1536, 192, (const bf16*)(ws + WS_WUKN), 1024, 128, 8, 256, 128, SQL, nullptr, 2048, 256, nullptr, 0);
         } PHASE_END
         PHASE_BEGIN {
-            attn_phase(F, Qb, KN, KRB, VT, OB);
-            RELANE(); sattn_phase(F, SQL, SRUQ, RSTDS, DQSS, ROPE, ((const float*)Ap->cache_ckv), ((const float*)Ap->cache_kr), ((const int*)Ap->page_table), PART, PMx, PLx);
+            for (int it_ = 0; it_ < 2; ++it_) {
+                const bool prompt_part = ((it_ == 0) != ((F.vcu & 1) != 0));
+                if (prompt_part) { DUP_ATTN(RELANE(); attn_phase(F, Qb, KN, KRB, VT, OB);) }
+                else { DUP_SATTN(RELANE(); sattn_phase(F, SQL, SRUQ, RSTDS, DQSS, ROPE, ((const float*)Ap->cache_ckv), ((const float*)Ap->cache_kr), ((const int*)Ap->page_table), PART, PMx, PLx);) }
+            }
         } PHASE_END
         PHASE_BEGIN {
-            { pg8::Gemm g{OB, (const bf16*)(ws + WS_WO) + (size_t)j * 1024 * 1024, MP, 1024, 1024}; pg8::StaticOrder S; S.init(MP, 1024, F.G, (int)blockIdx.x);
+            DUP_GEMM({ pg8::Gemm g{OB, (const bf16*)(ws + WS_WO) + (size_t)j * 1024 * 1024, MP, 1024, 1024}; pg8::StaticOrder S; S.init(MP, 1024, F.G, (int)blockIdx.x);
               pg8::EpiF32SS E{MO, 1024, MSS, 16};
-              pg8::gemm_phase<pg8::EpiF32SS, pg8::StaticOrder, true, true>(F.lds + RING_OFF, g, S, E, F.wave); }
+              pg8::gemm_phase<pg8::EpiF32SS, pg8::StaticOrder, true, true>(F.lds + RING_OFF, g, S, E, F.wave); })
             RELANE(); scombine_phase(F, j == 0, SRDQ, SQL, SRUQ, RSTDS, DQSS, ROPE, ((const float*)Ap->kv_g), PART, PMx, PLx, ckv_s, kr_s, SOL);
         } PHASE_END
         PHASE_BEGIN {
-            thin_post(F, MO, MSS, ((const float*)Ap->post_mix_g) + layer * 1024, X, XB, RSTD, nullptr);
+            thin_post(F, MO, MSS, ((const float*)Ap->post_mix_g) + layer * 1024, X, XB, RSTD, nullptr); if (DUPMASK & 64) { thin_post(F, MO, MSS, ((const float*)Ap->post_mix_g) + layer * 1024, (float*)(ws + WS_AB), (bf16*)(ws + WS_AB + (size_t)64 * MiB), (float*)(ws + WS_AB + (size_t)100 * MiB), nullptr); }
             RELANE(); SGEMM(false, true, SOL, 2048, 256, (const bf16*)(ws + WS_WKV) + (size_t)1024 * 256, 256, (size_t)128 * 256, 8, 128, 256, nullptr, SOB, 1024, 128, nullptr, 0);
         } PHASE_END
     }
     PHASE_BEGIN {
-        { pg8::Gemm g{XB, (const bf16*)(ws + WS_WUP) + (size_t)layer * 5632 * 1024, MP, 5632, 1024}; pg8::StaticOrder S; S.init(MP, 5632, F.G, (int)blockIdx.x);
-          pg8::EpiUp E{AB, RSTD, conv_p + (size_t)layer * 8 * 2 * 5632};
-          pg8::gemm_phase<pg8::EpiUp, pg8::StaticOrder, true, true>(F.lds + RING_OFF, g, S, E, F.wave); }
+        DUP_GEMM({ pg8::Gemm g{XB, (const bf16*)(ws + WS_WUP) + (size_t)layer * 5632 * 1024, MP, 5632, 1024}; pg8::StaticOrder S; S.init(MP, 5632, F.G, (int)blockIdx.x);
+          pg8::EpiUpConv E{GU, RSTD, ((const float*)Ap->conv_w) + (size_t)layer * 3 * 5632, ((const float*)Ap->conv_b) + (size_t)layer * 5632, conv_p + (size_t)layer * 8 * 2 * 5632, HALO, F.lds + XL_OFF};
+          pg8::gemm_phase<pg8::EpiUpConv, pg8::StaticOrder, true, true>(F.lds + RING_OFF, g, S, E, F.wave); })
         RELANE(); if (layer < 2) SGEMM(false, false, XSB, 1024, 0, (const bf16*)(ws + WS_WUP) + (size_t)layer * 5632 * 1024, 1024, 0, 1, 5632, 1024, SR, nullptr, 5632, 0, nullptr, 0);
-        else SGEMM(false, false, SOB, 1024, 0, (const bf16*)(ws + WS_WO) + (size_t)(layer - 2) * 1024 * 1024, 1024, 0, 1, 1024, 1024, SR, nullptr, 1024, 0, nullptr, 0);
+        else SGEMM4(SOB, 1024, (const bf16*)(ws + WS_WO) + (size_t)(layer - 2) * 1024 * 1024, 1024, 1024);
     } PHASE_END
     PHASE_BEGIN {
-        conv_phase(F, AB, ((const float*)Ap->conv_w) + (size_t)layer * 3 * 5632, ((const float*)Ap->conv_b) + (size_t)layer * 5632, GU);
         RELANE(); if (layer < 2) s_rowconv(F, SR, RSTDS, ((const float*)Ap->state_conv) + (size_t)layer * MS * 2 * 5632, ((const float*)Ap->conv_w) + (size_t)layer * 3 * 5632, ((const float*)Ap->conv_b) + (size_t)layer * 5632, conv_s + (size_t)layer * MS * 2 * 5632, SGUB);
-        else s_rowpost(F, SR, ((const float*)Ap->post_mix_g) + layer * 1024, XS, XSB, RSTDS, nullptr);
+        else s_rowpost(F, SR, 4, ((const float*)Ap->post_mix_g) + layer * 1024, XS, XSB, RSTDS, nullptr);
     } PHASE_END
     PHASE_BEGIN {
-        { pg8::Gemm g{GU, (const bf16*)(ws + WS_WDN) + (size_t)layer * 1024 * 2816, MP, 1024, 2816}; pg8::StaticOrder S; S.init(MP, 1024, F.G, (int)blockIdx.x);
+        { pg8::StaticOrder S; S.init(MP, 1024, F.G, (int)blockIdx.x); pg8::Unit pu; for (int i = 0; S.next(i, pu); ++i) conv_patch_panel(F, pu.pm, HALO, ((const float*)Ap->conv_w) + (size_t)layer * 3 * 5632, ((const float*)Ap->conv_b) + (size_t)layer * 5632, GU); VM_WAIT(); __syncthreads(); }
+        DUP_GEMM({ pg8::Gemm g{GU, (const bf16*)(ws + WS_WDN) + (size_t)layer * 1024 * 2816, MP, 1024, 2816}; pg8::StaticOrder S; S.init(MP, 1024, F.G, (int)blockIdx.x);
           pg8::EpiF32SS E{MO, 1024, MSS, 16};
-          pg8::gemm_phase<pg8::EpiF32SS, pg8::StaticOrder, true, true>(F.lds + RING_OFF, g, S, E, F.wave); }
-        RELANE(); if (layer < 2) SGEMM(false, false, SGUB, 2816, 0, (const bf16*)(ws + WS_WDN) + (size_t)layer * 1024 * 2816, 2816, 0, 1, 1024, 2816, SR, nullptr, 1024, 0, nullptr, 0);
+          pg8::gemm_phase<pg8::EpiF32SS, pg8::StaticOrder, true, true>(F.lds + RING_OFF, g, S, E, F.wave); })
+        RELANE(); if (layer < 2) SGEMM4(SGUB, 2816, (const bf16*)(ws + WS_WDN) + (size_t)layer * 1024 * 2816, 2816, 2816);
         else SGEMM(false, false, XSB, 1024, 0, (const bf16*)(ws + WS_WUP) + (size_t)layer * 5632 * 1024, 1024, 0, 1, 5632, 1024, SR, nullptr, 5632, 0, nullptr, 0);
     } PHASE_END
     PHASE_BEGIN {
-        thin_post(F, MO, MSS, ((const float*)Ap->post_ffn_g) + layer * 1024, X, XB, RSTD, layer == 3 ? y_prompt : nullptr);
-        RELANE(); if (layer < 2) s_rowpost(F, SR, ((const float*)Ap->post_ffn_g) + layer * 1024, XS, XSB, RSTDS, nullptr);
+        thin_post(F, MO, MSS, ((const float*)Ap->post_ffn_g) + layer * 1024, X, XB, RSTD, layer == 3 ? y_prompt : nullptr); if (DUPMASK & 64) { thin_post(F, MO, MSS, ((const float*)Ap->post_ffn_g) + layer * 1024, (float*)(ws + WS_AB), (bf16*)(ws + WS_AB + (size_t)64 * MiB), (float*)(ws + WS_AB + (size_t)100 * MiB), nullptr); }
+        RELANE(); if (layer < 2) s_rowpost(F, SR, 4, ((const float*)Ap->post_ffn_g) + layer * 1024, XS, XSB, RSTDS, nullptr);
         else s_rowconv(F, SR, RSTDS, ((const float*)Ap->state_conv) + (size_t)layer * MS * 2 * 5632, ((const float*)Ap->conv_w) + (size_t)layer * 3 * 5632, ((const float*)Ap->conv_b) + (size_t)layer * 5632, conv_s + (size_t)layer * MS * 2 * 5632, SGUB);
     } PHASE_END
     if (layer >= 2) {
-        PHASE_BEGIN { SGEMM(false, false, SGUB, 2816, 0, (const bf16*)(ws + WS_WDN) + (size_t)layer * 1024 * 2816, 2816, 0, 1, 1024, 2816, SR, nullptr, 1024, 0, nullptr, 0); } PHASE_END
-        PHASE_BEGIN { s_rowpost(F, SR, ((const float*)Ap->post_ffn_g) + layer * 1024, XS, XSB, RSTDS, layer == 3 ? y_sample : nullptr); } PHASE_END
+        PHASE_BEGIN { SGEMM4(SGUB, 2816, (const bf16*)(ws + WS_WDN) + (size_t)layer * 1024 * 2816, 2816, 2816); } PHASE_END
+        PHASE_BEGIN { s_rowpost(F, SR, 4, ((const float*)Ap->post_ffn_g) + layer * 1024, XS, XSB, RSTDS, layer == 3 ? y_sample : nullptr); } PHASE_END
     }
 #undef SGEMM
+#undef SGEMM4
 }
 __global__ void __launch_bounds__(NWAVES * 64, 2) fwd(Args A_) {
     extern __shared__ __attribute__((aligned(16))) unsigned char lds_raw[];
@@ -1266,7 +1326,7 @@
     __syncthreads();
     XcdBarrier bar = xcd_barrier_post((unsigned*)(F.ctl + CW_BAR), F.MISC + 8, F.tid == 0);
     const int lo = Ap->ph_lo, hi = Ap->ph_hi; int ph = 0;
-    PHASE_BEGIN { p0_prologue(F, Ap); RELANE(); s_prologue(F, ((const float*)Ap->x_sample), XS, XSB, RSTDS); } PHASE_END
+    PHASE_BEGIN { for (int r_ = 0; r_ < ((DUPMASK & 256) ? 2 : 1); ++r_) p0_prologue(F, Ap); RELANE(); s_prologue(F, ((const float*)Ap->x_sample), XS, XSB, RSTDS); } PHASE_END
     layer_phases<0>(F, Ap, ws, bar, ph, lo, hi);
     layer_phases<1>(F, Ap, ws, bar, ph, lo, hi);
     layer_phases<2>(F, Ap, ws, bar, ph, lo, hi);
@@ -1284,6 +1344,7 @@
 #undef MO
 #undef MSS
 #undef AB
+#undef HALO
 #undef GU
 #undef CQ
 #undef CQSS
```
